# Performance work log

Hardware: AMD Instinct MI355X
Metric: run time of the kernel (lower is better)

The kernel has to match this reference:

```python
"""Two layers of a hybrid recurrent decoder trunk, run for a prompt group and a sample group sharing one set of weights.

Layer 0 (even): one combined input projection whose columns are split between an RWKV-7 time-mixing head group
(8 heads x 64) and a GLA gated-linear-attention head group (4 heads, dk=64, dv=128); their outputs are concatenated
and passed through one output projection. Layer 1 (odd): S5 diagonal complex state-space layer (64 channel groups of 16,
each driving a 64-dim complex state), then GELU and a GLU output projection. Every layer is followed by a squared-ReLU
MLP; every sub-layer uses sandwich RMSNorm (pre-norm on the input, post-norm on the output before the residual add).

Inputs:
  x_prompt (BATCH, SEQ, D_MODEL); x_sample (DEC_BATCH, DEC_SEQ, D_MODEL)
  state_rwkv_shift (N_EVEN, DEC_BATCH, RWKV_PROJ)   last projected RWKV row (token-shift buffer)
  state_rwkv_wkv   (N_EVEN, DEC_BATCH, RWKV_HEADS, RWKV_HEAD, RWKV_HEAD)  RWKV-7 matrix state (value x key)
  state_gla        (N_EVEN, DEC_BATCH, GLA_HEADS, GLA_DK, GLA_DV)          GLA matrix state
  state_s5_re, state_s5_im (N_ODD, DEC_BATCH, S5_GROUPS, S5_STATE)          S5 complex state
  then all weights.
Returns (y_prompt (BATCH,SEQ,D), y_sample (DEC_BATCH,DEC_SEQ,D),
  rwkv_shift_prompt (N_EVEN,BATCH,RWKV_PROJ), rwkv_shift_sample (N_EVEN,DEC_BATCH,RWKV_PROJ),
  rwkv_wkv_prompt (N_EVEN,BATCH,H,N,N), rwkv_wkv_sample (N_EVEN,DEC_BATCH,H,N,N),
  gla_prompt (N_EVEN,BATCH,4,64,128), gla_sample (N_EVEN,DEC_BATCH,4,64,128),
  s5_re_prompt (N_ODD,BATCH,G,P), s5_re_sample (N_ODD,DEC_BATCH,G,P),
  s5_im_prompt (N_ODD,BATCH,G,P), s5_im_sample (N_ODD,DEC_BATCH,G,P)).
"""
import math
import jax, jax.numpy as jnp
from jax import lax

D_MODEL = 1024
BATCH = 8
SEQ = 2048
DEPTH = 2
DEC_BATCH = 128
DEC_SEQ = 8

N_EVEN = (DEPTH + 1) // 2
N_ODD = DEPTH // 2
RWKV_HEADS = 8
RWKV_HEAD = 64
RWKV_W = RWKV_HEADS * RWKV_HEAD
DECAY_LORA = 64
AAA_LORA = 64
GATE_LORA = 128
RWKV_PROJ = 3 * RWKV_W + DECAY_LORA + AAA_LORA + GATE_LORA
RWKV_SPLITS = [RWKV_W, 2 * RWKV_W, 3 * RWKV_W, 3 * RWKV_W + DECAY_LORA, 3 * RWKV_W + DECAY_LORA + AAA_LORA]
GN_EPS = 64e-5
GLA_HEADS = 4
GLA_DK = 64
GLA_DV = 128
GLA_K = GLA_HEADS * GLA_DK
GLA_V = GLA_HEADS * GLA_DV
GLA_GATE_LORA = 16
GLA_TAU = 16.0
GLA_CHUNK = 32
GLA_PROJ = 2 * GLA_K + 2 * GLA_V + GLA_GATE_LORA
GLA_SPLITS = [GLA_K, 2 * GLA_K, 2 * GLA_K + GLA_V, 2 * GLA_K + GLA_V + GLA_GATE_LORA]
MIX_IN = RWKV_PROJ + GLA_PROJ
MIX_OUT = RWKV_W + GLA_V
S5_WIDTH = D_MODEL
S5_GROUP = 16
S5_GROUPS = S5_WIDTH // S5_GROUP
S5_STATE = 64
DT_MIN = 1e-3
DT_MAX = 1e-1
D_FF = 4 * D_MODEL
NORM_EPS = 1e-6


def rmsnorm(x, g):
    xf = x.astype(jnp.float32)
    y = xf * lax.rsqrt(jnp.mean(xf * xf, axis=-1, keepdims=True) + NORM_EPS)
    return (y * g.astype(jnp.float32)).astype(x.dtype)


def rwkv7_mix(p, shift0, S0, mix, w0, w2, a0, a2, g2, k_k, k_a, r_k, gn_g, gn_b):
    B, T, _ = p.shape
    prev = jnp.concatenate([shift0[:, None, :].astype(jnp.float32), p[:, :-1]], axis=1)
    z = p + (prev - p) * mix
    r, k, v, xw, xa, xg = jnp.split(z, RWKV_SPLITS, axis=-1)
    w = -jax.nn.softplus(-(w0 + jnp.tanh(xw) @ w2)) - 0.5
    decay = jnp.exp(-jnp.exp(w))
    a = jax.nn.sigmoid(a0 + xa @ a2)
    g = jax.nn.sigmoid(xg) @ g2
    heads = lambda t: t.reshape(B, T, RWKV_HEADS, RWKV_HEAD)
    kk = heads(k * k_k)
    kk = kk * lax.rsqrt(jnp.maximum(jnp.sum(kk * kk, axis=-1, keepdims=True), 1e-24))
    k = k * (1.0 + (a - 1.0) * k_a)
    rh, kh, vh, wh, ah = heads(r), heads(k), heads(v), heads(decay), heads(a)

    def step(S, inp):
        r_t, w_t, k_t, v_t, kk_t, a_t = inp
        s_kk = jnp.einsum('bhij,bhj->bhi', S, kk_t)
        S = (S * w_t[:, :, None, :]
             - s_kk[..., None] * (kk_t * a_t)[:, :, None, :]
             + v_t[..., None] * k_t[:, :, None, :])
        return S, jnp.einsum('bhij,bhj->bhi', S, r_t)

    xs = tuple(jnp.moveaxis(t, 1, 0) for t in (rh, wh, kh, vh, kk, ah))
    S_T, y = lax.scan(step, S0.astype(jnp.float32), xs)
    y = jnp.moveaxis(y, 0, 1)
    mean_y = jnp.mean(y, axis=-1, keepdims=True)
    var_y = jnp.mean(jnp.square(y - mean_y), axis=-1, keepdims=True)
    yn = ((y - mean_y) * lax.rsqrt(var_y + GN_EPS)).reshape(B, T, RWKV_W) * gn_g + gn_b
    bonus = jnp.sum(rh * kh * r_k.reshape(RWKV_HEADS, RWKV_HEAD), axis=-1, keepdims=True) * vh
    out = (yn + bonus.reshape(B, T, RWKV_W)) * g
    return out, p[:, -1], S_T


def gla_chunked(q, k, v, gk, S0):
    B, T, H, DK = q.shape
    DV = v.shape[-1]
    C = min(GLA_CHUNK, T)
    pad = (-T) % C
    if pad:
        padt = lambda t: jnp.pad(t, ((0, 0), (0, pad), (0, 0), (0, 0)))
        q, k, v, gk = padt(q), padt(k), padt(v), padt(gk)
    Tp = T + pad
    n = Tp // C
    blk = lambda t: t.reshape(B, n, C, H, t.shape[-1]).transpose(1, 0, 2, 3, 4)
    qc, kc, vc, gc = blk(q), blk(k), blk(v), blk(gk)
    bc = jnp.cumsum(gc, axis=2)
    b_last = bc[:, :, -1]
    q_t = qc * jnp.exp(bc)
    k_t = kc * jnp.exp(-bc)
    k_s = kc * jnp.exp(b_last[:, :, None] - bc)
    mask = jnp.tril(jnp.ones((C, C), dtype=bool))
    att = jnp.where(mask, jnp.einsum('nbihd,nbjhd->nbhij', q_t, k_t), 0.0)
    o_intra = jnp.einsum('nbhij,nbjhv->nbihv', att, vc)

    def step(S, inp):
        q_n, k_n, v_n, bl = inp
        o = jnp.einsum('bihd,bhdv->bihv', q_n, S)
        S = jnp.exp(bl)[..., None] * S + jnp.einsum('bjhd,bjhv->bhdv', k_n, v_n)
        return S, o

    S_T, o_inter = lax.scan(step, S0, (q_t, k_s, vc, b_last))
    o = (o_intra + o_inter).transpose(1, 0, 2, 3, 4).reshape(B, Tp, H, DV)[:, :T]
    return o, S_T


def gla_mix(p, S0, wa2, ba, g_norm):
    B, T, _ = p.shape
    q, k, v, xa, gz = jnp.split(p, GLA_SPLITS, axis=-1)
    gk = jax.nn.log_sigmoid(xa @ wa2 + ba) / GLA_TAU
    q = q * GLA_DK ** -0.5
    hk = lambda t: t.reshape(B, T, GLA_HEADS, GLA_DK)
    o, S_T = gla_chunked(hk(q), hk(k), v.reshape(B, T, GLA_HEADS, GLA_DV), hk(gk), S0.astype(jnp.float32))
    o = o * lax.rsqrt(jnp.mean(o * o, axis=-1, keepdims=True) + NORM_EPS) * g_norm
    o = o.reshape(B, T, GLA_V) * jax.nn.silu(gz)
    return o, S_T


def _cplx_affine_combine(left, right):
    ar1, ai1, br1, bi1 = left
    ar2, ai2, br2, bi2 = right
    return (ar2 * ar1 - ai2 * ai1, ar2 * ai1 + ai2 * ar1,
            ar2 * br1 - ai2 * bi1 + br2, ar2 * bi1 + ai2 * br1 + bi2)


def s5_scan(u, x0_re, x0_im, lam_re, lam_im, log_dt, b_re, b_im, c_re, c_im, d_skip):
    B, T, E = u.shape
    uf = u.astype(jnp.float32)
    ug = uf.reshape(B, T, S5_GROUPS, S5_GROUP)
    dt = jnp.exp(log_dt.astype(jnp.float32))[:, None]
    lr = lam_re.astype(jnp.float32)
    li = lam_im.astype(jnp.float32)
    mag = jnp.exp(lr * dt)
    ang = li * dt
    ab_re, ab_im = mag * jnp.cos(ang), mag * jnp.sin(ang)
    den = lr * lr + li * li
    f_re = ((ab_re - 1.0) * lr + ab_im * li) / den
    f_im = (ab_im * lr - (ab_re - 1.0) * li) / den
    bb_re = f_re[..., None] * b_re - f_im[..., None] * b_im
    bb_im = f_re[..., None] * b_im + f_im[..., None] * b_re
    e_re = jnp.einsum('btgc,gpc->tbgp', ug, bb_re)
    e_im = jnp.einsum('btgc,gpc->tbgp', ug, bb_im)
    x0r = x0_re.astype(jnp.float32)
    x0i = x0_im.astype(jnp.float32)
    e_re = e_re.at[0].add(ab_re * x0r - ab_im * x0i)
    e_im = e_im.at[0].add(ab_re * x0i + ab_im * x0r)
    a_re = jnp.broadcast_to(ab_re, (T, 1) + ab_re.shape)
    a_im = jnp.broadcast_to(ab_im, (T, 1) + ab_im.shape)
    _, _, s_re, s_im = lax.associative_scan(_cplx_affine_combine, (a_re, a_im, e_re, e_im), axis=0)
    y = jnp.einsum('tbgp,gcp->btgc', s_re, c_re) - jnp.einsum('tbgp,gcp->btgc', s_im, c_im)
    y = y.reshape(B, T, E) + d_skip * uf
    return y, s_re[-1], s_im[-1]


def even_mixer(h, shift0, wkv0, gla0, prm, i):
    p = jnp.matmul(h, prm['w_mix_in'][i]).astype(jnp.float32)
    o_r, sh, wkv = rwkv7_mix(p[..., :RWKV_PROJ], shift0, wkv0, prm['rwkv_mu'][i], prm['rwkv_w0'][i],
                             prm['rwkv_w2'][i], prm['rwkv_a0'][i], prm['rwkv_a2'][i], prm['rwkv_g2'][i],
                             prm['rwkv_k_k'][i], prm['rwkv_k_a'][i], prm['rwkv_r_k'][i],
                             prm['rwkv_gn_g'][i], prm['rwkv_gn_b'][i])
    o_g, gl = gla_mix(p[..., RWKV_PROJ:], gla0, prm['gla_wa2'][i], prm['gla_ba'][i], prm['gla_norm'][i])
    o = jnp.concatenate([o_r, o_g], axis=-1).astype(h.dtype)
    return jnp.matmul(o, prm['w_mix_out'][i]), sh, wkv, gl


def odd_mixer(h, s_re0, s_im0, prm, i):
    u = jnp.matmul(h, prm['s5_w_in'][i])
    y, s_re, s_im = s5_scan(u, s_re0, s_im0, prm['s5_lam_re'][i], prm['s5_lam_im'][i], prm['s5_log_dt'][i],
                            prm['s5_b_re'][i], prm['s5_b_im'][i], prm['s5_c_re'][i], prm['s5_c_im'][i],
                            prm['s5_d'][i])
    zo = jnp.matmul(jax.nn.gelu(y).astype(h.dtype), prm['s5_w_out'][i])
    out = zo[..., :D_MODEL] * jax.nn.sigmoid(zo[..., D_MODEL:])
    return out, s_re, s_im


def trunk(x, st_shift, st_wkv, st_gla, st_re, st_im, prm):
    new_shift, new_wkv, new_gla, new_re, new_im = [], [], [], [], []
    for layer in range(DEPTH):
        i = layer // 2
        h = rmsnorm(x, prm['norm_mix_pre'][layer])
        if layer % 2 == 0:
            m, sh, wkv, gl = even_mixer(h, st_shift[i], st_wkv[i], st_gla[i], prm, i)
            new_shift.append(sh)
            new_wkv.append(wkv)
            new_gla.append(gl)
        else:
            m, sre, sim = odd_mixer(h, st_re[i], st_im[i], prm, i)
            new_re.append(sre)
            new_im.append(sim)
        x = x + rmsnorm(m, prm['norm_mix_post'][layer])
        h = rmsnorm(x, prm['norm_ffn_pre'][layer])
        f = jnp.matmul(jnp.square(jax.nn.relu(jnp.matmul(h, prm['w_ff_up'][layer]))), prm['w_ff_down'][layer])
        x = x + rmsnorm(f, prm['norm_ffn_post'][layer])
    st = lambda lst: jnp.stack(lst).astype(x.dtype)
    return x, st(new_shift), st(new_wkv), st(new_gla), st(new_re), st(new_im)


def setup_inputs(seed: int = 0) -> dict:
    key = jax.random.key(seed)
    keys = iter(jax.random.split(key, 64))

    def nrm(shape, scale):
        return jax.random.normal(next(keys), shape, jnp.float32) * scale

    def gain(shape):
        return 1.0 + nrm(shape, 0.02)

    def unif(shape, lo, hi):
        return jax.random.uniform(next(keys), shape, jnp.float32, minval=lo, maxval=hi)

    E, L = N_EVEN, N_ODD
    G, P = S5_GROUPS, S5_STATE
    inp = {}
    inp['x_prompt'] = nrm((BATCH, SEQ, D_MODEL), 1.0)
    inp['x_sample'] = nrm((DEC_BATCH, DEC_SEQ, D_MODEL), 1.0)
    inp['state_rwkv_shift'] = nrm((E, DEC_BATCH, RWKV_PROJ), 1.0)
    inp['state_rwkv_wkv'] = nrm((E, DEC_BATCH, RWKV_HEADS, RWKV_HEAD, RWKV_HEAD), 0.5)
    inp['state_gla'] = nrm((E, DEC_BATCH, GLA_HEADS, GLA_DK, GLA_DV), 0.5)
    inp['state_s5_re'] = nrm((L, DEC_BATCH, G, P), 0.5)
    inp['state_s5_im'] = nrm((L, DEC_BATCH, G, P), 0.5)
    inp['norm_mix_pre'] = gain((DEPTH, D_MODEL))
    inp['norm_mix_post'] = gain((DEPTH, D_MODEL))
    inp['norm_ffn_pre'] = gain((DEPTH, D_MODEL))
    inp['norm_ffn_post'] = gain((DEPTH, D_MODEL))
    inp['w_mix_in'] = nrm((E, D_MODEL, MIX_IN), D_MODEL ** -0.5)
    inp['w_mix_out'] = nrm((E, MIX_OUT, D_MODEL), MIX_OUT ** -0.5)
    inp['rwkv_mu'] = unif((E, RWKV_PROJ), 0.0, 1.0)
    inp['rwkv_w0'] = unif((E, RWKV_W), -6.0, -1.0)
    inp['rwkv_w2'] = nrm((E, DECAY_LORA, RWKV_W), 0.1)
    inp['rwkv_a0'] = nrm((E, RWKV_W), 0.1)
    inp['rwkv_a2'] = nrm((E, AAA_LORA, RWKV_W), 0.1)
    inp['rwkv_g2'] = nrm((E, GATE_LORA, RWKV_W), GATE_LORA ** -0.5)
    inp['rwkv_k_k'] = 0.85 + nrm((E, RWKV_W), 0.02)
    inp['rwkv_k_a'] = 1.0 + nrm((E, RWKV_W), 0.02)
    inp['rwkv_r_k'] = nrm((E, RWKV_W), 0.1)
    inp['rwkv_gn_g'] = gain((E, RWKV_W))
    inp['rwkv_gn_b'] = nrm((E, RWKV_W), 0.02)
    inp['gla_wa2'] = nrm((E, GLA_GATE_LORA, GLA_K), GLA_GATE_LORA ** -0.5)
    inp['gla_ba'] = nrm((E, GLA_K), 0.1)
    inp['gla_norm'] = gain((E, GLA_DV))
    inp['s5_w_in'] = nrm((L, D_MODEL, S5_WIDTH), D_MODEL ** -0.5)
    inp['s5_lam_re'] = -0.5 + nrm((L, G, P), 0.01)
    inp['s5_lam_im'] = math.pi * jnp.arange(P, dtype=jnp.float32)[None, None, :] + nrm((L, G, P), 0.01)
    inp['s5_log_dt'] = unif((L, G), math.log(DT_MIN), math.log(DT_MAX))
    inp['s5_b_re'] = nrm((L, G, P, S5_GROUP), (2.0 * S5_GROUP) ** -0.5)
    inp['s5_b_im'] = nrm((L, G, P, S5_GROUP), (2.0 * S5_GROUP) ** -0.5)
    inp['s5_c_re'] = nrm((L, G, S5_GROUP, P), (2.0 * P) ** -0.5)
    inp['s5_c_im'] = nrm((L, G, S5_GROUP, P), (2.0 * P) ** -0.5)
    inp['s5_d'] = nrm((L, S5_WIDTH), 1.0)
    inp['s5_w_out'] = nrm((L, S5_WIDTH, 2 * D_MODEL), S5_WIDTH ** -0.5)
    inp['w_ff_up'] = nrm((DEPTH, D_MODEL, D_FF), D_MODEL ** -0.5)
    inp['w_ff_down'] = nrm((DEPTH, D_FF, D_MODEL), D_FF ** -0.5)
    return inp


def reference(x_prompt, x_sample, state_rwkv_shift, state_rwkv_wkv, state_gla, state_s5_re, state_s5_im,
              norm_mix_pre, norm_mix_post, norm_ffn_pre, norm_ffn_post,
              w_mix_in, w_mix_out, rwkv_mu, rwkv_w0, rwkv_w2, rwkv_a0, rwkv_a2, rwkv_g2,
              rwkv_k_k, rwkv_k_a, rwkv_r_k, rwkv_gn_g, rwkv_gn_b, gla_wa2, gla_ba, gla_norm,
              s5_w_in, s5_lam_re, s5_lam_im, s5_log_dt, s5_b_re, s5_b_im, s5_c_re, s5_c_im, s5_d, s5_w_out,
              w_ff_up, w_ff_down):
    prm = dict(norm_mix_pre=norm_mix_pre, norm_mix_post=norm_mix_post, norm_ffn_pre=norm_ffn_pre,
               norm_ffn_post=norm_ffn_post, w_mix_in=w_mix_in, w_mix_out=w_mix_out, rwkv_mu=rwkv_mu,
               rwkv_w0=rwkv_w0, rwkv_w2=rwkv_w2, rwkv_a0=rwkv_a0, rwkv_a2=rwkv_a2, rwkv_g2=rwkv_g2,
               rwkv_k_k=rwkv_k_k, rwkv_k_a=rwkv_k_a, rwkv_r_k=rwkv_r_k, rwkv_gn_g=rwkv_gn_g,
               rwkv_gn_b=rwkv_gn_b, gla_wa2=gla_wa2, gla_ba=gla_ba, gla_norm=gla_norm,
               s5_w_in=s5_w_in, s5_lam_re=s5_lam_re, s5_lam_im=s5_lam_im, s5_log_dt=s5_log_dt,
               s5_b_re=s5_b_re, s5_b_im=s5_b_im, s5_c_re=s5_c_re, s5_c_im=s5_c_im, s5_d=s5_d,
               s5_w_out=s5_w_out, w_ff_up=w_ff_up, w_ff_down=w_ff_down)
    Bp = x_prompt.shape[0]
    dt_p = x_prompt.dtype
    z_shift = jnp.zeros((N_EVEN, Bp) + state_rwkv_shift.shape[2:], dt_p)
    z_wkv = jnp.zeros((N_EVEN, Bp) + state_rwkv_wkv.shape[2:], dt_p)
    z_gla = jnp.zeros((N_EVEN, Bp) + state_gla.shape[2:], dt_p)
    z_re = jnp.zeros((N_ODD, Bp) + state_s5_re.shape[2:], dt_p)
    z_im = jnp.zeros((N_ODD, Bp) + state_s5_im.shape[2:], dt_p)
    y_prompt, sh_p, wkv_p, gla_p, re_p, im_p = trunk(x_prompt, z_shift, z_wkv, z_gla, z_re, z_im, prm)
    y_sample, sh_s, wkv_s, gla_s, re_s, im_s = trunk(x_sample, state_rwkv_shift, state_rwkv_wkv, state_gla,
                                                     state_s5_re, state_s5_im, prm)
    return (y_prompt, y_sample, sh_p, sh_s, wkv_p, wkv_s, gla_p, gla_s, re_p, re_s, im_p, im_s)
```

## Files before the change

kernel.hip:

```cpp
#include <hip/hip_runtime.h>
#include <cstdio>
#include <cstdint>
#define MK_N_LAUNCHES 1
#define PROBE_MASK 0
namespace pg8 {
#define PG8_LAS __attribute__((address_space(3)))
typedef unsigned short bf16_t;
typedef short bf16x8 __attribute__((ext_vector_type(8)));
typedef float f32x4 __attribute__((ext_vector_type(4)));
typedef unsigned u32x4 __attribute__((ext_vector_type(4)));
constexpr int BM = 256, BK = 64, HALF = 128, HTB = HALF * BK * 2  , STAGE_BYTES = 8 * HTB, NXCD = 8, WGM = 8;

__host__ __device__ __forceinline__ int lds_byte(int r, int c) { const int st = (r >> 4) * 2 + (c >> 5), rr = r & 15, cc = c & 31, ob = rr * 64 + cc * 2; return st * 1024 + (ob ^ (((ob >> 9) & 1) << 5)); }
__host__ __device__ __forceinline__ void stage_rc(int b, int& R, int& C) { const int st = b / 1024, sb = b % 1024, swz = sb ^ (((sb >> 9) & 1) << 5); R = (st >> 1) * 16 + swz / 64; C = (st & 1) * 32 + (swz % 64) / 2; }
__host__ __device__ __forceinline__ int perm32(int rho) { const int n = rho >> 4, i = rho & 15; return 8 * (i >> 2) + 4 * n + (i & 3); }

struct Unit { int pm, pn, k0, nt, slab; };
struct Gemm { const bf16_t* A; const bf16_t* Bt; int M, N, K; };

struct StaticOrder {
    int nM, nN, nwg, G, c, ntk;
    __host__ __device__ void init(int M, int N, int G_, int c_, int K_) { nM = M / BM; nN = N / BM; nwg = nM * nN; G = G_; c = c_; ntk = K_ / BK; }
    __host__ __device__ bool next(int i, Unit& u) const {
        const long L = (long)i * G + c; if (L >= nwg) return false;
        int wgid = (int)L; { const int q = nwg / NXCD, r = nwg % NXCD, xcd = wgid % NXCD, off = wgid / NXCD; wgid = (xcd < r ? xcd * (q + 1) : r * (q + 1) + (xcd - r) * q) + off; }
        const int nig = WGM * nN, gid = wgid / nig, fm = gid * WGM, gsz = (nM - fm) < WGM ? (nM - fm) : WGM;
        u.pm = fm + ((wgid % nig) % gsz); u.pn = (wgid % nig) / gsz; u.k0 = 0; u.nt = ntk; u.slab = -1; return true;
    }
    __device__ __forceinline__ void a_ready(const Unit&) const {}
    __device__ __forceinline__ void done(const Unit&) const {}
};
struct SplitOrder {
    StaticOrder P; int nwp, nsl, nts, nNs, nMs, pm0, nsub;
    __host__ __device__ void init(int Mp, int Ms, int N, int G_, int c_, int K_, int nsl_) { P.init(Mp, N, G_, c_, K_); nwp = P.nwg; nsl = nsl_; nts = (K_ / BK) / nsl_; nNs = N / BM; nMs = Ms / BM; pm0 = Mp / BM; nsub = nMs * nNs * nsl_; }
    __host__ __device__ bool next(int i, Unit& u) const {
        const long L = (long)i * P.G + P.c;
        if (L < nwp) return P.next(i, u);
        const int s = (int)(L - nwp); if (s >= nsub) return false;
        const int sl = s % nsl, t = s / nsl;
        u.pm = pm0 + (t % nMs); u.pn = t / nMs; u.k0 = sl * nts * BK; u.nt = nts; u.slab = sl; return true;
    }
    __device__ __forceinline__ void a_ready(const Unit&) const {}
    __device__ __forceinline__ void done(const Unit&) const {}
};

__device__ __forceinline__ unsigned cvt_pk_bf16(float lo, float hi) { unsigned r; asm volatile("v_cvt_pk_bf16_f32 %0, %1, %2" : "=v"(r) : "v"(lo), "v"(hi)); return r; }
typedef float f32x2 __attribute__((ext_vector_type(2)));
template <int ACT> struct EpiBf16 {
    static constexpr bool PERM = true, AFTER_DRAIN = false;
    bf16_t* O; int ldc;
    __device__ __forceinline__ void operator()(const f32x4 (&acc)[2][2][4][2], const Unit& u, int wr, int wc, int fr, int fq) const {
        const int row0 = u.pm * BM + wr * 64 + fr; const int col0 = u.pn * BM + wc * 32 + 8 * fq;
#pragma unroll
        for (int ai = 0; ai < 2; ++ai)
#pragma unroll
            for (int m = 0; m < 4; ++m) { bf16_t* rowp = O + (size_t)(row0 + ai * HALF + m * 16) * ldc + col0;
#pragma unroll
                for (int bj = 0; bj < 2; ++bj) { f32x4 v0 = acc[ai][bj][m][0], v1 = acc[ai][bj][m][1];
                    if (ACT == 3) {
#pragma unroll
                        for (int j = 0; j < 4; ++j) { const float a = fmaxf(v0[j], 0.f), b = fmaxf(v1[j], 0.f); v0[j] = a * a; v1[j] = b * b; } }
                    u32x4 w; w.x = cvt_pk_bf16(v0[0], v0[1]); w.y = cvt_pk_bf16(v0[2], v0[3]); w.z = cvt_pk_bf16(v1[0], v1[1]); w.w = cvt_pk_bf16(v1[2], v1[3]);
                    *(u32x4*)(rowp + bj * HALF) = w; } }
    }
};
struct EpiF32 {
    static constexpr bool PERM = false, AFTER_DRAIN = false;
    bf16_t* C; int ldc; float* S; int slab_row0, slab_rows;
    __device__ __forceinline__ void operator()(const f32x4 (&acc)[2][2][4][2], const Unit& u, int wr, int wc, int fr, int fq) const {
        const int row0 = u.pm * BM + wr * 64 + fr, col0 = u.pn * BM + wc * 32 + 4 * fq;
        if (u.slab >= 0) {
            float* base = S + ((ptrdiff_t)u.slab * slab_rows - slab_row0) * (ptrdiff_t)ldc;
#pragma unroll
            for (int ai = 0; ai < 2; ++ai)
#pragma unroll
                for (int m = 0; m < 4; ++m) { float* rowp = base + (size_t)(row0 + ai * HALF + m * 16) * ldc + col0;
#pragma unroll
                    for (int bj = 0; bj < 2; ++bj)
#pragma unroll
                        for (int n = 0; n < 2; ++n) *(f32x4*)(rowp + bj * HALF + n * 16) = acc[ai][bj][m][n]; }
        } else {
            typedef unsigned u32x2 __attribute__((ext_vector_type(2)));
#pragma unroll
            for (int ai = 0; ai < 2; ++ai)
#pragma unroll
                for (int m = 0; m < 4; ++m) { bf16_t* rowp = C + (size_t)(row0 + ai * HALF + m * 16) * ldc + col0;
#pragma unroll
                    for (int bj = 0; bj < 2; ++bj)
#pragma unroll
                        for (int n = 0; n < 2; ++n) { const f32x4 v = acc[ai][bj][m][n]; u32x2 w; w.x = cvt_pk_bf16(v[0], v[1]); w.y = cvt_pk_bf16(v[2], v[3]); *(u32x2*)(rowp + bj * HALF + n * 16) = w; } }
        }
    }
};

struct EpiBf16S {
    static constexpr bool PERM = true, AFTER_DRAIN = false;
    bf16_t* O; int ldc; float* S; int slab_row0, slab_rows;
    __device__ __forceinline__ void operator()(const f32x4 (&acc)[2][2][4][2], const Unit& u, int wr, int wc, int fr, int fq) const {
        const int row0 = u.pm * BM + wr * 64 + fr; const int col0 = u.pn * BM + wc * 32 + 8 * fq;
        if (u.slab >= 0) {
            float* base = S + ((ptrdiff_t)u.slab * slab_rows - slab_row0) * (ptrdiff_t)ldc;
#pragma unroll
            for (int ai = 0; ai < 2; ++ai)
#pragma unroll
                for (int m = 0; m < 4; ++m) { float* rowp = base + (size_t)(row0 + ai * HALF + m * 16) * ldc + col0;
#pragma unroll
                    for (int bj = 0; bj < 2; ++bj) { *(f32x4*)(rowp + bj * HALF) = acc[ai][bj][m][0]; *(f32x4*)(rowp + bj * HALF + 4) = acc[ai][bj][m][1]; } }
        } else {
#pragma unroll
            for (int ai = 0; ai < 2; ++ai)
#pragma unroll
                for (int m = 0; m < 4; ++m) { bf16_t* rowp = O + (size_t)(row0 + ai * HALF + m * 16) * ldc + col0;
#pragma unroll
                    for (int bj = 0; bj < 2; ++bj) { const f32x4 v0 = acc[ai][bj][m][0], v1 = acc[ai][bj][m][1];
                        u32x4 w; w.x = cvt_pk_bf16(v0[0], v0[1]); w.y = cvt_pk_bf16(v0[2], v0[3]); w.z = cvt_pk_bf16(v1[0], v1[1]); w.w = cvt_pk_bf16(v1[2], v1[3]);
                        *(u32x4*)(rowp + bj * HALF) = w; } }
        }
    }
};
struct EpiGlu {
    static constexpr bool PERM = false, AFTER_DRAIN = false;
    bf16_t* C; int ldc;
    __device__ __forceinline__ void operator()(const f32x4 (&acc)[2][2][4][2], const Unit& u, int wr, int wc, int fr, int fq) const {
        const int row0 = u.pm * BM + wr * 64 + fr, col0 = u.pn * HALF + wc * 32 + 4 * fq;
#pragma unroll
        for (int ai = 0; ai < 2; ++ai)
#pragma unroll
            for (int m = 0; m < 4; ++m) { bf16_t* rowp = C + (size_t)(row0 + ai * HALF + m * 16) * ldc + col0;
#pragma unroll
                for (int n = 0; n < 2; ++n) { const f32x4 v = acc[ai][0][m][n], g = acc[ai][1][m][n]; f32x4 o;
#pragma unroll
                    for (int j = 0; j < 4; ++j) o[j] = v[j] * __builtin_amdgcn_rcpf(1.0f + __expf(-g[j]));
                    typedef unsigned u32x2 __attribute__((ext_vector_type(2))); u32x2 w; w.x = cvt_pk_bf16(o[0], o[1]); w.y = cvt_pk_bf16(o[2], o[3]); *(u32x2*)(rowp + n * 16) = w; } }
    }
};

template <class Epi, class Sched, bool ALIGN_EPI = false, bool SP2 = false>
__device__ __forceinline__ void gemm_phase(PG8_LAS unsigned char* lds, const Gemm g, const Sched& S, const Epi& E, const int tid  ) {
    const int wid = __builtin_amdgcn_readfirstlane(tid >> 6), lane = tid & 63, wr = wid >> 2, wc = wid & 3, fr = lane & 15, fq = lane >> 4;
    const int K = g.K;
    unsigned voffA[2], voffB[2];
#pragma unroll
    for (int i = 0; i < 2; ++i) { int R, C; stage_rc(tid * 16 + i * 8192, R, C); const int Rb = Epi::PERM ? ((R & ~31) + perm32(R & 31)) : R;
        voffA[i] = (unsigned)(R * K + C) * 2u; voffB[i] = (unsigned)(Rb * K + C) * 2u; }
    const size_t kstep = (size_t)(BK * 2);
    const size_t hstep = (size_t)HALF * K * 2;
    const size_t tstep = 2 * hstep;
    const unsigned ldsw = (unsigned)wid * 1024u;
    const int aoff = lds_byte(wr * 64 + fr, fq * 8), boff = lds_byte(wc * 32 + fr, fq * 8);
#define PG8_SA(b, h) (((b) * 2 + (h)) * HTB)
#define PG8_SB(b, h) ((4 + (b) * 2 + (h)) * HTB)
#define PG8_STAGE(bufoff, gbase, voff) do { _Pragma("unroll") for (int _i = 0; _i < 2; ++_i) \
        __builtin_amdgcn_global_load_lds((const unsigned*)((const char*)(gbase) + (voff)[_i]), (PG8_LAS unsigned*)(lds + (bufoff) + ldsw + _i * 8192), 16, 0, 0); } while (0)
#define PG8_LDA(dst, b, h) do { _Pragma("unroll") for (int m = 0; m < 4; ++m) _Pragma("unroll") for (int k = 0; k < 2; ++k) dst[m][k] = *(const PG8_LAS bf16x8*)(lds + PG8_SA(b, h) + aoff + m * 2048 + k * 1024); } while (0)
#define PG8_LDB(dst, b, h) do { _Pragma("unroll") for (int n = 0; n < 2; ++n) _Pragma("unroll") for (int k = 0; k < 2; ++k) dst[n][k] = *(const PG8_LAS bf16x8*)(lds + PG8_SB(b, h) + boff + n * 2048 + k * 1024); } while (0)
#define PG8_MMA(ai, bj, At, Bt) do { __builtin_amdgcn_s_setprio(1); _Pragma("unroll") for (int m = 0; m < 4; ++m) _Pragma("unroll") for (int n = 0; n < 2; ++n) _Pragma("unroll") for (int k = 0; k < 2; ++k) \
        acc[ai][bj][m][n] = __builtin_amdgcn_mfma_f32_16x16x32_bf16(Bt[n][k], At[m][k], acc[ai][bj][m][n], 0, 0, 0); __builtin_amdgcn_s_setprio(0); } while (0)
#define PG8_WAIT_V(n) asm volatile("s_waitcnt vmcnt(" #n ")" ::: "memory")
#define PG8_WAIT_L(n) asm volatile("s_waitcnt lgkmcnt(" #n ")" ::: "memory")
#define PG8_BAR __builtin_amdgcn_s_barrier()
#define PG8_SCHED __builtin_amdgcn_sched_barrier(0)
    Unit cur, nxt; int ui = 0;
    if (!S.next(0, cur)) return;
    int nt = cur.nt;
    f32x4 acc[2][2][4][2];
#pragma unroll
    for (int a = 0; a < 2; ++a)
#pragma unroll
        for (int b = 0; b < 2; ++b)
#pragma unroll
            for (int m = 0; m < 4; ++m)
#pragma unroll
                for (int n = 0; n < 2; ++n) acc[a][b][m][n] = (f32x4){0.f, 0.f, 0.f, 0.f};
    bf16x8 At[4][2], B0[2][2], B1[2][2];
    const char* cA = (const char*)g.A + (size_t)cur.pm * tstep + (size_t)cur.k0 * 2; const char* cB = (const char*)g.Bt + (size_t)cur.pn * tstep + (size_t)cur.k0 * 2;
    S.a_ready(cur);
    if constexpr (SP2) {
        PG8_STAGE(PG8_SB(0, 0), cB, voffB); PG8_STAGE(PG8_SB(0, 1), cB + hstep, voffB); PG8_STAGE(PG8_SA(0, 0), cA, voffA); PG8_STAGE(PG8_SA(0, 1), cA + hstep, voffA);
        if (wr == 1) PG8_BAR;
        PG8_WAIT_V(2); PG8_BAR;
        PG8_STAGE(PG8_SB(1, 0), cB + kstep, voffB); PG8_STAGE(PG8_SA(1, 0), cA + kstep, voffA); PG8_STAGE(PG8_SB(1, 1), cB + hstep + kstep, voffB);
        PG8_WAIT_V(6); PG8_BAR;
    } else {
        PG8_STAGE(PG8_SB(0, 0), cB, voffB); PG8_STAGE(PG8_SA(0, 0), cA, voffA); PG8_STAGE(PG8_SB(0, 1), cB + hstep, voffB); PG8_STAGE(PG8_SA(0, 1), cA + hstep, voffA);
        if (wr == 1) PG8_BAR;
        PG8_WAIT_V(4); PG8_BAR;
        PG8_STAGE(PG8_SB(1, 0), cB + kstep, voffB); PG8_STAGE(PG8_SA(1, 0), cA + kstep, voffA); PG8_STAGE(PG8_SB(1, 1), cB + hstep + kstep, voffB);
        PG8_WAIT_V(6); PG8_BAR;
    }
    for (;;) {
        const bool has_next = S.next(ui + 1, nxt);
        const char* nA = has_next ? (const char*)g.A + (size_t)nxt.pm * tstep + (size_t)nxt.k0 * 2 : cA; const char* nB = has_next ? (const char*)g.Bt + (size_t)nxt.pn * tstep + (size_t)nxt.k0 * 2 : cB;
        for (int t = 0; t < nt; t += 2) {
            const bool last = (t == nt - 2);
            const char* a1 = cA + (size_t)(t + 1) * kstep;
            const char* a2 = last ? nA : cA + (size_t)(t + 2) * kstep; const char* b2 = last ? nB : cB + (size_t)(t + 2) * kstep;
            const char* a3 = a2 + kstep; const char* b3 = b2 + kstep;
            if (last && has_next) S.a_ready(nxt);
            if constexpr (SP2) {
            PG8_LDB(B0, 0, 0); PG8_LDB(B1, 0, 1); PG8_SCHED; PG8_LDA(At, 0, 0); PG8_STAGE(PG8_SA(1, 1), a1 + hstep, voffA);
            PG8_WAIT_V(8); PG8_WAIT_L(0); PG8_BAR; PG8_MMA(0, 0, At, B0); PG8_MMA(0, 1, At, B1); PG8_BAR; PG8_SCHED;
            PG8_LDA(At, 0, 1); PG8_STAGE(PG8_SB(0, 0), b2, voffB); PG8_STAGE(PG8_SB(0, 1), b2 + hstep, voffB); PG8_STAGE(PG8_SA(0, 0), a2, voffA);
            PG8_WAIT_V(8); PG8_WAIT_L(0); PG8_BAR; PG8_MMA(1, 0, At, B0); PG8_MMA(1, 1, At, B1); PG8_BAR; PG8_SCHED;
            PG8_LDB(B0, 1, 0); PG8_LDB(B1, 1, 1); PG8_SCHED; PG8_LDA(At, 1, 0); PG8_STAGE(PG8_SA(0, 1), a2 + hstep, voffA);
            PG8_WAIT_V(8); PG8_WAIT_L(0); PG8_BAR; PG8_MMA(0, 0, At, B0); PG8_MMA(0, 1, At, B1); PG8_BAR; PG8_SCHED;
            PG8_LDA(At, 1, 1); PG8_STAGE(PG8_SB(1, 0), b3, voffB); PG8_STAGE(PG8_SB(1, 1), b3 + hstep, voffB); PG8_STAGE(PG8_SA(1, 0), a3, voffA);
            PG8_WAIT_V(8); PG8_WAIT_L(0); PG8_BAR; PG8_MMA(1, 0, At, B0); PG8_MMA(1, 1, At, B1); PG8_BAR; PG8_SCHED;
            } else {
            PG8_LDB(B0, 0, 0); PG8_SCHED; PG8_LDA(At, 0, 0); PG8_STAGE(PG8_SA(1, 1), a1 + hstep, voffA);
            PG8_WAIT_L(8); PG8_BAR; PG8_WAIT_L(0); PG8_MMA(0, 0, At, B0); PG8_BAR; PG8_SCHED;
            PG8_LDB(B1, 0, 1); PG8_STAGE(PG8_SB(0, 0), b2, voffB);
            PG8_BAR; PG8_WAIT_L(0); PG8_MMA(0, 1, At, B1); PG8_BAR;
            PG8_LDA(At, 0, 1); PG8_STAGE(PG8_SA(0, 0), a2, voffA);
            PG8_BAR; PG8_WAIT_L(0); PG8_MMA(1, 0, At, B0); PG8_BAR; PG8_SCHED;
            PG8_STAGE(PG8_SB(0, 1), b2 + hstep, voffB);
            PG8_WAIT_V(6); PG8_BAR; PG8_MMA(1, 1, At, B1); PG8_BAR;
            PG8_LDB(B0, 1, 0); PG8_SCHED; PG8_LDA(At, 1, 0); PG8_STAGE(PG8_SA(0, 1), a2 + hstep, voffA);
            PG8_WAIT_L(8); PG8_BAR; PG8_WAIT_L(0); PG8_MMA(0, 0, At, B0); PG8_BAR; PG8_SCHED;
            PG8_LDB(B1, 1, 1); PG8_STAGE(PG8_SB(1, 0), b3, voffB);
            PG8_BAR; PG8_WAIT_L(0); PG8_MMA(0, 1, At, B1); PG8_BAR;
            PG8_LDA(At, 1, 1); PG8_STAGE(PG8_SA(1, 0), a3, voffA);
            PG8_BAR; PG8_WAIT_L(0); PG8_MMA(1, 0, At, B0); PG8_BAR; PG8_SCHED;
            PG8_STAGE(PG8_SB(1, 1), b3 + hstep, voffB);
            PG8_WAIT_V(6); PG8_BAR; PG8_MMA(1, 1, At, B1); PG8_BAR;
            }
        }
        if constexpr (ALIGN_EPI) { if (wr == 0) PG8_BAR; }
        if constexpr (!Epi::AFTER_DRAIN) { E(acc, cur, wr, wc, fr, fq); S.done(cur); }
        if (!has_next) break;
#pragma unroll
        for (int a = 0; a < 2; ++a)
#pragma unroll
            for (int b = 0; b < 2; ++b)
#pragma unroll
                for (int m = 0; m < 4; ++m)
#pragma unroll
                    for (int n = 0; n < 2; ++n) acc[a][b][m][n] = (f32x4){0.f, 0.f, 0.f, 0.f};
        cur = nxt; cA = nA; cB = nB; ++ui; nt = cur.nt;
        if constexpr (ALIGN_EPI) { if (wr == 1) PG8_BAR; }
    }
    PG8_WAIT_V(0);
    if constexpr (!ALIGN_EPI) { if (wr == 0) PG8_BAR; }
    PG8_BAR;
    if constexpr (Epi::AFTER_DRAIN) { E.fused(acc, cur, wr, wc, fr, fq, lds, wid, lane); S.done(cur); }
#undef PG8_SA
#undef PG8_SB
#undef PG8_STAGE
#undef PG8_LDA
#undef PG8_LDB
#undef PG8_MMA
#undef PG8_WAIT_V
#undef PG8_WAIT_L
#undef PG8_BAR
#undef PG8_SCHED
}
}

#define GAS __attribute__((address_space(1)))
#define LAS __attribute__((address_space(3)))
typedef unsigned short bf16;
typedef unsigned v4u __attribute__((ext_vector_type(4)));
typedef unsigned v2u __attribute__((ext_vector_type(2)));
typedef float f32x4 __attribute__((ext_vector_type(4)));
typedef float f32x2 __attribute__((ext_vector_type(2)));
typedef float f32x16 __attribute__((ext_vector_type(16)));
typedef short bf16x8 __attribute__((ext_vector_type(8)));
#define LDS_WAIT() asm volatile("s_waitcnt lgkmcnt(0)" ::: "memory")
#define LDS_BARRIER() do { asm volatile("s_waitcnt lgkmcnt(0)" ::: "memory"); __builtin_amdgcn_s_barrier(); asm volatile("" ::: "memory"); } while (0)

constexpr int NWAVES = 8;
constexpr int TP = 16384, TS = 1024, TT = 17408, D = 1024, FF = 4096;
constexpr int NMIX = 3584, NMIX_REAL = 3344, PRW = 1792, GB = 1792;
constexpr int GQ = GB, GK = GB + 256, GV = GB + 512, GXA = GB + 1024, GGZ = GB + 1040;
enum { I_XP = 0, I_XS, I_SSH, I_SWKV, I_SGLA, I_SRE, I_SIM, I_NMPRE, I_NMPOST, I_NFPRE, I_NFPOST, I_WMIXIN, I_WMIXOUT, I_MU, I_W0, I_W2, I_A0, I_A2, I_G2,
       I_KK, I_KA, I_RK, I_GNG, I_GNB, I_WA2, I_BA, I_GNORM, I_S5WIN, I_LAMRE, I_LAMIM, I_LOGDT, I_BRE, I_BIM, I_CRE, I_CIM, I_S5D, I_S5WOUT, I_WUP, I_WDN, N_IN };
constexpr size_t O_Y = 0, O_SHP = 17825792, O_SHS = 17840128, O_WKVP = 18069504, O_WKVS = 18331648, O_GLAP = 22525952, O_GLAS = 22788096,
                 O_REP = 26982400, O_RES = 27015168, O_IMP = 27539456, O_IMS = 27572224, O_END = 28096512;
constexpr size_t KiB = 1024, MiB = 1024 * 1024;
constexpr size_t WS_CTL = 0, CTL_ZERO_BYTES = 64 * KiB;
constexpr size_t WS_SLOTW = 256 * KiB;
constexpr size_t WS_RM = WS_SLOTW + 16 * MiB;
constexpr size_t WS_RH = WS_RM + 68 * MiB;
constexpr size_t WS_R2 = WS_RH + 34 * MiB;
constexpr size_t WS_END = WS_R2 + 136 * MiB;
static_assert(WS_END <= 256 * MiB, "ws map");
constexpr size_t SW_W1T = 0, SW_W2T = 7 * MiB, SW_LW2 = 9 * MiB, SW_LA2 = 9 * MiB + 64 * KiB, SW_LG2 = 9 * MiB + 128 * KiB, SW_LWA2 = 9 * MiB + 256 * KiB;
constexpr size_t SW_UP = 0, SW_DN = 8 * MiB;
constexpr size_t SW_S5IN = 0, SW_S5OUT = 2 * MiB, SW_BOP = 6 * MiB, SW_COP = 6 * MiB + 256 * KiB, SW_LAM = 6 * MiB + 768 * KiB;
constexpr int CW_BAR = 4096;
constexpr int RING_BYTES = 131072, LDSCTL_OFF = RING_BYTES, MISC_OFF = LDSCTL_OFF + 320, LDS_BYTES = 147456;
constexpr int N_PHASES = 20;

typedef __bf16 bf16x2_t __attribute__((ext_vector_type(2)));
__device__ __forceinline__ unsigned pk2h_raw(float lo, float hi) { const f32x2 v = {lo, hi}; const bf16x2_t b = __builtin_convertvector(v, bf16x2_t); return __builtin_bit_cast(unsigned, b); }
__device__ __forceinline__ unsigned pk2h(float lo, float hi) { unsigned r = pk2h_raw(lo, hi); asm("s_nop 1" : "+v"(r)); return r; }
#ifndef FENCE_PREP
#define FENCE_PREP 0
#endif
#ifndef FENCE_OPS
#define FENCE_OPS 0
#endif
#ifndef FENCE_RING
#define FENCE_RING 0
#endif
#define cvt_fence2(a, b) asm("s_nop 1" : "+v"(a), "+v"(b))
#define cvt_fence3(a, b, c) asm("s_nop 1" : "+v"(a), "+v"(b), "+v"(c))
#define cvt_fence4(a, b, c, d) asm("s_nop 1" : "+v"(a), "+v"(b), "+v"(c), "+v"(d))
#define cvt_fence8(w) asm("s_nop 1" : "+v"((w)[0]), "+v"((w)[1]), "+v"((w)[2]), "+v"((w)[3]), "+v"((w)[4]), "+v"((w)[5]), "+v"((w)[6]), "+v"((w)[7]))
__device__ __forceinline__ unsigned f2bf(float f) { unsigned u = __builtin_bit_cast(unsigned, f); return (u + 0x7fffu + ((u >> 16) & 1u)) >> 16; }
__device__ __forceinline__ unsigned pk2(float lo, float hi) { return f2bf(lo) | (f2bf(hi) << 16); }
__device__ __forceinline__ unsigned pk2i(float lo, float hi) { return pk2(lo, hi); }
__device__ __forceinline__ float bflo(unsigned u) { return __builtin_bit_cast(float, u << 16); }
__device__ __forceinline__ float bfhi(unsigned u) { return __builtin_bit_cast(float, u & 0xffff0000u); }
__device__ __forceinline__ f32x4 unpk4(v2u v) { return (f32x4){bflo(v.x), bfhi(v.x), bflo(v.y), bfhi(v.y)}; }
__device__ __forceinline__ float wave_sum(float v) {
#pragma unroll
    for (int o = 1; o < 64; o <<= 1) v += __shfl_xor(v, o);
    return v;
}
__device__ __forceinline__ float ar8(float x) {
    x += __builtin_amdgcn_update_dpp(0.f, x, 0xB1, 0xF, 0xF, true);
    x += __builtin_amdgcn_update_dpp(0.f, x, 0x4E, 0xF, 0xF, true);
    x += __builtin_amdgcn_update_dpp(0.f, x, 0x141, 0xF, 0xF, true);
    return x;
}
__device__ __forceinline__ float ar16(float x) { x = ar8(x); x += __builtin_amdgcn_update_dpp(0.f, x, 0x140, 0xF, 0xF, true); return x; }
__device__ __forceinline__ float dpp_xor1(float x) { return __builtin_amdgcn_update_dpp(0.f, x, 0xB1, 0xF, 0xF, true); }
__device__ __forceinline__ bool tok_first(int tok) { return tok < TP ? (tok & 2047) == 0 : (tok & 7) == 0; }
__device__ __forceinline__ bool tok_last(int tok) { return tok < TP ? (tok & 2047) == 2047 : (tok & 7) == 7; }
__device__ __forceinline__ float frcp(float v) { return __builtin_amdgcn_rcpf(v); }
__device__ __forceinline__ float sigmoidf_(float v) { return frcp(1.0f + __expf(-v)); }

#define XB_TMO      128
#define XB_XCNT(j)  (256  + 64 * (j))
#define XB_XSUB(j)  (1280 + 64 * (j))
#define XB_XGEN(j)  (2304 + 64 * (j))
#define XB_TOP      3328
#define XB_TOPGEN   3392
#define XCD_BAR_WORDS 3456
#define XB_SPIN_CAP (1u << 18)

__device__ __forceinline__ unsigned xb_ld(unsigned* p)              { return __hip_atomic_load(p, __ATOMIC_RELAXED, __HIP_MEMORY_SCOPE_AGENT); }
__device__ __forceinline__ unsigned xb_add(unsigned* p, unsigned v) { return __hip_atomic_fetch_add(p, v, __ATOMIC_RELAXED, __HIP_MEMORY_SCOPE_AGENT); }
__device__ __forceinline__ unsigned xb_xcc_id() { return (unsigned)__builtin_amdgcn_s_getreg((3 << 11) | 20) & 0xFu; }
#define XB_SPIN(cond, bar) do { unsigned _sp = 0; while (cond) { __builtin_amdgcn_s_sleep(1); \
    if ((++_sp & 255u) == 0u) { if (xb_ld(&(bar)[XB_TMO])) break; if (_sp > XB_SPIN_CAP) { atomicAdd(&(bar)[XB_TMO], 1u); break; } } } } while (0)

__device__ __forceinline__ bool xb_thread0(int wave) { return (__builtin_amdgcn_mbcnt_hi(~0u, __builtin_amdgcn_mbcnt_lo(~0u, 0u)) == 0u) && (wave == 0); }
struct XcdBarrier {
    unsigned* bar; unsigned x; int wave;
    volatile LAS unsigned* st;
};

__device__ __forceinline__ XcdBarrier xcd_barrier_post(unsigned* bar, volatile LAS unsigned* st, int wave) {
    XcdBarrier b; b.bar = bar; b.x = xb_xcc_id(); b.st = st; b.wave = wave;
    if (xb_thread0(wave)) (void)xb_add(&bar[XB_XCNT(b.x)], 1u);
    return b;
}
__device__ __forceinline__ void xcd_barrier_complete(unsigned* bar, unsigned x, unsigned& nloc, unsigned& nx) {
    const unsigned G = gridDim.x * gridDim.y * gridDim.z;
    unsigned sum, cnt, mine, sp = 0u;
    for (;;) {
        sum = 0u; cnt = 0u; mine = 0u;
#pragma unroll
        for (unsigned j = 0; j < 16; ++j) { const unsigned c = xb_ld(&bar[XB_XCNT(j)]); sum += c; cnt += (c > 0u) ? 1u : 0u; mine = (j == x) ? c : mine; }
        if (sum == G) break;
        __builtin_amdgcn_s_sleep(1);
        if ((++sp & 255u) == 0u) { if (xb_ld(&bar[XB_TMO])) break; if (sp > XB_SPIN_CAP) { atomicAdd(&bar[XB_TMO], 1u); break; } }
    }
    nloc = mine > 0u ? mine : 1u; nx = cnt > 0u ? cnt : 1u;
}

__device__ __forceinline__ void xcd_barrier(const XcdBarrier& b) {
    asm volatile("s_waitcnt vmcnt(0)" ::: "memory");
    __syncthreads();
    if (xb_thread0(b.wave)) {
        unsigned* bar = b.bar;
        __builtin_amdgcn_s_waitcnt(0);
        unsigned nloc = b.st[0], nx = b.st[1];
        if (nloc == 0u) { xcd_barrier_complete(bar, b.x, nloc, nx); b.st[0] = nloc; b.st[1] = nx; }
        const unsigned old = xb_add(&bar[XB_XSUB(b.x)], 1u);
        const unsigned gen = old / nloc;
        if (old + 1u == (gen + 1u) * nloc) {
            __builtin_amdgcn_fence(__ATOMIC_RELEASE, "agent");
            asm volatile("s_waitcnt vmcnt(0)" ::: "memory");
            const unsigned og = xb_add(&bar[XB_TOP], 1u);
            const unsigned tg = og / nx;
            if (og + 1u == (tg + 1u) * nx) xb_add(&bar[XB_TOPGEN], 1u);
            else XB_SPIN(xb_ld(&bar[XB_TOPGEN]) == tg, bar);
            __builtin_amdgcn_fence(__ATOMIC_ACQUIRE, "agent");
            xb_add(&bar[XB_XGEN(b.x)], 1u);
            asm volatile("s_waitcnt vmcnt(0)" ::: "memory");
        } else {
            XB_SPIN(xb_ld(&bar[XB_XGEN(b.x)]) == gen, bar);
            __builtin_amdgcn_fence(__ATOMIC_ACQUIRE, "agent");
            asm volatile("s_waitcnt vmcnt(0)" ::: "memory");
        }
    }
    __syncthreads();
}

__device__ __forceinline__ void transpose_item(const float* W, int K, int Nsrc, bf16* WT, int mode, LAS float* scr, int item, int nblk, int lane) {
    const int kb = item / nblk, nb = item % nblk, k0 = 64 * kb, n0 = 32 * nb;
    const int kr = lane >> 3, c4 = 4 * (lane & 7); const bool okc = (n0 + c4 < Nsrc);
    f32x4 v[8];
#pragma unroll
    for (int i = 0; i < 8; ++i) v[i] = okc ? *(const f32x4*)(W + (size_t)(k0 + 8 * i + kr) * Nsrc + n0 + c4) : (f32x4){0.f, 0.f, 0.f, 0.f};
#pragma unroll
    for (int i = 0; i < 8; ++i) { LAS float* d = scr + (8 * i + kr) * 33 + c4; d[0] = v[i].x; d[1] = v[i].y; d[2] = v[i].z; d[3] = v[i].w; }
    LDS_WAIT(); asm volatile("" ::: "memory");
    int rb = n0;
    if (mode == 1) { const int c = n0; rb = (c < 1024) ? (256 * (c >> 7) + (c & 127)) : (256 * ((c - 1024) >> 7) + 128 + ((c - 1024) & 127)); }
    const int c8 = lane & 7;
#pragma unroll
    for (int j = 0; j < 4; ++j) { const int n = (lane >> 3) + 8 * j; const LAS float* s = scr + (8 * c8) * 33 + n;
        v4u o; o.x = pk2h_raw(s[0 * 33], s[1 * 33]); o.y = pk2h_raw(s[2 * 33], s[3 * 33]); o.z = pk2h_raw(s[4 * 33], s[5 * 33]); o.w = pk2h_raw(s[6 * 33], s[7 * 33]); cvt_fence4(o.x, o.y, o.z, o.w);
        *(v4u*)(WT + (size_t)(rb + n) * K + k0 + 8 * c8) = o; }
    LDS_WAIT(); asm volatile("" ::: "memory");
}
__device__ __forceinline__ void transpose_matrix(const float* W, int K, int Nsrc, int Ncover, bf16* WT, int mode, LAS float* scr, int gw, int NGW, int lane) {
    const int nblk = Ncover / 32, nitems = (K / 64) * nblk;
    for (int it = gw; it < nitems; it += NGW) transpose_item(W, K, Nsrc, WT, mode, scr, it, nblk, lane);
}

struct RowRaw { f32x4 xf[4]; v2u xh[4]; v2u mh[4]; };
template <bool HAS_M, int XIN>
__device__ __forceinline__ void rowfix_load(RowRaw& R, int row, int lane, const float* xp, const float* xs, const bf16* xb, const bf16* m) {
    if (XIN == 0) { const float* xr = row < TP ? xp + (size_t)row * D : xs + (size_t)(row - TP) * D;
#pragma unroll
        for (int j = 0; j < 4; ++j) R.xf[j] = ((const f32x4*)xr)[lane + 64 * j];
    } else {
#pragma unroll
        for (int j = 0; j < 4; ++j) R.xh[j] = ((const v2u*)(xb + (size_t)row * D))[lane + 64 * j];
    }
    if (HAS_M) {
#pragma unroll
        for (int j = 0; j < 4; ++j) R.mh[j] = ((const v2u*)(m + (size_t)row * D))[lane + 64 * j];
    }
}
template <bool HAS_M, int XIN, int XOUT, bool WRITE_H, int NSLAB>
__device__ __forceinline__ void rowfix_finish(const RowRaw& R, int row, int lane, bf16* xb, const float* slabs, const f32x4 (&gp)[4], float* xout, const f32x4 (&gq)[4], bf16* h) {
    f32x4 v[4];
#pragma unroll
    for (int j = 0; j < 4; ++j) v[j] = (XIN == 0) ? R.xf[j] : unpk4(R.xh[j]);
    if (HAS_M) {
        f32x4 mm[4]; float s = 0.f;
        if (NSLAB > 0) {
#pragma unroll
            for (int j = 0; j < 4; ++j) mm[j] = (f32x4){0.f, 0.f, 0.f, 0.f};
#pragma unroll
            for (int sl = 0; sl < NSLAB; ++sl) {
                const f32x4* sp = (const f32x4*)(slabs + ((size_t)sl * 1024 + (row - TP)) * D);
#pragma unroll
                for (int j = 0; j < 4; ++j) mm[j] = mm[j] + sp[lane + 64 * j];
            }
        } else {
#pragma unroll
            for (int j = 0; j < 4; ++j) mm[j] = unpk4(R.mh[j]);
        }
#pragma unroll
        for (int j = 0; j < 4; ++j) s += (mm[j].x * mm[j].x + mm[j].y * mm[j].y) + (mm[j].z * mm[j].z + mm[j].w * mm[j].w);
        const float rs = rsqrtf(wave_sum(s) * (1.0f / D) + 1e-6f);
#pragma unroll
        for (int j = 0; j < 4; ++j) v[j] = v[j] + (mm[j] * rs) * gp[j];
    }
    if (XOUT == 2) {
#pragma unroll
        for (int j = 0; j < 4; ++j) ((f32x4*)(xout + (size_t)row * D))[lane + 64 * j] = v[j];
    }
    if (XOUT == 1) {
        unsigned long long* x8 = (unsigned long long*)(xb + (size_t)row * D) + lane; unsigned xw[8];
#pragma unroll
        for (int j = 0; j < 4; ++j) { xw[2 * j] = pk2h_raw(v[j].x, v[j].y); xw[2 * j + 1] = pk2h_raw(v[j].z, v[j].w); }
        cvt_fence8(xw);
#pragma unroll
        for (int j = 0; j < 4; ++j) x8[64 * j] = (unsigned long long)xw[2 * j] | ((unsigned long long)xw[2 * j + 1] << 32);
    }
    if (WRITE_H) {
        float s2 = 0.f;
#pragma unroll
        for (int j = 0; j < 4; ++j) s2 += (v[j].x * v[j].x + v[j].y * v[j].y) + (v[j].z * v[j].z + v[j].w * v[j].w);
        const float rs2 = rsqrtf(wave_sum(s2) * (1.0f / D) + 1e-6f);
        unsigned long long* o8 = (unsigned long long*)(h + (size_t)row * D) + lane; unsigned hw[8];
#pragma unroll
        for (int j = 0; j < 4; ++j) { const f32x4 o = (v[j] * rs2) * gq[j]; hw[2 * j] = pk2h_raw(o.x, o.y); hw[2 * j + 1] = pk2h_raw(o.z, o.w); }
        cvt_fence8(hw);
#pragma unroll
        for (int j = 0; j < 4; ++j) o8[64 * j] = (unsigned long long)hw[2 * j] | ((unsigned long long)hw[2 * j + 1] << 32);
    }
}
template <bool HAS_M, int XIN, int XOUT, bool WRITE_H, int NSLAB>
__device__ __forceinline__ void rowfix_rows(int vcu, int wave, int lane, const float* xp, const float* xs, bf16* xb, const bf16* m, const float* slabs, const float* gpost, float* xout, const float* gpre, bf16* h) {
    f32x4 gp[4], gq[4];
#pragma unroll
    for (int j = 0; j < 4; ++j) { gp[j] = HAS_M ? ((const f32x4*)gpost)[lane + 64 * j] : (f32x4){0.f, 0.f, 0.f, 0.f}; gq[j] = WRITE_H ? ((const f32x4*)gpre)[lane + 64 * j] : (f32x4){0.f, 0.f, 0.f, 0.f}; }
    if (wave < 4) { const int row = TP + 4 * vcu + wave; RowRaw R; rowfix_load<HAS_M && NSLAB == 0, XIN>(R, row, lane, xp, xs, xb, m); rowfix_finish<HAS_M, XIN, XOUT, WRITE_H, NSLAB>(R, row, lane, xb, slabs, gp, xout, gq, h); }
    asm volatile("s_waitcnt vmcnt(0)" ::: "memory");
    __syncthreads();
    for (int i = wave; i < 64; i += 2 * NWAVES) { const int ia = i, ib = i + NWAVES;
        const int rowA = 2048 * ((ia >> 1) & 7) + 2 * (4 * vcu + (ia >> 4)) + (ia & 1), rowB = 2048 * ((ib >> 1) & 7) + 2 * (4 * vcu + (ib >> 4)) + (ib & 1);
        RowRaw RA, RB; rowfix_load<HAS_M, XIN>(RA, rowA, lane, xp, xs, xb, m); rowfix_load<HAS_M, XIN>(RB, rowB, lane, xp, xs, xb, m);
        __builtin_amdgcn_sched_barrier(0);
        rowfix_finish<HAS_M, XIN, XOUT, WRITE_H, 0>(RA, rowA, lane, xb, slabs, gp, xout, gq, h);
        rowfix_finish<HAS_M, XIN, XOUT, WRITE_H, 0>(RB, rowB, lane, xb, slabs, gp, xout, gq, h); }
}

template <int K, int ACT  , bool SHIFT>
__device__ __forceinline__ void prep_afrags(bf16x8 (&A)[K / 16], const bf16* P, int tok, int colbase, const float* mu, const float* shift_state, int kh) {
    constexpr int KS = K / 16, GS = KS < 4 ? KS : 4;
    const bf16* prow = P + (size_t)tok * NMIX + colbase + 8 * kh;
    const bool first = tok_first(tok), sample_tile = tok >= TP;
#pragma unroll
    for (int g0 = 0; g0 < KS; g0 += GS) {
        v4u c[GS], p[GS]; f32x4 m0[GS], m1[GS], s0[GS], s1[GS];
#pragma unroll
        for (int ks = 0; ks < GS; ++ks) c[ks] = *(const v4u*)(prow + 16 * (g0 + ks));
        if (SHIFT) {
            const bf16* pp = first ? prow : prow - NMIX;
#pragma unroll
            for (int ks = 0; ks < GS; ++ks) p[ks] = *(const v4u*)(pp + 16 * (g0 + ks));
#pragma unroll
            for (int ks = 0; ks < GS; ++ks) { const float* mp = mu + colbase + 8 * kh + 16 * (g0 + ks); m0[ks] = *(const f32x4*)mp; m1[ks] = *(const f32x4*)(mp + 4); }
            if (__builtin_amdgcn_readfirstlane((int)sample_tile)) {
                const float* sp = shift_state + (size_t)((tok - TP) >> 3) * PRW + colbase + 8 * kh;
#pragma unroll
                for (int ks = 0; ks < GS; ++ks) { s0[ks] = *(const f32x4*)(sp + 16 * (g0 + ks)); s1[ks] = *(const f32x4*)(sp + 16 * (g0 + ks) + 4); }
            } else {
#pragma unroll
                for (int ks = 0; ks < GS; ++ks) { s0[ks] = (f32x4){0.f, 0.f, 0.f, 0.f}; s1[ks] = (f32x4){0.f, 0.f, 0.f, 0.f}; }
            }
        }
#pragma unroll
        for (int ks = 0; ks < GS; ++ks) {
            float x[8] = {bflo(c[ks].x), bfhi(c[ks].x), bflo(c[ks].y), bfhi(c[ks].y), bflo(c[ks].z), bfhi(c[ks].z), bflo(c[ks].w), bfhi(c[ks].w)};
            if (SHIFT) {
                const float pq[8] = {bflo(p[ks].x), bfhi(p[ks].x), bflo(p[ks].y), bfhi(p[ks].y), bflo(p[ks].z), bfhi(p[ks].z), bflo(p[ks].w), bfhi(p[ks].w)};
                const float sv[8] = {s0[ks].x, s0[ks].y, s0[ks].z, s0[ks].w, s1[ks].x, s1[ks].y, s1[ks].z, s1[ks].w};
                const float mv[8] = {m0[ks].x, m0[ks].y, m0[ks].z, m0[ks].w, m1[ks].x, m1[ks].y, m1[ks].z, m1[ks].w};
#pragma unroll
                for (int j = 0; j < 8; ++j) { const float pv = first ? sv[j] : pq[j]; x[j] = x[j] + (pv - x[j]) * mv[j]; }
            }
#pragma unroll
            for (int j = 0; j < 8; ++j) { if (ACT == 1) x[j] = 1.0f - 2.0f * frcp(1.0f + __expf(2.0f * x[j])); if (ACT == 2) x[j] = sigmoidf_(x[j]); }
            v4u o; o.x = pk2i(x[0], x[1]); o.y = pk2i(x[2], x[3]); o.z = pk2i(x[4], x[5]); o.w = pk2i(x[6], x[7]);
            A[g0 + ks] = __builtin_bit_cast(bf16x8, o);
        }
    }
}
template <int K>
__device__ __forceinline__ void prep_ldb(bf16x8 (&B)[K / 16], const bf16* WT, int n0, int lane) {
    const bf16* brow = WT + (size_t)(n0 + (lane & 31)) * K + 8 * (lane >> 5);
#pragma unroll
    for (int ks = 0; ks < K / 16; ++ks) B[ks] = *(const bf16x8*)(brow + 16 * ks);
}
template <int K>
__device__ __forceinline__ f32x16 prep_mma(const bf16x8 (&A)[K / 16], const bf16x8 (&B)[K / 16]) {
    f32x16 acc;
#pragma unroll
    for (int r = 0; r < 16; ++r) acc[r] = 0.f;
#pragma unroll
    for (int ks = 0; ks < K / 16; ++ks) acc = __builtin_amdgcn_mfma_f32_32x32x16_bf16(A[ks], B[ks], acc, 0, 0, 0);
    return acc;
}
#define PREP_LDSET(KK, WT, BIASP, BS, BB, ntv) do { const int ntl_ = (ntv) < nt1 ? (ntv) : nt1 - 1; BS = (BIASP)[32 * ntl_ + n]; prep_ldb<KK>(BB, WT, 32 * ntl_, lane); } while (0)
#define PREP_NT_LOOP(KK, WT, BIASP, AFRAGS_EARLY, AFRAGS_LATE, EPI) do { bf16x8 B0[(KK) / 16], B1[(KK) / 16], B2[(KK) / 16], B3[(KK) / 16]; float bs0, bs1, bs2, bs3; \
        AFRAGS_EARLY; \
        PREP_LDSET(KK, WT, BIASP, bs0, B0, nt0); PREP_LDSET(KK, WT, BIASP, bs1, B1, nt0 + 1); PREP_LDSET(KK, WT, BIASP, bs2, B2, nt0 + 2); \
        AFRAGS_LATE; \
        for (int nt_ = nt0; nt_ < nt1; nt_ += 4) { \
            PREP_LDSET(KK, WT, BIASP, bs3, B3, nt_ + 3); { const f32x16 acc = prep_mma<KK>(A, B0); const int nt = nt_; const float bias = bs0; EPI } \
            PREP_LDSET(KK, WT, BIASP, bs0, B0, nt_ + 4); { const f32x16 acc = prep_mma<KK>(A, B1); const int nt = nt_ + 1; const float bias = bs1; EPI } \
            PREP_LDSET(KK, WT, BIASP, bs1, B1, nt_ + 5); { const f32x16 acc = prep_mma<KK>(A, B2); const int nt = nt_ + 2; const float bias = bs2; EPI } \
            PREP_LDSET(KK, WT, BIASP, bs2, B2, nt_ + 6); { const f32x16 acc = prep_mma<KK>(A, B3); const int nt = nt_ + 3; const float bias = bs3; EPI } \
        } } while (0)
template <int VAR  , int JSEL = -1, int WPB = NWAVES, int T0 = 0, int NT = TT / 32>
__device__ __forceinline__ void phase_prep(int gw, int NGW, int lane, const float* const* in, const bf16* P, const bf16* w2T, const bf16* a2T, const bf16* g2T, const bf16* wa2T,
                                           float* wdec, bf16* abuf, bf16* gbuf, float* ebuf) {
    constexpr int NU = NT * (JSEL < 0 ? 8 : 4);
    const int nfull = NU / NGW, nrem = NU - nfull * NGW, nwg = NGW / WPB, vcu_ = gw / WPB, wv_ = gw % WPB, nextra = (nrem - vcu_ + nwg - 1) / nwg;
    for (int k = 0; k < nfull + nextra; ++k) {
        int u;
        if (k < nfull) u = gw + k * NGW;
        else { const int e = k - nfull; if (wv_ != ((e + vcu_) & (WPB - 1))) continue; u = nfull * NGW + vcu_ + e * nwg; }
        unsigned z_ = 0u; asm volatile("" : "+v"(z_));
        const int lane_ = (int)__builtin_amdgcn_mbcnt_hi(~0u, __builtin_amdgcn_mbcnt_lo(~0u, z_)); (void)lane;
        const int n = lane_ & 31, hh = lane_ >> 5, kh = hh;
#define lane lane_
        const int tile = T0 + (JSEL < 0 ? (u >> 3) : (u >> 2)), job = JSEL < 0 ? ((u >> 1) & 3) : (2 * JSEL + ((u >> 1) & 1)), hf = u & 1, tok0 = tile * 32, tok = tok0 + (lane & 31);
        const int nt0 = (job == 3) ? 4 * hf : 8 * hf, nt1 = nt0 + ((job == 3) ? 4 : 8);
        if (job == 0) {
            bf16x8 A[4];
            PREP_NT_LOOP(64, w2T, in[I_W0], (void)0, (prep_afrags<64, 1, true>(A, P, tok, 1536, in[I_MU], in[I_SSH], kh)), {
                _Pragma("unroll") for (int r = 0; r < 16; ++r) { const int mm = 8 * (r >> 2) + 4 * hh + (r & 3); const float v = bias + acc[r];
                    const float sg = (VAR & 2) ? v : frcp(1.0f + __expf(-v)); const float wv = (VAR & 2) ? sg * 0.5f : __expf(-0.6065306597126334f * sg); if (!(VAR & 1) || wv == 1234.5f) wdec[(size_t)(tok0 + mm) * 512 + 32 * nt + n] = wv; } });
        } else if (job == 1) {
            bf16x8 A[4];
            PREP_NT_LOOP(64, a2T, in[I_A0], (void)0, (prep_afrags<64, 0, true>(A, P, tok, 1600, in[I_MU], in[I_SSH], kh)), {
                unsigned pkv[8];
                _Pragma("unroll") for (int q = 0; q < 8; ++q) { const float e0 = (VAR & 2) ? bias + acc[2 * q] : sigmoidf_(bias + acc[2 * q]); const float e1 = (VAR & 2) ? bias + acc[2 * q + 1] : sigmoidf_(bias + acc[2 * q + 1]); const bool odd = lane & 1;
                    const float rcv = dpp_xor1(odd ? e0 : e1);
                    pkv[q] = odd ? pk2h_raw(rcv, e1) : pk2h_raw(e0, rcv); }
                if (FENCE_PREP) cvt_fence8(pkv);
                _Pragma("unroll") for (int q = 0; q < 8; ++q) { if (!(VAR & 1) || pkv[q] == 0x12345u) *(unsigned*)(abuf + (size_t)(tok0 + 8 * (q >> 1) + 4 * hh + 2 * (q & 1) + (lane & 1)) * 512 + 32 * nt + (n & ~1)) = pkv[q]; } });
        } else if (job == 2) {
            bf16x8 A[8];
            PREP_NT_LOOP(128, g2T, in[I_A0], (prep_afrags<128, 2, true>(A, P, tok, 1664, in[I_MU], in[I_SSH], kh)), (void)0, { (void)bias;
                unsigned pkv[8];
                _Pragma("unroll") for (int q = 0; q < 8; ++q) { const float e0 = acc[2 * q]; const float e1 = acc[2 * q + 1]; const bool odd = lane & 1;
                    const float rcv = dpp_xor1(odd ? e0 : e1);
                    pkv[q] = odd ? pk2h_raw(rcv, e1) : pk2h_raw(e0, rcv); }
                if (FENCE_PREP) cvt_fence8(pkv);
                _Pragma("unroll") for (int q = 0; q < 8; ++q) { if (!(VAR & 1) || pkv[q] == 0x12345u) *(unsigned*)(gbuf + (size_t)(tok0 + 8 * (q >> 1) + 4 * hh + 2 * (q & 1) + (lane & 1)) * 512 + 32 * nt + (n & ~1)) = pkv[q]; } });
        } else {
            bf16x8 A[1];
            PREP_NT_LOOP(16, wa2T, in[I_BA], (void)0, (prep_afrags<16, 0, false>(A, P, tok, GXA, nullptr, nullptr, kh)), {
                _Pragma("unroll") for (int r = 0; r < 16; ++r) { const int mm = 8 * (r >> 2) + 4 * hh + (r & 3); const float v = bias + acc[r];
                    const float ls = (VAR & 2) ? v : fminf(v, 0.f) - __logf(1.0f + __expf(-fabsf(v))); const float ev = (VAR & 2) ? ls * 0.0625f : __expf(ls * 0.0625f); if (!(VAR & 1) || ev == 1234.5f) ebuf[(size_t)(tok0 + mm) * 256 + 32 * nt + n] = ev; } });
        }
    }
}
#undef lane
#undef PREP_NT_LOOP
#undef PREP_LDSET
constexpr int SS_R = 340, SS_G = 212;
constexpr int LDS_SR = 0, LDS_SG = 2 * 16 * SS_R * 4, LDS_YR = LDS_SG + 2 * 16 * SS_G * 4, LDS_YG = LDS_YR + 2 * 256 * 4, LDS_CT = LDS_YG + 2 * 256 * 4  ,
              LDS_SH = LDS_CT + 5 * 512 * 4  , LDS_SCAN_END = LDS_SH + 24 * 192 * 4;
static_assert(LDS_SCAN_END <= RING_BYTES, "scan LDS");
struct SItem { int tok0, h, r0, kidx; const float* init; float* fin; };
struct ScanCtx { const float* const* in; float* out; const bf16* P; const float* wdec; const bf16* abuf; const float* ebuf; bf16* yr; bf16* og; int sb, nsb; };

template <int TYPE>
__device__ __forceinline__ SItem scan_item(const ScanCtx& C, int i, int half) {
    int k = 2 * i + half, it = C.sb + C.nsb * k;
    if (it >= 4096) { k = 2 * i; it = C.sb + C.nsb * k; }
    SItem d; d.kidx = k; const int b = it >> 5; d.tok0 = TP + 8 * b;
    if (TYPE == 0) { const int h = (it >> 2) & 7; d.h = h; d.r0 = 16 * (it & 3); d.init = C.in[I_SWKV] + (size_t)(b * 8 + h) * 4096; d.fin = C.out + O_WKVS + (size_t)(b * 8 + h) * 4096; }
    else { const int h = (it >> 3) & 3; d.h = h; d.r0 = 16 * (it & 7); d.init = C.in[I_SGLA] + (size_t)(b * 4 + h) * 8192; d.fin = C.out + O_GLAS + (size_t)(b * 4 + h) * 8192; }
    return d;
}
struct LRegR { v2u a0, a1, a2, p0, p1, p2, aa; f32x4 w; };
struct LRegG { v2u a0, a1, a2; f32x4 w; };
__device__ __forceinline__ void ld_issue_r(LRegR& L, const ScanCtx& C, int i, int tg) {
    const int tk = tg >> 4, jq = tg & 15; const SItem d = scan_item<0>(C, i, tk >> 3);
    const int tok = d.tok0 + (tk & 7), col = d.h * 64 + 4 * jq; const bf16* b0 = C.P + (size_t)tok * NMIX + col;
    L.a0 = *(const v2u*)b0; L.a1 = *(const v2u*)(b0 + 512); L.a2 = *(const v2u*)(b0 + 1024);
    L.p0 = *(const v2u*)(b0 - NMIX); L.p1 = *(const v2u*)(b0 - NMIX + 512); L.p2 = *(const v2u*)(b0 - NMIX + 1024);
    L.aa = *(const v2u*)(C.abuf + (size_t)tok * 512 + col);
    L.w = *(const f32x4*)(C.wdec + (size_t)tok * 512 + col);
}
__device__ __forceinline__ void ld_process_r(const LRegR& L, const ScanCtx& C, int i, int tg, LAS float* slots, const LAS float* ct, const LAS float* sh) {
    const int tk = tg >> 4, jq = tg & 15, step = tk & 7; const SItem d = scan_item<0>(C, i, tk >> 3);
    LAS float* slot = slots + (i & 1) * (16 * SS_R);
    const f32x4 r = unpk4(L.a0), kx = unpk4(L.a1), v = unpk4(L.a2);
// ... 84 lines not shown
}
__device__ __forceinline__ void gla_steps2(const LAS float* slot, LAS float* yb, int jq, int lr, f32x4& SA, f32x4& SB) {
    float yk = 0.f;
    OpG ca = ldop_g(slot, 0, jq, lr), cb = ldop_g(slot, 8, jq, lr);
#pragma unroll
    for (int s = 0; s < 8; ++s) {
        OpG na = ca, nb = cb;
        if (s + 1 < 8) na = ldop_g(slot, s + 1, jq, lr);
        __builtin_amdgcn_sched_barrier(0);
        const float ya = gla_step1(SA, ca);
        __builtin_amdgcn_sched_barrier(0);
        if (s + 1 < 8) nb = ldop_g(slot, s + 9, jq, lr);
        __builtin_amdgcn_sched_barrier(0);
        const float yb_ = gla_step1(SB, cb);
        yk = (jq == s) ? ya : ((jq == s + 8) ? yb_ : yk);
        ca = na; cb = nb;
    }
    yb[jq * 16 + lr] = yk;
}
__device__ __forceinline__ f32x4 gla_state_ld(const float* p) { f32x4 S; S.x = p[0]; S.y = p[128]; S.z = p[256]; S.w = p[384]; return S; }
__device__ __forceinline__ void gla_state_st(float* p, const f32x4& S) { p[0] = S.x; p[128] = S.y; p[256] = S.z; p[384] = S.w; }

template <int VAR>
__device__ __forceinline__ void phase_scan(const ScanCtx& C, LAS unsigned char* lds, int tid) {
    const int wave = __builtin_amdgcn_readfirstlane(tid >> 6), lane = tid & 63;
    const int tg = tid & 255, rp = lane >> 4, jq = lane & 15, lr = 4 * (wave & 3) + rp;
    const int nk = (4096 - C.sb + C.nsb - 1) / C.nsb;
    const int ni = (nk + 1) >> 1;
    LAS float* ct = (LAS float*)(lds + LDS_CT); LAS float* sh = (LAS float*)(lds + LDS_SH);
    for (int i = tid; i < 5 * 512; i += NWAVES * 64) { const int w5 = i >> 9, cc = i & 511; ct[i] = (w5 < 3) ? C.in[I_MU][w5 * 512 + cc] : (w5 == 3 ? C.in[I_KK][cc] : C.in[I_KA][cc]); }
    for (int i = tid; i < nk * 192; i += NWAVES * 64) { const int kk_ = i / 192, rem = i % 192, w3 = rem >> 6, j = rem & 63; const int it = C.sb + C.nsb * kk_, b = it >> 5, h = (it >> 2) & 7;
        sh[i] = C.in[I_SSH][(size_t)b * PRW + w3 * 512 + h * 64 + j]; }
    __syncthreads();
    if (wave < 4) {
        LAS float* slots = (LAS float*)(lds + LDS_SR); LAS float* ybuf = (LAS float*)(lds + LDS_YR);
        LRegR L0, L1; f32x4 SA, SB;
        ld_issue_r(L0, C, 0, tg); ld_issue_r(L1, C, ni > 1 ? 1 : 0, tg);
        { const SItem dA = scan_item<0>(C, 0, 0), dB = scan_item<0>(C, 0, 1); SA = *(const f32x4*)(dA.init + (size_t)(dA.r0 + lr) * 64 + 4 * jq); SB = *(const f32x4*)(dB.init + (size_t)(dB.r0 + lr) * 64 + 4 * jq); }
        ld_process_r(L0, C, 0, tg, slots, ct, sh);
        LDS_BARRIER();
#define SCAN_BODY_R(i_, LI, LP) do { const int i = (i_), inx = i + 1 < ni ? i + 1 : ni - 1, iis = i + 2 < ni ? i + 2 : ni - 1; \
            const SItem nA = scan_item<0>(C, inx, 0), nB = scan_item<0>(C, inx, 1); \
            const f32x4 NA = *(const f32x4*)(nA.init + (size_t)(nA.r0 + lr) * 64 + 4 * jq), NB = *(const f32x4*)(nB.init + (size_t)(nB.r0 + lr) * 64 + 4 * jq); \
            ld_issue_r(LI, C, iis, tg); \
            if (i > 0) flush_y<0>(C, i - 1, tg, ybuf); \
            rwkv_steps2(slots + (i & 1) * (16 * SS_R), ybuf + (i & 1) * 256, jq, lr, SA, SB); \
            { const SItem dA = scan_item<0>(C, i, 0), dB = scan_item<0>(C, i, 1); *(f32x4*)(dA.fin + (size_t)(dA.r0 + lr) * 64 + 4 * jq) = SA; *(f32x4*)(dB.fin + (size_t)(dB.r0 + lr) * 64 + 4 * jq) = SB; } \
            SA = NA; SB = NB; \
            if (i + 1 < ni) ld_process_r(LP, C, i + 1, tg, slots, ct, sh); \
            LDS_BARRIER(); } while (0)
        for (int i2 = 0; i2 < ni; i2 += 2) { SCAN_BODY_R(i2, L0, L1); if (i2 + 1 < ni) SCAN_BODY_R(i2 + 1, L1, L0); }
#undef SCAN_BODY_R
        flush_y<0>(C, ni - 1, tg, ybuf);
    } else {
        LAS float* slots = (LAS float*)(lds + LDS_SG); LAS float* ybuf = (LAS float*)(lds + LDS_YG);
        LRegG L0, L1; f32x4 SA, SB;
        ld_issue_g(L0, C, 0, tg); ld_issue_g(L1, C, ni > 1 ? 1 : 0, tg);
        { const SItem dA = scan_item<1>(C, 0, 0), dB = scan_item<1>(C, 0, 1); SA = gla_state_ld(dA.init + (size_t)(4 * jq) * 128 + dA.r0 + lr); SB = gla_state_ld(dB.init + (size_t)(4 * jq) * 128 + dB.r0 + lr); }
        ld_process_g(L0, 0, tg, slots);
        LDS_BARRIER();
#define SCAN_BODY_G(i_, LI, LP) do { const int i = (i_), inx = i + 1 < ni ? i + 1 : ni - 1, iis = i + 2 < ni ? i + 2 : ni - 1; \
            const SItem nA = scan_item<1>(C, inx, 0), nB = scan_item<1>(C, inx, 1); \
            const f32x4 NA = gla_state_ld(nA.init + (size_t)(4 * jq) * 128 + nA.r0 + lr), NB = gla_state_ld(nB.init + (size_t)(4 * jq) * 128 + nB.r0 + lr); \
            ld_issue_g(LI, C, iis, tg); \
            if (i > 0) flush_y<1>(C, i - 1, tg, ybuf); \
            gla_steps2(slots + (i & 1) * (16 * SS_G), ybuf + (i & 1) * 256, jq, lr, SA, SB); \
            { const SItem dA = scan_item<1>(C, i, 0), dB = scan_item<1>(C, i, 1); gla_state_st(dA.fin + (size_t)(4 * jq) * 128 + dA.r0 + lr, SA); gla_state_st(dB.fin + (size_t)(4 * jq) * 128 + dB.r0 + lr, SB); } \
            SA = NA; SB = NB; \
            if (i + 1 < ni) ld_process_g(LP, i + 1, tg, slots); \
            LDS_BARRIER(); } while (0)
        for (int i2 = 0; i2 < ni; i2 += 2) { SCAN_BODY_G(i2, L0, L1); if (i2 + 1 < ni) SCAN_BODY_G(i2 + 1, L1, L0); }
#undef SCAN_BODY_G
        flush_y<1>(C, ni - 1, tg, ybuf);
    }
    __syncthreads();
}

template <bool DO_R, bool DO_G>
__device__ __forceinline__ void phase_post(int gw, int NGW, int lane, const float* const* in, float* out, const bf16* P, const bf16* yr, const bf16* og, const bf16* abuf, const bf16* gbuf, bf16* A2) {
    const int c0 = 8 * lane;
    float mur[8], muk[8], muv[8], ka[8], rk[8], gng[8], gnb[8], gnorm[8];
#pragma unroll
    for (int j = 0; j < 8; ++j) { mur[j] = in[I_MU][c0 + j]; muk[j] = in[I_MU][512 + c0 + j]; muv[j] = in[I_MU][1024 + c0 + j]; ka[j] = in[I_KA][c0 + j]; rk[j] = in[I_RK][c0 + j];
        gng[j] = in[I_GNG][c0 + j]; gnb[j] = in[I_GNB][c0 + j]; gnorm[j] = in[I_GNORM][(c0 + j) & 127]; }
    for (int tok = gw; tok < TT; tok += NGW) {
        const bf16* prow = P + (size_t)tok * NMIX;
        const bool first = tok_first(tok);
        if (DO_R) {
        float r[8], kx[8], v[8], pr[8], pk[8], pv[8];
        { const v4u a = *(const v4u*)(prow + c0), b = *(const v4u*)(prow + 512 + c0), c = *(const v4u*)(prow + 1024 + c0);
          r[0] = bflo(a.x); r[1] = bfhi(a.x); r[2] = bflo(a.y); r[3] = bfhi(a.y); r[4] = bflo(a.z); r[5] = bfhi(a.z); r[6] = bflo(a.w); r[7] = bfhi(a.w);
          kx[0] = bflo(b.x); kx[1] = bfhi(b.x); kx[2] = bflo(b.y); kx[3] = bfhi(b.y); kx[4] = bflo(b.z); kx[5] = bfhi(b.z); kx[6] = bflo(b.w); kx[7] = bfhi(b.w);
          v[0] = bflo(c.x); v[1] = bfhi(c.x); v[2] = bflo(c.y); v[3] = bfhi(c.y); v[4] = bflo(c.z); v[5] = bfhi(c.z); v[6] = bflo(c.w); v[7] = bfhi(c.w); }
        if (!first) { const v4u a = *(const v4u*)(prow - NMIX + c0), b = *(const v4u*)(prow - NMIX + 512 + c0), c = *(const v4u*)(prow - NMIX + 1024 + c0);
          pr[0] = bflo(a.x); pr[1] = bfhi(a.x); pr[2] = bflo(a.y); pr[3] = bfhi(a.y); pr[4] = bflo(a.z); pr[5] = bfhi(a.z); pr[6] = bflo(a.w); pr[7] = bfhi(a.w);
          pk[0] = bflo(b.x); pk[1] = bfhi(b.x); pk[2] = bflo(b.y); pk[3] = bfhi(b.y); pk[4] = bflo(b.z); pk[5] = bfhi(b.z); pk[6] = bflo(b.w); pk[7] = bfhi(b.w);
          pv[0] = bflo(c.x); pv[1] = bfhi(c.x); pv[2] = bflo(c.y); pv[3] = bfhi(c.y); pv[4] = bflo(c.z); pv[5] = bfhi(c.z); pv[6] = bflo(c.w); pv[7] = bfhi(c.w); }
        else if (tok >= TP) { const float* s = in[I_SSH] + (size_t)((tok - TP) >> 3) * PRW + c0;
#pragma unroll
          for (int j = 0; j < 8; ++j) { pr[j] = s[j]; pk[j] = s[512 + j]; pv[j] = s[1024 + j]; } }
        else {
#pragma unroll
          for (int j = 0; j < 8; ++j) { pr[j] = 0.f; pk[j] = 0.f; pv[j] = 0.f; } }
        const v4u av = *(const v4u*)(abuf + (size_t)tok * 512 + c0), gv = *(const v4u*)(gbuf + (size_t)tok * 512 + c0);
        const float a8[8] = {bflo(av.x), bfhi(av.x), bflo(av.y), bfhi(av.y), bflo(av.z), bfhi(av.z), bflo(av.w), bfhi(av.w)};
        const float g8[8] = {bflo(gv.x), bfhi(gv.x), bflo(gv.y), bfhi(gv.y), bflo(gv.z), bfhi(gv.z), bflo(gv.w), bfhi(gv.w)};
        const v4u yv = *(const v4u*)(yr + (size_t)tok * 512 + c0);
        const float y8[8] = {bflo(yv.x), bfhi(yv.x), bflo(yv.y), bfhi(yv.y), bflo(yv.z), bfhi(yv.z), bflo(yv.w), bfhi(yv.w)};
        float dot = 0.f, sy = 0.f;
#pragma unroll
        for (int j = 0; j < 8; ++j) { r[j] = r[j] + (pr[j] - r[j]) * mur[j]; kx[j] = kx[j] + (pk[j] - kx[j]) * muk[j]; v[j] = v[j] + (pv[j] - v[j]) * muv[j];
            const float km = kx[j] * (1.0f + (a8[j] - 1.0f) * ka[j]); dot += r[j] * km * rk[j]; sy += y8[j]; }
        dot = ar8(dot); const float mean = ar8(sy) * (1.0f / 64.0f);
        float sv = 0.f;
#pragma unroll
        for (int j = 0; j < 8; ++j) { const float dd = y8[j] - mean; sv += dd * dd; }
        const float rstd = rsqrtf(ar8(sv) * (1.0f / 64.0f) + 64e-5f);
        float o[8];
#pragma unroll
        for (int j = 0; j < 8; ++j) o[j] = ((y8[j] - mean) * rstd * gng[j] + gnb[j] + dot * v[j]) * g8[j];
        { v4u w; w.x = pk2h_raw(o[0], o[1]); w.y = pk2h_raw(o[2], o[3]); w.z = pk2h_raw(o[4], o[5]); w.w = pk2h_raw(o[6], o[7]); cvt_fence4(w.x, w.y, w.z, w.w); *(v4u*)(A2 + (size_t)tok * D + c0) = w; }
        }
        if (DO_G) {
        const v4u ov = *(const v4u*)(og + (size_t)tok * 512 + c0);
        const float o8[8] = {bflo(ov.x), bfhi(ov.x), bflo(ov.y), bfhi(ov.y), bflo(ov.z), bfhi(ov.z), bflo(ov.w), bfhi(ov.w)};
        float so = 0.f;
#pragma unroll
        for (int j = 0; j < 8; ++j) so += o8[j] * o8[j];
        const float rs = rsqrtf(ar16(so) * (1.0f / 128.0f) + 1e-6f);
        const v4u zv = *(const v4u*)(prow + GGZ + c0);
        const float z8[8] = {bflo(zv.x), bfhi(zv.x), bflo(zv.y), bfhi(zv.y), bflo(zv.z), bfhi(zv.z), bflo(zv.w), bfhi(zv.w)};
        float o[8];
#pragma unroll
        for (int j = 0; j < 8; ++j) o[j] = o8[j] * rs * gnorm[j] * (z8[j] * sigmoidf_(z8[j]));
        { v4u w; w.x = pk2h_raw(o[0], o[1]); w.y = pk2h_raw(o[2], o[3]); w.z = pk2h_raw(o[4], o[5]); w.w = pk2h_raw(o[6], o[7]); cvt_fence4(w.x, w.y, w.z, w.w); *(v4u*)(A2 + (size_t)tok * D + 512 + c0) = w; }
        }
        if (DO_R && tok_last(tok)) { const int seq = tok < TP ? (tok >> 11) : 8 + ((tok - TP) >> 3);
            float* dst = (seq < 8) ? out + O_SHP + (size_t)seq * PRW : out + O_SHS + (size_t)(seq - 8) * PRW;
            for (int cc = lane; cc < PRW; cc += 64) dst[cc] = __builtin_bit_cast(float, ((unsigned)prow[cc]) << 16); }
    }
}


__device__ __forceinline__ void sincos_d(double x, double& s, double& c) {
    const double TWO_PI = 6.283185307179586476925;
    const double kq = rint(x / TWO_PI); const double r = x - kq * TWO_PI;
    const double t = r * 0.125, t2 = t * t;
    double sn = t * (1.0 + t2 * (-1.0 / 6 + t2 * (1.0 / 120 + t2 * (-1.0 / 5040 + t2 * (1.0 / 362880 + t2 * (-1.0 / 39916800 + t2 * (1.0 / 6227020800.0)))))));
    double cs = 1.0 + t2 * (-0.5 + t2 * (1.0 / 24 + t2 * (-1.0 / 720 + t2 * (1.0 / 40320 + t2 * (-1.0 / 3628800 + t2 * (1.0 / 479001600.0 + t2 * (-1.0 / 87178291200.0)))))));
#pragma unroll
    for (int i = 0; i < 3; ++i) { const double s2 = 2.0 * sn * cs, c2 = cs * cs - sn * sn; sn = s2; cs = c2; }
    s = sn; c = cs;
}
__device__ __forceinline__ void s5_tables(int gtid, int gthreads, const float* const* in, f32x2* Lam, bf16* Bop, bf16* Cop) {
    for (int idx = gtid; idx < 64 * 64; idx += gthreads) {
        const int g = idx >> 6, p = idx & 63;
        const double lr = (double)in[I_LAMRE][idx], li = (double)in[I_LAMIM][idx], dt = exp((double)in[I_LOGDT][g]);
        const double mag = exp(lr * dt); double sn, cs; sincos_d(li * dt, sn, cs);
        const double abr = mag * cs, abi = mag * sn, den = lr * lr + li * li;
        const double fr = ((abr - 1.0) * lr + abi * li) / den, fi = (abi * lr - (abr - 1.0) * li) / den;
        Lam[idx] = (f32x2){(float)abr, (float)abi};
        const float* bre = in[I_BRE] + (size_t)idx * 16; const float* bim = in[I_BIM] + (size_t)idx * 16;
#pragma unroll 4
        for (int c = 0; c < 16; ++c) { const double br = bre[c], bi = bim[c];
            Bop[((size_t)g * 128 + p) * 16 + c] = (bf16)f2bf((float)(fr * br - fi * bi)); Bop[((size_t)g * 128 + 64 + p) * 16 + c] = (bf16)f2bf((float)(fr * bi + fi * br)); }
        const int n = p & 31, q = p >> 5;
        for (int ch = 0; ch < 16; ++ch) { const float cr = in[I_CRE][((size_t)g * 16 + ch) * 64 + p], ci = in[I_CIM][((size_t)g * 16 + ch) * 64 + p];
            Cop[((size_t)g * 32 + ch) * 128 + 4 * n + q] = (bf16)f2bf(cr); Cop[((size_t)g * 32 + ch) * 128 + 4 * n + 2 + q] = (bf16)f2bf(-ci);
            Cop[((size_t)g * 32 + 16 + ch) * 128 + 4 * n + q] = 0; Cop[((size_t)g * 32 + 16 + ch) * 128 + 4 * n + 2 + q] = 0; }
    }
}
__device__ __forceinline__ float sfma(float a, float b, float c) { float d; asm("v_fma_f32 %0, %1, %2, %3" : "=v"(d) : "v"(a), "v"(b), "v"(c)); return d; }
__device__ __forceinline__ float gelu_tanh(float x) { return x * __builtin_amdgcn_rcpf(1.0f + __expf(-1.5957691216057308f * (x + 0.044715f * x * x * x))); }
constexpr int XS_PITCH = 272;
struct S5Ctx { const bf16* U; bf16* YG; const bf16* Bop; const bf16* Cop; const f32x2* Lam; const float* dskip; const float* Us; };
struct S5In { v4u au; v2u u0, u1; };
template <bool FULLOUT>
__device__ __forceinline__ S5In s5_fetch(const S5Ctx& C, int g, int tokA, int tokB, int nvalid, int lane) {
    const int m = lane & 31, kh = lane >> 5, tau = 4 * (m >> 3) + (m & 3), bsel = (m >> 2) & 1;
    const int tokrow = (bsel ? tokB : tokA) + tau;
    S5In I; I.au = (v4u){0u, 0u, 0u, 0u}; I.u0 = I.u1 = (v2u){0u, 0u};
    if (tau < nvalid) {
        if (tokrow >= TP) {
            const float* sp = C.Us + (size_t)(tokrow - TP) * D + g * 16; f32x4 s4[4];
#pragma unroll
            for (int q = 0; q < 4; ++q) s4[q] = *(const f32x4*)(sp + 4 * q);
#pragma unroll
            for (int sl = 1; sl < 4; ++sl) {
#pragma unroll
                for (int q = 0; q < 4; ++q) s4[q] = s4[q] + *(const f32x4*)(sp + (size_t)sl * 1024 * D + 4 * q); }
            unsigned w[8];
#pragma unroll
            for (int q = 0; q < 4; ++q) { w[2 * q] = pk2(s4[q].x, s4[q].y); w[2 * q + 1] = pk2(s4[q].z, s4[q].w); }
            I.au = kh ? (v4u){w[4], w[5], w[6], w[7]} : (v4u){w[0], w[1], w[2], w[3]};
            if (FULLOUT) { I.u0 = kh ? (v2u){w[2], w[3]} : (v2u){w[0], w[1]}; I.u1 = kh ? (v2u){w[6], w[7]} : (v2u){w[4], w[5]}; }
        } else { const bf16* up = C.U + (size_t)tokrow * D + g * 16; I.au = *(const v4u*)(up + 8 * kh); if (FULLOUT) { I.u0 = *(const v2u*)(up + 4 * kh); I.u1 = *(const v2u*)(up + 8 + 4 * kh); } }
    }
    return I;
}
template <bool FULLOUT>
__device__ __forceinline__ S5In s5_fetch_p(const S5Ctx& C, int g, int tokA, int tokB, int lane) {
    const int m = lane & 31, kh = lane >> 5, tau = 4 * (m >> 3) + (m & 3), bsel = (m >> 2) & 1;
    const bf16* up = C.U + (size_t)((bsel ? tokB : tokA) + tau) * D + g * 16;
    S5In I; I.au = *(const v4u*)(up + 8 * kh); I.u0 = I.u1 = (v2u){0u, 0u};
    return I;
}
__device__ __forceinline__ void s5_skip_from_au(S5In& I, int kh) {
    const unsigned s0 = kh ? I.au.x : I.au.z, s1 = kh ? I.au.y : I.au.w;
    const unsigned r0 = (unsigned)__shfl_xor((int)s0, 32), r1 = (unsigned)__shfl_xor((int)s1, 32);
    I.u0 = kh ? (v2u){r0, r1} : (v2u){I.au.x, I.au.y}; I.u1 = kh ? (v2u){I.au.z, I.au.w} : (v2u){r0, r1};
}
template <bool FULLOUT>
__device__ __forceinline__ void s5_chunk(const S5Ctx& C, const S5In& I, int g, int tokA, int tokB, int nvalid, int lane, const bf16x8 (&Bf)[4], const bf16x8 (&Cf)[8],
                                         f32x2 a0, f32x2 a1, const f32x4 (&dsk)[2], float (&st)[4], float (&cap)[4], LAS unsigned char* xs) {
    const int m = lane & 31, kh = lane >> 5, tau = 4 * (m >> 3) + (m & 3), bsel = (m >> 2) & 1;
    const int tokrow = (bsel ? tokB : tokA) + tau;
    const bf16x8 Af = __builtin_bit_cast(bf16x8, I.au);
    f32x16 e[4];
#pragma unroll
    for (int nt = 0; nt < 4; ++nt) {
#pragma unroll
        for (int r = 0; r < 16; ++r) e[nt][r] = 0.f;
        e[nt] = __builtin_amdgcn_mfma_f32_32x32x16_bf16(Af, Bf[nt], e[nt], 0, 0, 0);
    }
    float re0 = st[0], im0 = st[1], re1 = st[2], im1 = st[3];
    asm volatile("s_nop 15\n\ts_nop 15\n\ts_nop 15" : "+v"(e[0]), "+v"(e[1]), "+v"(e[2]), "+v"(e[3]));
    const float na0y = -a0.y, na1y = -a1.y;
#pragma unroll
    for (int r = 0; r < 16; ++r) {
        const float t0 = sfma(na0y, im0, e[0][r]), u0 = sfma(a0.y, re0, e[2][r]), t1 = sfma(na1y, im1, e[1][r]), u1 = sfma(a1.y, re1, e[3][r]);
        const float nr0 = sfma(a0.x, re0, t0), ni0 = sfma(a0.x, im0, u0), nr1 = sfma(a1.x, re1, t1), ni1 = sfma(a1.x, im1, u1);
        re0 = nr0; im0 = ni0; re1 = nr1; im1 = ni1;
        e[0][r] = re0; e[2][r] = im0; e[1][r] = re1; e[3][r] = im1;
        if (r == 7) { cap[0] = re0; cap[1] = im0; cap[2] = re1; cap[3] = im1; }
    }
    st[0] = re0; st[1] = im0; st[2] = re1; st[3] = im1;
    if (FULLOUT) {
        const int n = lane & 31, hh = lane >> 5;
        { v2u xw[16];
#pragma unroll
          for (int r = 0; r < 16; ++r) xw[r] = (v2u){pk2h_raw(e[0][r], e[1][r]), pk2h_raw(e[2][r], e[3][r])};
          __builtin_amdgcn_sched_barrier(0);
          LAS unsigned char* xb = xs + (4 * hh) * XS_PITCH + n * 8;
#pragma unroll
          for (int r = 0; r < 16; ++r) *(LAS v2u*)(xb + (8 * (r >> 2) + (r & 3)) * XS_PITCH) = xw[r]; }
        LDS_WAIT(); asm volatile("" ::: "memory");
        f32x16 y;
#pragma unroll
        for (int r = 0; r < 16; ++r) y[r] = 0.f;
#pragma unroll
        for (int ks = 0; ks < 8; ++ks) { const bf16x8 xf = *(const LAS bf16x8*)(xs + m * XS_PITCH + 32 * ks + 16 * kh); y = __builtin_amdgcn_mfma_f32_32x32x16_bf16(Cf[ks], xf, y, 0, 0, 0); }
        LDS_WAIT(); asm volatile("" ::: "memory");
        if (tau < nvalid) {
            const int hh2 = lane >> 5;
#pragma unroll
            for (int half = 0; half < 2; ++half) {
                const int ch = 8 * half + 4 * hh2;
                const f32x4 u4 = unpk4(half ? I.u1 : I.u0);
                const f32x4 d4 = dsk[half];
                float o[4];
#pragma unroll
                for (int j = 0; j < 4; ++j) o[j] = gelu_tanh(y[4 * half + j] + d4[j] * u4[j]);
                *(v2u*)(C.YG + (size_t)tokrow * D + g * 16 + ch) = (v2u){pk2h(o[0], o[1]), pk2h(o[2], o[3])};
            }
        }
    }
}
__device__ __forceinline__ void s5_load_frags(const S5Ctx& C, int g, int lane, bf16x8 (&Bf)[4], bf16x8 (&Cf)[8], f32x2& a0, f32x2& a1, f32x4 (&dsk)[2]) {
    const int n = lane & 31, kh = lane >> 5;
#pragma unroll
    for (int nt = 0; nt < 4; ++nt) Bf[nt] = *(const bf16x8*)(C.Bop + ((size_t)g * 128 + 32 * nt + n) * 16 + 8 * kh);
#pragma unroll
    for (int ks = 0; ks < 8; ++ks) Cf[ks] = *(const bf16x8*)(C.Cop + ((size_t)g * 32 + n) * 128 + 16 * ks + 8 * kh);
    a0 = C.Lam[g * 64 + n]; a1 = C.Lam[g * 64 + n + 32];
    dsk[0] = *(const f32x4*)(C.dskip + g * 16 + 4 * kh); dsk[1] = *(const f32x4*)(C.dskip + g * 16 + 8 + 4 * kh);
}
template <int VAR = 0>
__device__ __forceinline__ void phase_s5(const S5Ctx& C, const float* const* in, float* out, LAS unsigned char* lds, int tid, int vcu, int G) {
    const int wave = __builtin_amdgcn_readfirstlane(tid >> 6), lane = tid & 63, n = lane & 31, hh = lane >> 5;
    LAS unsigned char* xs = lds + wave * (32 * XS_PITCH);
    LAS f32x4* ebuf = (LAS f32x4*)(lds + 8 * 32 * XS_PITCH);
    bf16x8 Bf[4], Cf[8]; f32x2 a0, a1; f32x4 dsk[2]; float st[4], cap[4];
    if (!(VAR & 1)) for (int u = vcu * NWAVES + wave; u < 64 * 64; u += G * NWAVES) {
        const int bp = u >> 6, g = u & 63, b = 2 * bp + hh;
        s5_load_frags(C, g, lane, Bf, Cf, a0, a1, dsk);
        const size_t sb = ((size_t)b * 64 + g) * 64 + n;
        st[0] = in[I_SRE][sb]; st[1] = in[I_SIM][sb]; st[2] = in[I_SRE][sb + 32]; st[3] = in[I_SIM][sb + 32];
        { const S5In I = s5_fetch<true>(C, g, TP + 16 * bp, TP + 16 * bp + 8, 8, lane); s5_chunk<true>(C, I, g, TP + 16 * bp, TP + 16 * bp + 8, 8, lane, Bf, Cf, a0, a1, dsk, st, cap, xs); }
        out[O_RES + sb] = cap[0]; out[O_IMS + sb] = cap[1]; out[O_RES + sb + 32] = cap[2]; out[O_IMS + sb + 32] = cap[3];
    }
    if (!(VAR & 2)) for (int u = vcu; u < 4 * 64; u += G) {
        int lane_ = lane; asm volatile("" : "+v"(lane_));
        const int lane = lane_, n = lane & 31, hh = lane >> 5;
        const int bp = u >> 6, g = u & 63, b = 2 * bp + hh;
        s5_load_frags(C, g, lane, Bf, Cf, a0, a1, dsk);
        const int tokA = (2 * bp) * 2048 + 256 * wave, tokB = tokA + 2048;
        st[0] = st[1] = st[2] = st[3] = 0.f;
#define S5_PASS(FO) do { S5In I0 = s5_fetch_p<FO>(C, g, tokA, tokB, lane), I1 = s5_fetch_p<FO>(C, g, tokA + 16, tokB + 16, lane), I2 = s5_fetch_p<FO>(C, g, tokA + 32, tokB + 32, lane), I3; \
          for (int c = 0; c < 16; c += 4) { const int c4 = c + 4 < 16 ? c + 4 : 15, c5 = c + 5 < 16 ? c + 5 : 15, c6 = c + 6 < 16 ? c + 6 : 15; \
              I3 = s5_fetch_p<FO>(C, g, tokA + 16 * (c + 3), tokB + 16 * (c + 3), lane); if (FO) s5_skip_from_au(I0, lane >> 5); s5_chunk<FO>(C, I0, g, tokA + 16 * c, tokB + 16 * c, 16, lane, Bf, Cf, a0, a1, dsk, st, cap, xs); \
              I0 = s5_fetch_p<FO>(C, g, tokA + 16 * c4, tokB + 16 * c4, lane); if (FO) s5_skip_from_au(I1, lane >> 5); s5_chunk<FO>(C, I1, g, tokA + 16 * (c + 1), tokB + 16 * (c + 1), 16, lane, Bf, Cf, a0, a1, dsk, st, cap, xs); \
              I1 = s5_fetch_p<FO>(C, g, tokA + 16 * c5, tokB + 16 * c5, lane); if (FO) s5_skip_from_au(I2, lane >> 5); s5_chunk<FO>(C, I2, g, tokA + 16 * (c + 2), tokB + 16 * (c + 2), 16, lane, Bf, Cf, a0, a1, dsk, st, cap, xs); \
              I2 = s5_fetch_p<FO>(C, g, tokA + 16 * c6, tokB + 16 * c6, lane); if (FO) s5_skip_from_au(I3, lane >> 5); s5_chunk<FO>(C, I3, g, tokA + 16 * (c + 3), tokB + 16 * (c + 3), 16, lane, Bf, Cf, a0, a1, dsk, st, cap, xs); } } while (0)
        S5_PASS(false);
        ebuf[wave * 64 + lane] = (f32x4){st[0], st[1], st[2], st[3]};
        f32x2 p0 = a0, p1 = a1;
#pragma unroll
        for (int i = 0; i < 8; ++i) { p0 = (f32x2){p0.x * p0.x - p0.y * p0.y, 2.f * p0.x * p0.y}; p1 = (f32x2){p1.x * p1.x - p1.y * p1.y, 2.f * p1.x * p1.y}; }
        __syncthreads();
        st[0] = st[1] = st[2] = st[3] = 0.f;
        for (int v = 0; v < wave; ++v) { const f32x4 ev = ebuf[v * 64 + lane];
            const float r0 = p0.x * st[0] - p0.y * st[1] + ev.x, i0 = p0.x * st[1] + p0.y * st[0] + ev.y, r1 = p1.x * st[2] - p1.y * st[3] + ev.z, i1 = p1.x * st[3] + p1.y * st[2] + ev.w;
            st[0] = r0; st[1] = i0; st[2] = r1; st[3] = i1; }
        S5_PASS(true);
#undef S5_PASS
        if (wave == 7) { const size_t sb = ((size_t)b * 64 + g) * 64 + n;
            out[O_REP + sb] = st[0]; out[O_IMP + sb] = st[1]; out[O_REP + sb + 32] = st[2]; out[O_IMP + sb + 32] = st[3]; }
        __syncthreads();
    }
}

constexpr int GOP_STRIDE = 11264;
constexpr int GOP_QE = 0, GOP_AE = 4096, GOP_KE = 6144, GOP_GAM = 10240;
constexpr int GVT_STRIDE = 8192;
constexpr int IMG_PITCH = 144;

__device__ __forceinline__ unsigned char* gop_ptr(unsigned char* gopA, unsigned char* gopB, int bh) { return bh < 24 ? gopA + (size_t)bh * (64 * GOP_STRIDE) : gopB + (size_t)(bh - 24) * (64 * GOP_STRIDE); }
__device__ __forceinline__ void phase_pre_gla(int gw, int NGW, int lane, LAS unsigned char* lds_wave, const bf16* P, const float* ebuf, unsigned char* gopA, unsigned char* gopB, unsigned char* gvt) {
    LAS unsigned char* imgQ = lds_wave; LAS unsigned char* imgK = lds_wave + 32 * IMG_PITCH;
    LAS unsigned char* stg = lds_wave + 64 * IMG_PITCH;
    LAS unsigned char* vst = lds_wave;
    LAS unsigned char* vti = lds_wave + 8192;
    LAS unsigned char* rke = lds_wave + 64 * IMG_PITCH;
    LAS unsigned char* rae = rke + 4096;
    for (int u = gw; u < 8 * 4 * 64; u += NGW) {
        const int b = u >> 8, h = (u >> 6) & 3, c = u & 63, tok0 = b * 2048 + 32 * c;
        unsigned char* op = gop_ptr(gopA, gopB, u >> 6) + (size_t)(u & 63) * GOP_STRIDE; unsigned char* vt = gvt + (size_t)u * GVT_STRIDE;
        v4u rq[4], rk[4], re[8], rv[8];
#pragma unroll
        for (int i = 0; i < 4; ++i) { const int p = lane + 64 * i, t = p >> 3, c8 = p & 7; const bf16* prow = P + (size_t)(tok0 + t) * NMIX + h * 64 + 8 * c8; rq[i] = *(const v4u*)(prow + GQ); rk[i] = *(const v4u*)(prow + GK); }
#pragma unroll
        for (int i = 0; i < 8; ++i) { const int p = lane + 64 * i, t = p >> 4, c4 = p & 15; re[i] = *(const v4u*)(ebuf + (size_t)(tok0 + t) * 256 + h * 64 + 4 * c4); }
#pragma unroll
        for (int i = 0; i < 8; ++i) { const int p = lane + 64 * i, t = p >> 4, c8 = p & 15; rv[i] = *(const v4u*)(P + (size_t)(tok0 + t) * NMIX + GV + h * 128 + 8 * c8); }
        __builtin_amdgcn_sched_barrier(0);
#pragma unroll
        for (int i = 0; i < 4; ++i) { const int p = lane + 64 * i, t = p >> 3, c8 = p & 7; *(LAS v4u*)(imgQ + t * IMG_PITCH + 16 * c8) = rq[i]; *(LAS v4u*)(imgK + t * IMG_PITCH + 16 * c8) = rk[i]; }
        float g = 1.0f; float kin[32];
#pragma unroll
        for (int tb = 0; tb < 2; ++tb) {
#pragma unroll
            for (int i = 0; i < 4; ++i) { const int p = lane + 64 * i, t = p >> 4, c4 = p & 15; *(LAS v4u*)(stg + t * 256 + 16 * c4) = re[4 * tb + i]; }
            LDS_WAIT(); asm volatile("" ::: "memory");
            float e16[16]; unsigned qr[16], kr[16];
#pragma unroll
            for (int i = 0; i < 16; ++i) { const int t = 16 * tb + i; e16[i] = *(const LAS float*)(stg + i * 256 + 4 * lane); qr[i] = (unsigned)*(const LAS bf16*)(imgQ + t * IMG_PITCH + 2 * lane); kr[i] = (unsigned)*(const LAS bf16*)(imgK + t * IMG_PITCH + 2 * lane); }
            LDS_WAIT(); asm volatile("" ::: "memory");
#pragma unroll
            for (int i = 0; i < 16; ++i) { const int t = 16 * tb + i; g *= e16[i]; const float qg = bflo(qr[i]) * 0.125f * g, ki = bflo(kr[i]) * frcp(g); kin[t] = ki;
                *(LAS bf16*)(imgQ + t * IMG_PITCH + 2 * lane) = (bf16)f2bf(qg); *(LAS bf16*)(imgK + t * IMG_PITCH + 2 * lane) = (bf16)f2bf(ki); }
        }
        { v4u o[4];
#pragma unroll
          for (int i = 0; i < 4; ++i) { o[i].x = pk2h_raw(kin[8 * i] * g, kin[8 * i + 1] * g); o[i].y = pk2h_raw(kin[8 * i + 2] * g, kin[8 * i + 3] * g); o[i].z = pk2h_raw(kin[8 * i + 4] * g, kin[8 * i + 5] * g); o[i].w = pk2h_raw(kin[8 * i + 6] * g, kin[8 * i + 7] * g);
              cvt_fence4(o[i].x, o[i].y, o[i].z, o[i].w);
              *(LAS v4u*)(rke + lane * 64 + 16 * i) = o[i]; }
          *(float*)(op + GOP_GAM + 4 * lane) = g; }
        LDS_WAIT(); asm volatile("" ::: "memory");
        { const int m = lane & 31, kh = lane >> 5; f32x16 acc;
#pragma unroll
          for (int r = 0; r < 16; ++r) acc[r] = 0.f;
#pragma unroll
          for (int ks = 0; ks < 4; ++ks) { const bf16x8 a = *(const LAS bf16x8*)(imgQ + m * IMG_PITCH + 32 * ks + 16 * kh), bb = *(const LAS bf16x8*)(imgK + m * IMG_PITCH + 32 * ks + 16 * kh);
              acc = __builtin_amdgcn_mfma_f32_32x32x16_bf16(a, bb, acc, 0, 0, 0); }
#pragma unroll
          for (int r8 = 0; r8 < 16; r8 += 8) { unsigned pa[8];
#pragma unroll
              for (int i = 0; i < 8; ++i) { const int r = r8 + i, t = 8 * (r >> 2) + 4 * kh + (r & 3); const float v = (m <= t) ? acc[r] : 0.f; const float nb = dpp_xor1(v); pa[i] = pk2h_raw(v, nb); }
              cvt_fence8(pa);
              if (!(lane & 1)) {
#pragma unroll
                  for (int i = 0; i < 8; ++i) { const int r = r8 + i, t = 8 * (r >> 2) + 4 * kh + (r & 3); *(LAS unsigned*)(rae + t * 64 + 2 * m) = pa[i]; } } }
          LDS_WAIT(); asm volatile("" ::: "memory");
#pragma unroll
          for (int i = 0; i < 4; ++i) { const int pc = lane + 64 * i, t = pc >> 3, cc = pc & 7; *(v4u*)(op + GOP_QE + 16 * pc) = *(const LAS v4u*)(imgQ + t * IMG_PITCH + 16 * cc); }
#pragma unroll
          for (int i = 0; i < 2; ++i) { const int pc = lane + 64 * i; *(v4u*)(op + GOP_AE + 16 * pc) = *(const LAS v4u*)(rae + 16 * pc); }
#pragma unroll
          for (int i = 0; i < 4; ++i) { const int pc = lane + 64 * i; *(v4u*)(op + GOP_KE + 16 * pc) = *(const LAS v4u*)(rke + 16 * pc); }
        }
        LDS_WAIT(); asm volatile("" ::: "memory");
#pragma unroll
        for (int i = 0; i < 8; ++i) { const int p = lane + 64 * i, t = p >> 4, c8 = p & 15; *(LAS v4u*)(vst + t * 256 + 16 * c8) = rv[i]; }
        LDS_WAIT(); asm volatile("" ::: "memory");
#pragma unroll
        for (int pass = 0; pass < 2; ++pass) { const int dv = 64 * pass + lane; unsigned vraw[32];
#pragma unroll
            for (int t = 0; t < 32; ++t) vraw[t] = (unsigned)*(const LAS bf16*)(vst + t * 256 + 2 * dv);
#pragma unroll
            for (int i = 0; i < 4; ++i) *(LAS v4u*)(vti + dv * 64 + 16 * i) = (v4u){vraw[8 * i] | (vraw[8 * i + 1] << 16), vraw[8 * i + 2] | (vraw[8 * i + 3] << 16), vraw[8 * i + 4] | (vraw[8 * i + 5] << 16), vraw[8 * i + 6] | (vraw[8 * i + 7] << 16)}; }
        LDS_WAIT(); asm volatile("" ::: "memory");
#pragma unroll
        for (int i = 0; i < 8; ++i) { const int pc = lane + 64 * i; *(v4u*)(vt + 16 * pc) = *(const LAS v4u*)(vti + 16 * pc); }
        LDS_WAIT(); asm volatile("" ::: "memory");
    }
}

struct SeqOpsG { v2u qe[8]; v4u ae[2]; v4u ke[4]; v4u vt[2]; f32x4 gam[8]; };
__device__ __forceinline__ void seqg_load(SeqOpsG& L, const unsigned char* op, const unsigned char* vt, int nt, int lane) {
    const int m = lane & 31, h = lane >> 5;
#pragma unroll
    for (int ks = 0; ks < 4; ++ks) { L.qe[2 * ks] = *(const v2u*)(op + GOP_QE + m * 128 + 2 * (16 * ks + 4 * h)); L.qe[2 * ks + 1] = *(const v2u*)(op + GOP_QE + m * 128 + 2 * (16 * ks + 8 + 4 * h)); }
#pragma unroll
    for (int ks = 0; ks < 2; ++ks) { L.ae[ks] = *(const v4u*)(op + GOP_AE + m * 64 + 2 * (16 * ks + 8 * h)); L.vt[ks] = *(const v4u*)(vt + (32 * nt + m) * 64 + 2 * (16 * ks + 8 * h)); }
#pragma unroll
    for (int mt = 0; mt < 2; ++mt)
#pragma unroll
        for (int ks = 0; ks < 2; ++ks) L.ke[2 * mt + ks] = *(const v4u*)(op + GOP_KE + (32 * mt + m) * 64 + 2 * (16 * ks + 8 * h));
#pragma unroll
    for (int mt = 0; mt < 2; ++mt)
#pragma unroll
        for (int q = 0; q < 4; ++q) L.gam[4 * mt + q] = *(const f32x4*)(op + GOP_GAM + 4 * (32 * mt + 8 * q + 4 * h));
}
__device__ __forceinline__ void phase_seq_gla(int unit0, int ustride, int lane, const unsigned char* gop, const unsigned char* gvt, bf16* og, float* out) {
    for (int u = unit0; u < 8 * 4 * 4; u += ustride) {
        const int bh = u >> 2, nt = u & 3, b = bh >> 2, h = bh & 3, m = lane & 31, hh = lane >> 5;
        f32x16 H0, H1;
#pragma unroll
        for (int r = 0; r < 16; ++r) { H0[r] = 0.f; H1[r] = 0.f; }
        bf16x8 HB[4];
#pragma unroll
        for (int i = 0; i < 4; ++i) HB[i] = (bf16x8){0, 0, 0, 0, 0, 0, 0, 0};
        SeqOpsG cur, nxt;
        seqg_load(cur, gop + (size_t)(bh * 64) * GOP_STRIDE, gvt + (size_t)(bh * 64) * GVT_STRIDE, nt, lane);
        for (int c = 0; c < 64; ++c) {
            const int cn = (c + 1 < 64) ? c + 1 : c;
            seqg_load(nxt, gop + (size_t)(bh * 64 + cn) * GOP_STRIDE, gvt + (size_t)(bh * 64 + cn) * GVT_STRIDE, nt, lane);
            f32x16 O;
#pragma unroll
            for (int r = 0; r < 16; ++r) O[r] = 0.f;
#pragma unroll
            for (int ks = 0; ks < 4; ++ks) { const v4u a = {cur.qe[2 * ks].x, cur.qe[2 * ks].y, cur.qe[2 * ks + 1].x, cur.qe[2 * ks + 1].y}; O = __builtin_amdgcn_mfma_f32_32x32x16_bf16(__builtin_bit_cast(bf16x8, a), HB[ks], O, 0, 0, 0); }
#pragma unroll
            for (int ks = 0; ks < 2; ++ks) O = __builtin_amdgcn_mfma_f32_32x32x16_bf16(__builtin_bit_cast(bf16x8, cur.ae[ks]), __builtin_bit_cast(bf16x8, cur.vt[ks]), O, 0, 0, 0);
            const int tokc = b * 2048 + 32 * c;
#pragma unroll
            for (int r = 0; r < 16; ++r) { const int t = 8 * (r >> 2) + 4 * hh + (r & 3); const float v = O[r], nb = dpp_xor1(v);
                if (!(lane & 1)) *(unsigned*)(og + (size_t)(tokc + t) * 512 + h * 128 + 32 * nt + m) = pk2h(v, nb); }
#pragma unroll
            for (int r = 0; r < 16; ++r) { H0[r] *= cur.gam[r >> 2][r & 3]; H1[r] *= cur.gam[4 + (r >> 2)][r & 3]; }
#pragma unroll
            for (int ks = 0; ks < 2; ++ks) { H0 = __builtin_amdgcn_mfma_f32_32x32x16_bf16(__builtin_bit_cast(bf16x8, cur.ke[ks]), __builtin_bit_cast(bf16x8, cur.vt[ks]), H0, 0, 0, 0);
                H1 = __builtin_amdgcn_mfma_f32_32x32x16_bf16(__builtin_bit_cast(bf16x8, cur.ke[2 + ks]), __builtin_bit_cast(bf16x8, cur.vt[ks]), H1, 0, 0, 0); }
#pragma unroll
            for (int s2 = 0; s2 < 2; ++s2) { v4u p0, p1;
                p0.x = pk2h(H0[8 * s2], H0[8 * s2 + 1]); p0.y = pk2h(H0[8 * s2 + 2], H0[8 * s2 + 3]); p0.z = pk2h(H0[8 * s2 + 4], H0[8 * s2 + 5]); p0.w = pk2h(H0[8 * s2 + 6], H0[8 * s2 + 7]);
                p1.x = pk2h(H1[8 * s2], H1[8 * s2 + 1]); p1.y = pk2h(H1[8 * s2 + 2], H1[8 * s2 + 3]); p1.z = pk2h(H1[8 * s2 + 4], H1[8 * s2 + 5]); p1.w = pk2h(H1[8 * s2 + 6], H1[8 * s2 + 7]);
                HB[s2] = __builtin_bit_cast(bf16x8, p0); HB[2 + s2] = __builtin_bit_cast(bf16x8, p1); }
            cur = nxt;
        }
        float* st = out + O_GLAP + (size_t)bh * 8192;
#pragma unroll
        for (int r = 0; r < 16; ++r) { const int d = 8 * (r >> 2) + 4 * hh + (r & 3); st[(size_t)d * 128 + 32 * nt + m] = H0[r]; st[(size_t)(32 + d) * 128 + 32 * nt + m] = H1[r]; }
    }
}

constexpr int ROP_QE = 0, ROP_AE = 4096, ROP_KE = 6144, ROP_G = 10240, ROP_STRIDE = 18432;
constexpr int RVT_STRIDE = 4096;
constexpr int JT_PITCH = 80;
constexpr int PR_KKG = 0, PR_RG = 4608, PR_KI = 9216, PR_BI = 13824, PR_KKGT = 18432, PR_BIT = 23552, PR_GAM = 28672, PR_BYTES = 28928;
constexpr int PR_WAVES = 4;
static_assert(PR_WAVES * PR_BYTES <= LDSCTL_OFF, "pre_rwkv LDS");
struct RopMap { unsigned char *a, *b, *c; };
__device__ __forceinline__ unsigned char* rop_ptr(const RopMap& M, int bh) { return bh < 45 ? M.a + (size_t)bh * (64 * ROP_STRIDE) : M.b + (size_t)(bh - 45) * (64 * ROP_STRIDE); }
__device__ __forceinline__ unsigned char* rvt_ptr(const RopMap& M, int bh) { return bh < 50 ? M.b + (size_t)19 * (64 * ROP_STRIDE) + (size_t)bh * (64 * RVT_STRIDE) : M.c + (size_t)(bh - 50) * (64 * RVT_STRIDE); }

__device__ __forceinline__ bf16x8 acc_frag(const f32x16& x, int s) {
    v4u p; p.x = pk2h_raw(x[8 * s], x[8 * s + 1]); p.y = pk2h_raw(x[8 * s + 2], x[8 * s + 3]); p.z = pk2h_raw(x[8 * s + 4], x[8 * s + 5]); p.w = pk2h_raw(x[8 * s + 6], x[8 * s + 7]);
    asm("s_nop 1" : "+v"(p.x), "+v"(p.y), "+v"(p.z), "+v"(p.w));
    return __builtin_bit_cast(bf16x8, p);
}
__device__ __forceinline__ bf16x8 ld_perm(const LAS unsigned char* row, int ks, int h) {
    const v2u lo = *(const LAS v2u*)(row + 2 * (16 * ks + 4 * h)), hi = *(const LAS v2u*)(row + 2 * (16 * ks + 8 + 4 * h)); const v4u p = {lo.x, lo.y, hi.x, hi.y}; return __builtin_bit_cast(bf16x8, p);
}
__device__ __forceinline__ f32x16 zero16() { f32x16 z;
#pragma unroll
    for (int r = 0; r < 16; ++r) z[r] = 0.f;
    return z; }
#define MFMA32(a, b, c) __builtin_amdgcn_mfma_f32_32x32x16_bf16((a), (b), (c), 0, 0, 0)

__device__ __forceinline__ void phase_pre_rwkv(int vcu, int G, int wave, int lane_in, LAS unsigned char* lds, const float* const* in, const bf16* P, const float* wdec, const bf16* abuf, const RopMap& M) {
    if (wave >= PR_WAVES) return;
    LAS unsigned char* L = lds + wave * PR_BYTES;
    for (int u = vcu * PR_WAVES + wave; u < 64 * 64; u += G * PR_WAVES) {
        unsigned z_ = 0u; asm volatile("" : "+v"(z_)); const int lane = (int)__builtin_amdgcn_mbcnt_hi(~0u, __builtin_amdgcn_mbcnt_lo(~0u, z_)); (void)lane_in;
        const int m = lane & 31, hh = lane >> 5;
        const int bh = u >> 6, c = u & 63, b = bh >> 3, h = bh & 7, tok0 = b * 2048 + 32 * c, col = h * 64 + lane;
        unsigned char* op = rop_ptr(M, bh) + (size_t)c * ROP_STRIDE; unsigned char* vt = rvt_ptr(M, bh) + (size_t)c * RVT_STRIDE;
        {
            const int jg = lane & 7, tg = lane >> 3, cb = h * 64 + 8 * jg;
            float cmur[8], cmuk[8], cmuv[8], ckk[8], cka[8];
            { const float* p5[5] = {in[I_MU] + cb, in[I_MU] + 512 + cb, in[I_MU] + 1024 + cb, in[I_KK] + cb, in[I_KA] + cb};
              const f32x4 a0 = *(const f32x4*)p5[0], a1 = *(const f32x4*)(p5[0] + 4), b0 = *(const f32x4*)p5[1], b1 = *(const f32x4*)(p5[1] + 4), c0 = *(const f32x4*)p5[2], c1 = *(const f32x4*)(p5[2] + 4),
                          d0 = *(const f32x4*)p5[3], d1 = *(const f32x4*)(p5[3] + 4), e0 = *(const f32x4*)p5[4], e1 = *(const f32x4*)(p5[4] + 4);
#pragma unroll
              for (int e = 0; e < 4; ++e) { cmur[e] = a0[e]; cmur[4 + e] = a1[e]; cmuk[e] = b0[e]; cmuk[4 + e] = b1[e]; cmuv[e] = c0[e]; cmuv[4 + e] = c1[e]; ckk[e] = d0[e]; ckk[4 + e] = d1[e]; cka[e] = e0[e]; cka[4 + e] = e1[e]; } }
            v4u Lr[5], Lk[5], Lv[5], La[4]; f32x4 Lw[4][2];
            const int tfirst = tok0 + 4 * tg;
#pragma unroll
            for (int i = 0; i < 5; ++i) { const int tok = tfirst + i - 1; const bool ok = (i > 0) || (c > 0) || (tg > 0);
                if (ok) { const bf16* q = P + (size_t)tok * NMIX + cb; Lr[i] = *(const v4u*)q; Lk[i] = *(const v4u*)(q + 512); Lv[i] = *(const v4u*)(q + 1024); }
                else { Lr[i] = Lk[i] = Lv[i] = (v4u){0u, 0u, 0u, 0u}; } }
#pragma unroll
            for (int i = 0; i < 4; ++i) { const int tok = tfirst + i; La[i] = *(const v4u*)(abuf + (size_t)tok * 512 + cb); Lw[i][0] = *(const f32x4*)(wdec + (size_t)tok * 512 + cb); Lw[i][1] = *(const f32x4*)(wdec + (size_t)tok * 512 + cb + 4); }
            float lw[4][8];
#pragma unroll
            for (int e = 0; e < 8; ++e) { float acc = 1.0f;
#pragma unroll
                for (int i = 0; i < 4; ++i) { acc *= Lw[i][e >> 2][e & 3]; lw[i][e] = acc; } }
            float Pin[8], Eex[8];
#pragma unroll
            for (int e = 0; e < 8; ++e) { float p = lw[3][e];
#pragma unroll
                for (int dd = 1; dd < 8; dd <<= 1) { const float o = __shfl_up(p, 8 * dd); p = (tg >= dd) ? p * o : p; }
                Pin[e] = p; const float ex = __shfl_up(p, 8); Eex[e] = (tg >= 1) ? ex : 1.0f; }
            if (tg == 7) { *(LAS f32x4*)(L + PR_GAM + 4 * (8 * jg)) = (f32x4){Pin[0], Pin[1], Pin[2], Pin[3]}; *(LAS f32x4*)(L + PR_GAM + 4 * (8 * jg + 4)) = (f32x4){Pin[4], Pin[5], Pin[6], Pin[7]}; }
            unsigned kkgt[8], bit[8], vtt[8];
#pragma unroll
            for (int i = 0; i < 4; ++i) {
                float r8[8], k8[8], v8[8], pr8[8], pk8[8], pv8[8], a8[8];
                { const v4u x = Lr[i + 1], y = Lk[i + 1], z = Lv[i + 1], xp = Lr[i], yp = Lk[i], zp = Lv[i], aa = La[i];
                  const unsigned xr[4] = {x.x, x.y, x.z, x.w}, yr[4] = {y.x, y.y, y.z, y.w}, zr4[4] = {z.x, z.y, z.z, z.w}, xq[4] = {xp.x, xp.y, xp.z, xp.w}, yq[4] = {yp.x, yp.y, yp.z, yp.w}, zq[4] = {zp.x, zp.y, zp.z, zp.w}, aq[4] = {aa.x, aa.y, aa.z, aa.w};
#pragma unroll
                  for (int e = 0; e < 4; ++e) { r8[2 * e] = bflo(xr[e]); r8[2 * e + 1] = bfhi(xr[e]); k8[2 * e] = bflo(yr[e]); k8[2 * e + 1] = bfhi(yr[e]); v8[2 * e] = bflo(zr4[e]); v8[2 * e + 1] = bfhi(zr4[e]);
                      pr8[2 * e] = bflo(xq[e]); pr8[2 * e + 1] = bfhi(xq[e]); pk8[2 * e] = bflo(yq[e]); pk8[2 * e + 1] = bfhi(yq[e]); pv8[2 * e] = bflo(zq[e]); pv8[2 * e + 1] = bfhi(zq[e]); a8[2 * e] = bflo(aq[e]); a8[2 * e + 1] = bfhi(aq[e]); } }
                float zr[8], zk[8], zv[8], kkr[8]; float ss = 0.f;
#pragma unroll
                for (int e = 0; e < 8; ++e) { zr[e] = r8[e] + (pr8[e] - r8[e]) * cmur[e]; zk[e] = k8[e] + (pk8[e] - k8[e]) * cmuk[e]; zv[e] = v8[e] + (pv8[e] - v8[e]) * cmuv[e]; kkr[e] = zk[e] * ckk[e]; ss += kkr[e] * kkr[e]; }
                ss = ar8(ss); const float inv = rsqrtf(fmaxf(ss, 1e-24f));
                float okkg[8], org[8], oki[8], obi[8];
#pragma unroll
                for (int e = 0; e < 8; ++e) { const float kk = kkr[e] * inv, kmod = zk[e] * (1.0f + (a8[e] - 1.0f) * cka[e]), bb = kk * a8[e];
                    const float gp = Eex[e] * ((i == 0) ? 1.0f : lw[(i == 0) ? 0 : i - 1][e]), gt = Eex[e] * lw[i][e], ig = frcp(gt);
                    okkg[e] = kk * gp; org[e] = zr[e] * gt; oki[e] = kmod * ig; obi[e] = bb * ig; }
                const int t = 4 * tg + i;
                v4u w0, w1, w2, w3;
                w0.x = pk2h_raw(okkg[0], okkg[1]); w0.y = pk2h_raw(okkg[2], okkg[3]); w0.z = pk2h_raw(okkg[4], okkg[5]); w0.w = pk2h_raw(okkg[6], okkg[7]);
                w1.x = pk2h_raw(org[0], org[1]); w1.y = pk2h_raw(org[2], org[3]); w1.z = pk2h_raw(org[4], org[5]); w1.w = pk2h_raw(org[6], org[7]);
                w2.x = pk2h_raw(oki[0], oki[1]); w2.y = pk2h_raw(oki[2], oki[3]); w2.z = pk2h_raw(oki[4], oki[5]); w2.w = pk2h_raw(oki[6], oki[7]);
                w3.x = pk2h_raw(obi[0], obi[1]); w3.y = pk2h_raw(obi[2], obi[3]); w3.z = pk2h_raw(obi[4], obi[5]); w3.w = pk2h_raw(obi[6], obi[7]);
                unsigned pw0[8], pw1[8], pw2[8];
                if (i & 1) {
#pragma unroll
                    for (int e = 0; e < 8; ++e) { pw0[e] = pk2h_raw(__builtin_bit_cast(float, kkgt[e]), okkg[e]); pw1[e] = pk2h_raw(__builtin_bit_cast(float, bit[e]), obi[e]); pw2[e] = pk2h_raw(__builtin_bit_cast(float, vtt[e]), zv[e]); }
                } else {
#pragma unroll
// ... 144 lines not shown
}
__device__ __forceinline__ int gs_piece_off(int p) {
    if (p < 256) return GS_QE + (p >> 3) * 144 + (p & 7) * 16;
    if (p < 384) { const int q = p - 256; return GS_AE + (q >> 2) * 80 + (q & 3) * 16; }
    if (p < 640) { const int q = p - 384; return GS_KE + (q >> 2) * 80 + (q & 3) * 16; }
    if (p < 656) return GS_GAM + (p - 640) * 16;
    const int q = p - 656; return GS_VT + (q >> 2) * 80 + (q & 3) * 16;
}
template <bool IS_GLA> struct SeqCfg;
template <> struct SeqCfg<false> { static constexpr int NC = 2, NL = 6, NPIECE = 1408, SLOT = RS_SLOT, PPL = 4; };
template <> struct SeqCfg<true>  { static constexpr int NC = 4, NL = 4, NPIECE = 1168, SLOT = GS_SLOT, PPL = 5; };

__device__ __forceinline__ bf16x8 lds_frag(const LAS unsigned char* row, int ks, int h) { return *(const LAS bf16x8*)(row + 32 * ks + 16 * h); }

template <bool IS_GLA, int VAR = 0  >
__device__ __forceinline__ void phase_seq_ring(int head, int wave, int lane, LAS unsigned char* lds, const unsigned char* op0, int op_stride, const unsigned char* vt0, int vt_stride, bf16* yout, float* stout) {
    typedef SeqCfg<IS_GLA> Cfg;
    constexpr int PPL = Cfg::PPL, NLT = Cfg::NL * 64, NREC = IS_GLA ? 656 : 1152;
    if (wave >= Cfg::NC) {
        const int lt = (wave - Cfg::NC) * 64 + lane;
        const unsigned char* src[PPL]; unsigned sst[PPL]; int dst[PPL];
#pragma unroll
        for (int i = 0; i < PPL; ++i) { int p = lt + i * NLT; p = p < Cfg::NPIECE ? p : Cfg::NPIECE - 1; const bool isop = p < NREC;
            src[i] = isop ? op0 + 16 * p : vt0 + 16 * (p - NREC); sst[i] = isop ? (unsigned)op_stride : (unsigned)vt_stride; dst[i] = IS_GLA ? gs_piece_off(p) : rs_piece_off(p); }
        v4u R0[PPL], R1[PPL], R2[PPL], R3[PPL];
#define SEQ_ISSUE(RS, j) do { const int jj_ = (j) < 63 ? (j) : 63; _Pragma("unroll") for (int i = 0; i < PPL; ++i) { if (VAR & 1) RS[i] = (v4u){(unsigned)jj_, 0u, 0u, 0u}; else RS[i] = *(const v4u*)(src[i] + (size_t)jj_ * sst[i]); } } while (0)
#define SEQ_WRITE(RS, s) do { _Pragma("unroll") for (int i = 0; i < PPL; ++i) *(LAS v4u*)(lds + (s) * Cfg::SLOT + dst[i]) = RS[i]; } while (0)
        SEQ_ISSUE(R0, 0); SEQ_ISSUE(R1, 1); SEQ_ISSUE(R2, 2); SEQ_ISSUE(R3, 3);
        SEQ_WRITE(R0, 0); SEQ_ISSUE(R0, 4); SEQ_WRITE(R1, 1); SEQ_ISSUE(R1, 5);
        LDS_BARRIER();
        for (int c4 = 0; c4 < 64; c4 += 4) {
            SEQ_WRITE(R2, 2); SEQ_ISSUE(R2, c4 + 6); LDS_BARRIER();
            SEQ_WRITE(R3, 3); SEQ_ISSUE(R3, c4 + 7); LDS_BARRIER();
            SEQ_WRITE(R0, 0); SEQ_ISSUE(R0, c4 + 8); LDS_BARRIER();
            SEQ_WRITE(R1, 1); SEQ_ISSUE(R1, c4 + 9); LDS_BARRIER();
        }
#undef SEQ_ISSUE
#undef SEQ_WRITE
    } else {
        const int m = lane & 31, hh = lane >> 5, nt = wave;
        const int b = IS_GLA ? (head >> 2) : (head >> 3), h = IS_GLA ? (head & 3) : (head & 7);
        f32x16 H0 = zero16(), H1 = zero16();
        bf16x8 HB[4];
#pragma unroll
        for (int i = 0; i < 4; ++i) HB[i] = (bf16x8){0, 0, 0, 0, 0, 0, 0, 0};
        LDS_BARRIER();
        f32x16 Oprev = zero16();
#define SEQ_STORE_O(OV, cc) do { bf16* yb_ = yout + (size_t)(b * 2048 + 32 * (cc) + 4 * hh + (lane & 1)) * 512 + (IS_GLA ? h * 128 : h * 64) + 32 * nt + (m & ~1); \
            _Pragma("unroll") for (int q = 0; q < 8; ++q) { const float e0 = OV[2 * q], e1 = OV[2 * q + 1]; const bool odd = lane & 1; const float snd = odd ? e0 : e1, rcv = dpp_xor1(snd); \
                *(unsigned*)(yb_ + (size_t)(8 * (q >> 1) + 2 * (q & 1)) * 512) = odd ? pk2h(rcv, e1) : pk2h(e0, rcv); } } while (0)
        for (int c4 = 0; c4 < 64; c4 += 4) {
#pragma unroll
            for (int ci = 0; ci < 4; ++ci) {
                const int c = c4 + ci;
                if (VAR & 2) { LDS_BARRIER(); continue; }
                const LAS unsigned char* S = lds + ci * Cfg::SLOT;
                const LAS unsigned char* qrow = S + RS_QE + m * 144; const LAS unsigned char* arow = S + RS_AE + m * 80;
                const LAS unsigned char* vrow = S + (IS_GLA ? GS_VT : RS_VT) + (32 * nt + m) * 80;
                const LAS unsigned char* k0row = S + RS_KE + m * 80; const LAS unsigned char* k1row = S + RS_KE + (32 + m) * 80;
                const LAS unsigned char* g0row = S + RS_G + m * 144; const LAS unsigned char* g1row = S + RS_G + (32 + m) * 144;
                bf16x8 fq[4], fg0[4], fg1[4];
                f32x4 gm0[4], gm1[4];
#pragma unroll
                for (int ks = 0; ks < 4; ++ks) fq[ks] = ld_perm(qrow, ks, hh);
                if (!IS_GLA) {
#pragma unroll
                    for (int ks = 0; ks < 4; ++ks) { fg0[ks] = ld_perm(g0row, ks, hh); fg1[ks] = ld_perm(g1row, ks, hh); }
                } else {
#pragma unroll
                    for (int q = 0; q < 4; ++q) { gm0[q] = *(const LAS f32x4*)(S + GS_GAM + 4 * (8 * q + 4 * hh)); gm1[q] = *(const LAS f32x4*)(S + GS_GAM + 4 * (32 + 8 * q + 4 * hh)); }
                }
                const bf16x8 fv0 = lds_frag(vrow, 0, hh), fv1 = lds_frag(vrow, 1, hh), fa0 = lds_frag(arow, 0, hh), fa1 = lds_frag(arow, 1, hh);
                const bf16x8 fk00 = lds_frag(k0row, 0, hh), fk01 = lds_frag(k0row, 1, hh), fk10 = lds_frag(k1row, 0, hh), fk11 = lds_frag(k1row, 1, hh);
                __builtin_amdgcn_sched_barrier(0);
                const int cprev = c > 0 ? c - 1 : 0;
                bf16* ybp = yout + (size_t)(b * 2048 + 32 * cprev + 4 * hh + (lane & 1)) * 512 + (IS_GLA ? h * 128 : h * 64) + 32 * nt + (m & ~1);
#define SEQ_PIECE2(qa, qb_) do { const bool odd_ = lane & 1; const float a0_ = Oprev[2 * (qa)], a1_ = Oprev[2 * (qa) + 1], b0_ = Oprev[2 * (qb_)], b1_ = Oprev[2 * (qb_) + 1]; \
                    const float ra_ = dpp_xor1(odd_ ? a0_ : a1_), rb_ = dpp_xor1(odd_ ? b0_ : b1_); \
                    unsigned pa_ = odd_ ? pk2h_raw(ra_, a1_) : pk2h_raw(a0_, ra_), pb_ = odd_ ? pk2h_raw(rb_, b1_) : pk2h_raw(b0_, rb_); if (FENCE_RING) cvt_fence2(pa_, pb_); \
                    *(unsigned*)(ybp + (size_t)(8 * ((qa) >> 1) + 2 * ((qa) & 1)) * 512) = pa_; *(unsigned*)(ybp + (size_t)(8 * ((qb_) >> 1) + 2 * ((qb_) & 1)) * 512) = pb_; } while (0)
                f32x16 O = zero16(), N0, N1;
                if (IS_GLA) {
                    N0 = H0; N1 = H1;
                    O = MFMA32(fq[0], HB[0], O); O = MFMA32(fq[1], HB[1], O);
#pragma unroll
                    for (int q = 0; q < 4; ++q) {
#pragma unroll
                        for (int e = 0; e < 4; ++e) { N0[4 * q + e] *= gm0[q][e]; N1[4 * q + e] *= gm1[q][e]; } }
                    __builtin_amdgcn_sched_barrier(0);
                    O = MFMA32(fq[2], HB[2], O); N0 = MFMA32(fk00, fv0, N0); SEQ_PIECE2(0, 1); __builtin_amdgcn_sched_barrier(0);
                    O = MFMA32(fq[3], HB[3], O); N1 = MFMA32(fk10, fv0, N1); SEQ_PIECE2(2, 3); __builtin_amdgcn_sched_barrier(0);
                    O = MFMA32(fa0, fv0, O); N0 = MFMA32(fk01, fv1, N0); SEQ_PIECE2(4, 5); __builtin_amdgcn_sched_barrier(0);
                    O = MFMA32(fa1, fv1, O); N1 = MFMA32(fk11, fv1, N1); SEQ_PIECE2(6, 7); __builtin_amdgcn_sched_barrier(0);
                } else {
                    N0 = zero16(); N1 = zero16();
                    O = MFMA32(fq[0], HB[0], O); N0 = MFMA32(fg0[0], HB[0], N0); N1 = MFMA32(fg1[0], HB[0], N1); __builtin_amdgcn_sched_barrier(0);
                    O = MFMA32(fq[1], HB[1], O); N0 = MFMA32(fg0[1], HB[1], N0); N1 = MFMA32(fg1[1], HB[1], N1); SEQ_PIECE2(0, 1); __builtin_amdgcn_sched_barrier(0);
                    O = MFMA32(fq[2], HB[2], O); N0 = MFMA32(fg0[2], HB[2], N0); N1 = MFMA32(fg1[2], HB[2], N1); __builtin_amdgcn_sched_barrier(0);
                    O = MFMA32(fq[3], HB[3], O); N0 = MFMA32(fg0[3], HB[3], N0); N1 = MFMA32(fg1[3], HB[3], N1); SEQ_PIECE2(2, 3); __builtin_amdgcn_sched_barrier(0);
                    O = MFMA32(fa0, fv0, O); N0 = MFMA32(fk00, fv0, N0); N1 = MFMA32(fk10, fv0, N1); SEQ_PIECE2(4, 5); __builtin_amdgcn_sched_barrier(0);
                    O = MFMA32(fa1, fv1, O); N0 = MFMA32(fk01, fv1, N0); N1 = MFMA32(fk11, fv1, N1); SEQ_PIECE2(6, 7); __builtin_amdgcn_sched_barrier(0);
                }
#undef SEQ_PIECE2
                H0 = N0; H1 = N1;
                HB[0] = acc_frag(H0, 0); HB[1] = acc_frag(H0, 1); HB[2] = acc_frag(H1, 0); HB[3] = acc_frag(H1, 1);
                Oprev = O;
                LDS_BARRIER();
            }
        }
        if (!(VAR & 2)) SEQ_STORE_O(Oprev, 63);
#undef SEQ_STORE_O
        if (IS_GLA) { float* st = stout + (size_t)head * 8192 + (size_t)(4 * hh) * 128 + 32 * nt + m;
#pragma unroll
            for (int r = 0; r < 16; ++r) { const int dc = 8 * (r >> 2) + (r & 3); st[(size_t)dc * 128] = H0[r]; st[(size_t)(32 + dc) * 128] = H1[r]; }
        } else { float* st = stout + (size_t)head * 4096 + (size_t)(32 * nt + m) * 64 + 4 * hh;
#pragma unroll
            for (int q = 0; q < 4; ++q) { *(f32x4*)(st + 8 * q) = (f32x4){H0[4 * q], H0[4 * q + 1], H0[4 * q + 2], H0[4 * q + 3]}; *(f32x4*)(st + 32 + 8 * q) = (f32x4){H1[4 * q], H1[4 * q + 1], H1[4 * q + 2], H1[4 * q + 3]}; }
        }
    }
    __syncthreads();
}

struct Args { const float* in[N_IN]; float* out; unsigned char* ws; int ph_lo, ph_hi, use_bar, pad; };
#ifndef MK_N_LAUNCHES
#define MK_N_LAUNCHES 1
#endif

__global__ void __launch_bounds__(NWAVES * 64, 2) mega_fwd(Args args) {
    extern __shared__ __attribute__((aligned(16))) unsigned char lds_raw[];
    LAS unsigned char* lds = (LAS unsigned char*)lds_raw;
    volatile LAS unsigned* MISC = (volatile LAS unsigned*)(lds + MISC_OFF);
    const int tid = threadIdx.x, lane = tid & 63, wave = __builtin_amdgcn_readfirstlane(tid >> 6);
    const int G = gridDim.x, bx = blockIdx.x, vcu = (G % 8 == 0) ? (bx % 8) * (G / 8) + bx / 8 : bx;
    const int gw = vcu * NWAVES + wave, NGW = G * NWAVES;
    const float* const* in = args.in; float* out = args.out; unsigned char* ws = args.ws;
    for (int u = tid; u < (LDS_BYTES - LDSCTL_OFF) / 4; u += NWAVES * 64) ((LAS unsigned*)(lds + LDSCTL_OFF))[u] = 0u;
    __syncthreads();
    unsigned* ctl = (unsigned*)(ws + WS_CTL);
    XcdBarrier bar; bar.bar = ctl + CW_BAR; bar.x = 0; bar.st = nullptr; bar.wave = wave;
    if (args.use_bar) bar = xcd_barrier_post(ctl + CW_BAR, MISC + 8, wave);
    const int lo = args.ph_lo, hi = args.ph_hi;
#ifndef PROBE_MASK
#define PROBE_MASK 0
#endif
#ifndef PROBE_SUB
#define PROBE_SUB 0
#endif
#define REPS(k) (1 + ((PROBE_MASK >> (k)) & 1))
#define IN_PH(k) (lo <= (k) && (k) < hi)
#define PH_BEGIN(k) if (IN_PH(k)) { int lane = (int)__builtin_amdgcn_mbcnt_hi(~0u, __builtin_amdgcn_mbcnt_lo(~0u, 0u)); int tid = wave * 64 + lane;   _Pragma("unroll 1") for (int rep_ = 0; rep_ < REPS(k); ++rep_) { if (rep_ > 0) xcd_barrier(bar);
#define PH_END }}
#define SEAM(k) do { if (IN_PH(k) && IN_PH((k) + 1)) xcd_barrier(bar); } while (0)
    unsigned char* slotw = ws + WS_SLOTW;
    bf16* w2t = (bf16*)(out + O_REP);
    float* RM = (float*)(ws + WS_RM); bf16* RMB = (bf16*)(ws + WS_RM); bf16* RH = (bf16*)(ws + WS_RH);
    bf16* P = (bf16*)(ws + WS_R2); bf16* gbuf = (bf16*)(ws + WS_R2 + 119 * MiB); bf16* HID = (bf16*)(ws + WS_R2); bf16* UB = (bf16*)(ws + WS_R2);
    bf16* yr = (bf16*)RM; bf16* og = (bf16*)out;
    unsigned char* gopA = ws + WS_RM + 17 * MiB; unsigned char* gopB = ws + WS_RM + 50 * MiB; unsigned char* gvt = ws + WS_RM + 34 * MiB;
    float* wdec = out; bf16* abuf = (bf16*)((unsigned char*)out + 34 * MiB); float* ebuf = (float*)((unsigned char*)out + 51 * MiB);
    bf16* xresb = (bf16*)(ws + WS_RM + 34 * MiB);
    LAS float* scr = (LAS float*)(lds + wave * 16384);

    PH_BEGIN(0) {
        transpose_matrix(in[I_WMIXIN], 1024, NMIX_REAL, NMIX, (bf16*)(slotw + SW_W1T), 0, scr, gw, NGW, lane);
        transpose_matrix(in[I_WMIXOUT], 1024, 1024, 1024, w2t, 0, scr, gw, NGW, lane);
        transpose_matrix(in[I_W2], 64, 512, 512, (bf16*)(slotw + SW_LW2), 0, scr, gw, NGW, lane);
        transpose_matrix(in[I_A2], 64, 512, 512, (bf16*)(slotw + SW_LA2), 0, scr, gw, NGW, lane);
        transpose_matrix(in[I_G2], 128, 512, 512, (bf16*)(slotw + SW_LG2), 0, scr, gw, NGW, lane);
        { bf16* wa2T = (bf16*)(slotw + SW_LWA2); for (int i = bx * (NWAVES * 64) + tid; i < 256 * 16; i += G * NWAVES * 64) { const int n = i >> 4, k = i & 15; wa2T[i] = (bf16)f2bf(in[I_WA2][k * 256 + n]); } }
        rowfix_rows<false, 0, 0, true, 0>(vcu, wave, lane, in[I_XP], in[I_XS], nullptr, nullptr, nullptr, nullptr, nullptr, in[I_NMPRE], RH);
    }
    PH_END
    SEAM(0);
    PH_BEGIN(1) { pg8::Gemm g{RH, (const bf16*)(slotw + SW_W1T), TT, NMIX, 1024}; pg8::StaticOrder S; S.init(TT, NMIX, G, bx, 1024);
        pg8::EpiBf16<0> E{P, NMIX}; pg8::gemm_phase<pg8::EpiBf16<0>, pg8::StaticOrder, true, true>(lds, g, S, E, tid); }
    PH_END
    SEAM(1);
    PH_BEGIN(2) phase_prep<0, 0, NWAVES, 0, TP / 32>(gw, NGW, lane, in, P, (const bf16*)(slotw + SW_LW2), (const bf16*)(slotw + SW_LA2), (const bf16*)(slotw + SW_LG2), (const bf16*)(slotw + SW_LWA2), wdec, abuf, gbuf, ebuf);
    PH_END
    SEAM(2);
#define FFN_WEIGHTS(layer, wb, gw_, NGW_) do { \
        transpose_matrix(in[I_WUP] + (size_t)(layer) * 1024 * 4096, 1024, 4096, 4096, (bf16*)((wb) + SW_UP), 0, scr, gw_, NGW_, lane); \
        transpose_matrix(in[I_WDN] + (size_t)(layer) * 4096 * 1024, 4096, 1024, 1024, (bf16*)((wb) + SW_DN), 0, scr, gw_, NGW_, lane); } while (0)
    RopMap rmap; rmap.a = ws + WS_RM + 17 * MiB; rmap.b = (unsigned char*)RH; rmap.c = slotw + SW_W1T;
    PH_BEGIN(3) {
        if (wave < 4) phase_pre_rwkv(vcu, G, wave, 0, lds, in, P, wdec, abuf, rmap);
        else { phase_prep<0, 1, 4>(vcu * 4 + (wave - 4), G * 4, 0, in, P, (const bf16*)(slotw + SW_LW2), (const bf16*)(slotw + SW_LA2), (const bf16*)(slotw + SW_LG2), (const bf16*)(slotw + SW_LWA2), wdec, abuf, gbuf, ebuf);
            phase_prep<0, 0, 4, TP / 32, TS / 32>(vcu * 4 + (wave - 4), G * 4, 0, in, P, (const bf16*)(slotw + SW_LW2), (const bf16*)(slotw + SW_LA2), (const bf16*)(slotw + SW_LG2), (const bf16*)(slotw + SW_LWA2), wdec, abuf, gbuf, ebuf); } }
    PH_END
    SEAM(3);
    PH_BEGIN(4) {
        const bool do_ring = !(rep_ > 0 && PROBE_SUB == 2), do_scan = !(rep_ > 0 && PROBE_SUB == 1);
        if (bx < 64) { if (do_ring) phase_seq_ring<false>(bx, wave, lane, lds, rop_ptr(rmap, bx), ROP_STRIDE, rvt_ptr(rmap, bx), RVT_STRIDE, yr, out + O_WKVP); }
        else if (do_scan) { ScanCtx C; C.in = in; C.out = out; C.P = P; C.wdec = wdec; C.abuf = abuf; C.ebuf = ebuf; C.yr = yr; C.og = og; C.sb = bx - 64; C.nsb = G - 64; phase_scan<0>(C, lds, tid); }
    }
    PH_END
    SEAM(4);
    PH_BEGIN(5) phase_pre_gla(gw, NGW, lane, lds + wave * 16384, P, ebuf, gopA, gopB, gvt);
    PH_END
    SEAM(5);
    PH_BEGIN(6) { const bool do_ring = !(rep_ > 0 && PROBE_SUB == 2), do_post = !(rep_ > 0 && PROBE_SUB == 1);
        if (bx < 32) { if (do_ring) phase_seq_ring<true>(bx, wave, lane, lds, gop_ptr(gopA, gopB, bx), GOP_STRIDE, gvt + (size_t)bx * 64 * GVT_STRIDE, GVT_STRIDE, og, out + O_GLAP); }
        else if (do_post) { phase_post<true, false>((bx - 32) * NWAVES + wave, (G - 32) * NWAVES, lane, in, out, P, yr, og, abuf, gbuf, RH);
            if (rep_ == 0) FFN_WEIGHTS(0, slotw, (bx - 32) * NWAVES + wave, (G - 32) * NWAVES); } }
    PH_END
    SEAM(6);
    PH_BEGIN(7) phase_post<false, true>(gw, NGW, lane, in, out, P, yr, og, abuf, gbuf, RH);
    PH_END
    SEAM(7);
    PH_BEGIN(8) { pg8::Gemm g{RH, w2t, TT, 1024, 1024}; pg8::SplitOrder S; S.init(TP, TS, 1024, G, bx, 1024, 4);
        pg8::EpiF32 E{RMB, 1024, (float*)(ws + WS_R2), TP, TS}; pg8::gemm_phase<pg8::EpiF32, pg8::SplitOrder, true, true>(lds, g, S, E, tid); }
    PH_END
    SEAM(8);
#define FFN_UP(wb) do { pg8::Gemm g{RH, (const bf16*)((wb) + SW_UP), TT, 4096, 1024}; pg8::StaticOrder S; S.init(TT, 4096, G, bx, 1024); \
        pg8::EpiBf16<3> E{HID, 4096}; pg8::gemm_phase<pg8::EpiBf16<3>, pg8::StaticOrder, true, true>(lds, g, S, E, tid); } while (0)
#define FFN_DOWN(wb) do { pg8::Gemm g{HID, (const bf16*)((wb) + SW_DN), TT, 1024, 4096}; pg8::SplitOrder S; S.init(TP, TS, 1024, G, bx, 4096, 8); \
        pg8::EpiF32 E{RMB, 1024, (float*)RH, TP, TS}; pg8::gemm_phase<pg8::EpiF32, pg8::SplitOrder, true, true>(lds, g, S, E, tid); } while (0)
    unsigned char* lateW = (unsigned char*)out; unsigned char* s5w = lateW + 16 * MiB;
    PH_BEGIN(9) { rowfix_rows<true, 0, 1, true, 4>(vcu, wave, lane, in[I_XP], in[I_XS], xresb, RMB, (const float*)(ws + WS_R2), in[I_NMPOST], nullptr, in[I_NFPRE], RH); }
    PH_END
    SEAM(9);
    PH_BEGIN(10) { FFN_UP(slotw);
        const int nlast = (TT / 256) * 16 - 4 * G;
        if (G == 256 && bx >= nlast) { const int gw2 = (bx - nlast) * NWAVES + wave, NGW2 = (G - nlast) * NWAVES;
            FFN_WEIGHTS(1, lateW, gw2, NGW2);
            transpose_matrix(in[I_S5WIN], 1024, 1024, 1024, (bf16*)(s5w + SW_S5IN), 0, scr, gw2, NGW2, lane);
            transpose_matrix(in[I_S5WOUT], 1024, 2048, 2048, (bf16*)(s5w + SW_S5OUT), 1, scr, gw2, NGW2, lane);
            s5_tables((bx - nlast) * (NWAVES * 64) + tid, (G - nlast) * NWAVES * 64, in, (f32x2*)(s5w + SW_LAM), (bf16*)(s5w + SW_BOP), (bf16*)(s5w + SW_COP)); } }
    PH_END
    SEAM(10);
    PH_BEGIN(11) FFN_DOWN(slotw);
    PH_END
    SEAM(11);
    PH_BEGIN(12) {
        rowfix_rows<true, 1, 1, true, 8>(vcu, wave, lane, nullptr, nullptr, xresb, RMB, (const float*)RH, in[I_NFPOST], nullptr, in[I_NMPRE] + 1024, RH);
    }
    PH_END
    SEAM(12);
    PH_BEGIN(13) { pg8::Gemm g{RH, (const bf16*)(s5w + SW_S5IN), TT, 1024, 1024}; pg8::SplitOrder S; S.init(TP, TS, 1024, G, bx, 1024, 4);
        pg8::EpiBf16S E{UB, 1024, (float*)(ws + WS_R2 + 40 * MiB), TP, TS}; pg8::gemm_phase<pg8::EpiBf16S, pg8::SplitOrder, true, true>(lds, g, S, E, tid); }
    PH_END
    SEAM(13);
    PH_BEGIN(14) { S5Ctx C; C.U = UB; C.YG = RH; C.Bop = (const bf16*)(s5w + SW_BOP); C.Cop = (const bf16*)(s5w + SW_COP); C.Lam = (const f32x2*)(s5w + SW_LAM); C.dskip = in[I_S5D]; C.Us = (const float*)(ws + WS_R2 + 40 * MiB);
        phase_s5<0>(C, in, out, lds, tid, vcu, G); }
    PH_END
    SEAM(14);
    PH_BEGIN(15) { pg8::Gemm g{RH, (const bf16*)(s5w + SW_S5OUT), TT, 2048, 1024}; pg8::StaticOrder S; S.init(TT, 2048, G, bx, 1024);
        pg8::EpiGlu E{RMB, 1024}; pg8::gemm_phase<pg8::EpiGlu, pg8::StaticOrder, true, true>(lds, g, S, E, tid); }
    PH_END
    SEAM(15);
    PH_BEGIN(16) { rowfix_rows<true, 1, 1, true, 0>(vcu, wave, lane, nullptr, nullptr, xresb, RMB, nullptr, in[I_NMPOST] + 1024, nullptr, in[I_NFPRE] + 1024, RH); }
    PH_END
    SEAM(16);
    PH_BEGIN(17) FFN_UP(lateW);
    PH_END
    SEAM(17);
    PH_BEGIN(18) FFN_DOWN(lateW);
    PH_END
    SEAM(18);
    PH_BEGIN(19) rowfix_rows<true, 1, 2, false, 8>(vcu, wave, lane, nullptr, nullptr, xresb, RMB, (const float*)RH, in[I_NFPOST] + 1024, out + O_Y, nullptr, nullptr);
    PH_END
#ifdef PROBE_EXTRA
    if (args.use_bar) { xcd_barrier(bar); int lane = (int)__builtin_amdgcn_mbcnt_hi(~0u, __builtin_amdgcn_mbcnt_lo(~0u, 0u)); int tid = wave * 64 + lane;
#if PROBE_EXTRA == 1
        FFN_UP(slotw);
#elif PROBE_EXTRA == 2
        FFN_DOWN(slotw);
#elif PROBE_EXTRA == 3
        { pg8::Gemm g{RH, (const bf16*)(slotw), TT, NMIX, 1024}; pg8::StaticOrder S; S.init(TT, NMIX, G, bx, 1024); pg8::EpiBf16<0> E{P, NMIX}; pg8::gemm_phase<pg8::EpiBf16<0>, pg8::StaticOrder, true, true>(lds, g, S, E, tid); }
#elif PROBE_EXTRA >= 10 && PROBE_EXTRA < 20
        { ScanCtx C; C.in = in; C.out = (float*)(ws + WS_R2); C.P = P; C.wdec = (float*)(ws + WS_RM); C.abuf = (bf16*)(ws + WS_RH); C.ebuf = (float*)(ws + WS_RM); C.yr = (bf16*)(ws + WS_RH); C.og = (bf16*)(ws + WS_RH); C.sb = bx; C.nsb = G; phase_scan<PROBE_EXTRA - 10>(C, lds, tid); }
#elif PROBE_EXTRA >= 40 && PROBE_EXTRA < 44
        phase_prep<PROBE_EXTRA - 40>(gw, NGW, lane, in, P, (const bf16*)(slotw + SW_LW2), (const bf16*)(slotw + SW_LA2), (const bf16*)(slotw + SW_LG2), (const bf16*)(slotw + SW_LWA2), (float*)(ws + WS_RM), (bf16*)(ws + WS_RM + 36 * MiB), (bf16*)(ws + WS_RH), (float*)(ws + WS_R2 + 100 * MiB));
#elif PROBE_EXTRA == 5
        for (int i_ = 0; i_ < 20; ++i_) xcd_barrier(bar);
#elif PROBE_EXTRA == 6
        phase_post<true, true>(gw, NGW, lane, in, (float*)(ws + WS_R2), P, yr, og, abuf, gbuf, RH);
#elif PROBE_EXTRA == 7
        rowfix_rows<true, 1, 1, true, 0>(vcu, wave, lane, nullptr, nullptr, (bf16*)(ws + WS_R2), RMB, nullptr, in[I_NMPOST], nullptr, in[I_NFPRE], RH);
#elif PROBE_EXTRA == 8
        FFN_WEIGHTS(1, slotw, gw, NGW);
#elif PROBE_EXTRA == 20
        if (bx < 32) phase_seq_ring<true>(bx, wave, lane, lds, gop_ptr(gopA, gopB, bx), GOP_STRIDE, gvt + (size_t)bx * 64 * GVT_STRIDE, GVT_STRIDE, (bf16*)(ws + WS_R2), (float*)(ws + WS_R2 + 64 * MiB));
#elif PROBE_EXTRA == 23 || PROBE_EXTRA == 24
        if (bx < 64) phase_seq_ring<false, PROBE_EXTRA - 22>(bx, wave, lane, lds, rop_ptr(rmap, bx), ROP_STRIDE, rvt_ptr(rmap, bx), RVT_STRIDE, (bf16*)(ws + WS_R2), (float*)(ws + WS_R2 + 64 * MiB));
#elif PROBE_EXTRA == 21
        if (bx < 64) phase_seq_ring<false>(bx, wave, lane, lds, rop_ptr(rmap, bx), ROP_STRIDE, rvt_ptr(rmap, bx), RVT_STRIDE, (bf16*)(ws + WS_R2), (float*)(ws + WS_R2 + 64 * MiB));
#elif PROBE_EXTRA == 30 || PROBE_EXTRA == 31
        { S5Ctx C; C.U = UB; C.YG = (bf16*)(ws + WS_R2 + 64 * MiB); C.Bop = (const bf16*)(s5w + SW_BOP); C.Cop = (const bf16*)(s5w + SW_COP); C.Lam = (const f32x2*)(s5w + SW_LAM); C.dskip = in[I_S5D]; C.Us = (const float*)(ws + WS_R2 + 40 * MiB);
          phase_s5<PROBE_EXTRA == 30 ? 2 : 1>(C, in, (float*)(ws + WS_R2 + 100 * MiB) - O_REP, lds, tid, vcu, G); }
#elif PROBE_EXTRA == 32
        { RopMap dm; dm.a = ws + WS_R2; dm.b = ws + WS_R2 + 60 * MiB; dm.c = ws + WS_R2 + 100 * MiB; phase_pre_rwkv(vcu, G, wave, lane, lds, in, P, (const float*)(ws + WS_RM), (const bf16*)(ws + WS_RM), dm); }
#elif PROBE_EXTRA == 22
        if (bx >= 64) { ScanCtx C; C.in = in; C.out = (float*)(ws + WS_R2); C.P = P; C.wdec = (float*)(ws + WS_RM); C.abuf = (bf16*)(ws + WS_RH); C.ebuf = (float*)(ws + WS_RM); C.yr = (bf16*)(ws + WS_RH); C.og = (bf16*)(ws + WS_RH); C.sb = bx - 64; C.nsb = G - 64; phase_scan<0>(C, lds, tid); }
#elif PROBE_EXTRA == 4
        { pg8::Gemm g{RH, (const bf16*)(slotw), TT, 1024, 1024}; pg8::StaticOrder S; S.init(TT, 1024, G, bx, 1024); pg8::EpiF32 E{RMB, 1024, nullptr, 0, 0}; pg8::gemm_phase<pg8::EpiF32, pg8::StaticOrder, true, true>(lds, g, S, E, tid); }
#endif
    }
#endif
}

extern "C" void kernel_launch(void* const* d_in, const int* in_sizes, int n_in, void* d_out, int out_size, void* d_ws, size_t ws_size, hipStream_t stream) {
    static int grid = 0;
    if (grid == 0) {
        if (n_in != N_IN || out_size != (int)O_END || ws_size < WS_END) { fprintf(stderr, "kernel_launch: unexpected problem shape (n_in %d, out %d, ws %zu); nothing launched\n", n_in, out_size, ws_size); grid = -1; return; }
        int dev = 0, cus = 0, per_cu = 0;
        if (hipGetDevice(&dev) != hipSuccess || hipDeviceGetAttribute(&cus, hipDeviceAttributeMultiprocessorCount, dev) != hipSuccess) { grid = -1; return; }
        if (hipFuncSetAttribute((const void*)mega_fwd, hipFuncAttributeMaxDynamicSharedMemorySize, LDS_BYTES) != hipSuccess) { fprintf(stderr, "kernel_launch: hipFuncSetAttribute failed\n"); grid = -1; return; }
        if (hipOccupancyMaxActiveBlocksPerMultiprocessor(&per_cu, (const void*)mega_fwd, NWAVES * 64, LDS_BYTES) != hipSuccess || per_cu < 1) { fprintf(stderr, "kernel_launch: occupancy query reports %d blocks per CU\n", per_cu); per_cu = 0; }
        (void)hipGetLastError();
        if (cus < 256 || per_cu < 1) { fprintf(stderr, "kernel_launch: needs 256 CUs with one resident workgroup each (cus %d, per_cu %d); nothing launched\n", cus, per_cu); grid = -1; return; }
        grid = 256;
    }
    if (grid < 0) return;
    if (hipMemsetAsync((char*)d_ws + WS_CTL, 0, CTL_ZERO_BYTES, stream) != hipSuccess) return;
    Args a{};
    for (int i = 0; i < N_IN; ++i) a.in[i] = (const float*)d_in[i];
    a.out = (float*)d_out; a.ws = (unsigned char*)d_ws;
#if MK_N_LAUNCHES == 1
    a.ph_lo = 0; a.ph_hi = N_PHASES; a.use_bar = 1;
    { void* kargs[] = {&a}; hipError_t e = hipLaunchCooperativeKernel((const void*)mega_fwd, dim3(grid), dim3(NWAVES * 64), kargs, LDS_BYTES, stream);
      if (e != hipSuccess) fprintf(stderr, "kernel_launch: cooperative launch failed: %s\n", hipGetErrorString(e)); }
#else
    for (int li = 0; li < N_PHASES; ++li) { a.ph_lo = li; a.ph_hi = li + 1; a.use_bar = 0;
        hipLaunchKernelGGL(mega_fwd, dim3(grid), dim3(NWAVES * 64), LDS_BYTES, stream, a); }
#endif
}
```

Measured before the change: 1.322 ms.

## Recast S5 chunk scan as precomputed-operator MFMA passes and restructure GLA op staging

```diff
diff --git a/kernel.hip b/kernel.hip
--- a/kernel.hip
+++ b/kernel.hip
@@ -9,7 +9,7 @@
 typedef short bf16x8 __attribute__((ext_vector_type(8)));
 typedef float f32x4 __attribute__((ext_vector_type(4)));
 typedef unsigned u32x4 __attribute__((ext_vector_type(4)));
-constexpr int BM = 256, BK = 64, HALF = 128, HTB = HALF * BK * 2  , STAGE_BYTES = 8 * HTB, NXCD = 8, WGM = 8;
+constexpr int BM = 256, BK = 64, HALF = 128, HTB = HALF * BK * 2  , STAGE_BYTES = 8 * HTB, NXCD = 8, WGM = 4;
 
 __host__ __device__ __forceinline__ int lds_byte(int r, int c) { const int st = (r >> 4) * 2 + (c >> 5), rr = r & 15, cc = c & 31, ob = rr * 64 + cc * 2; return st * 1024 + (ob ^ (((ob >> 9) & 1) << 5)); }
 __host__ __device__ __forceinline__ void stage_rc(int b, int& R, int& C) { const int st = b / 1024, sb = b % 1024, swz = sb ^ (((sb >> 9) & 1) << 5); R = (st >> 1) * 16 + swz / 64; C = (st & 1) * 32 + (swz % 64) / 2; }
@@ -286,7 +286,7 @@
 static_assert(WS_END <= 256 * MiB, "ws map");
 constexpr size_t SW_W1T = 0, SW_W2T = 7 * MiB, SW_LW2 = 9 * MiB, SW_LA2 = 9 * MiB + 64 * KiB, SW_LG2 = 9 * MiB + 128 * KiB, SW_LWA2 = 9 * MiB + 256 * KiB;
 constexpr size_t SW_UP = 0, SW_DN = 8 * MiB;
-constexpr size_t SW_S5IN = 0, SW_S5OUT = 2 * MiB, SW_BOP = 6 * MiB, SW_COP = 6 * MiB + 256 * KiB, SW_LAM = 6 * MiB + 768 * KiB;
+constexpr size_t SW_S5IN = 0, SW_S5OUT = 2 * MiB, SW_BOP = 6 * MiB, SW_COP = 6 * MiB + 256 * KiB, SW_LAM = 6 * MiB + 768 * KiB, SW_WOP = 8 * MiB  , SW_GOP = 12 * MiB  , SW_MOP = 16 * MiB  , SW_BF32 = 24 * MiB  ;
 constexpr int CW_BAR = 4096;
 constexpr int RING_BYTES = 131072, LDSCTL_OFF = RING_BYTES, MISC_OFF = LDSCTL_OFF + 320, LDS_BYTES = 147456;
 constexpr int N_PHASES = 20;
@@ -498,7 +498,7 @@
     asm volatile("s_waitcnt vmcnt(0)" ::: "memory");
     __syncthreads();
     for (int i = wave; i < 64; i += 2 * NWAVES) { const int ia = i, ib = i + NWAVES;
-        const int rowA = 2048 * ((ia >> 1) & 7) + 2 * (4 * vcu + (ia >> 4)) + (ia & 1), rowB = 2048 * ((ib >> 1) & 7) + 2 * (4 * vcu + (ib >> 4)) + (ib & 1);
+        const int rowA = NSLAB == 8 ? 2048 * ((ia >> 1) & 7) + 2 * (4 * vcu + (ia >> 4)) + (ia & 1) : 64 * vcu + ia, rowB = NSLAB == 8 ? 2048 * ((ib >> 1) & 7) + 2 * (4 * vcu + (ib >> 4)) + (ib & 1) : 64 * vcu + ib;
         RowRaw RA, RB; rowfix_load<HAS_M, XIN>(RA, rowA, lane, xp, xs, xb, m); rowfix_load<HAS_M, XIN>(RB, rowB, lane, xp, xs, xb, m);
         __builtin_amdgcn_sched_barrier(0);
         rowfix_finish<HAS_M, XIN, XOUT, WRITE_H, 0>(RA, rowA, lane, xb, slabs, gp, xout, gq, h);
@@ -889,6 +889,48 @@
     for (int i = 0; i < 3; ++i) { const double s2 = 2.0 * sn * cs, c2 = cs * cs - sn * sn; sn = s2; cs = c2; }
     s = sn; c = cs;
 }
+__device__ __forceinline__ void s5_disc(float lr, float li, float dt, f32x2& Lb, f32x2& f) {
+    const float x = lr * dt, y = li * dt, em1 = expm1f(x), mag = em1 + 1.0f, sh = __sinf(0.5f * y), cm1 = -2.0f * sh * sh, sn = __sinf(y), cs = cm1 + 1.0f;
+    Lb = (f32x2){mag * cs, mag * sn};
+    const float ar = em1 * cs + cm1, ai = mag * sn, den = __builtin_amdgcn_rcpf(lr * lr + li * li);
+    f = (f32x2){(ar * lr + ai * li) * den, (ai * lr - ar * li) * den};
+}
+__device__ __forceinline__ void s5_wop(int gtid, int gthreads, const float* const* in, bf16* Wop) {
+    for (int i3 = gtid; i3 < 64 * 64 * 16; i3 += gthreads) {
+        const int p = i3 & 63, tau = (i3 >> 6) & 15, g = i3 >> 10, idx = g * 64 + p; const float kpow = (float)(15 - tau), dt = __expf(in[I_LOGDT][g]);
+        f32x2 Lb, ff; s5_disc(in[I_LAMRE][idx], in[I_LAMIM][idx], dt, Lb, ff);
+        const float magk = __expf(in[I_LAMRE][idx] * dt * kpow), angk = in[I_LAMIM][idx] * dt * kpow, pr = magk * __cosf(angk), pi = magk * __sinf(angk);
+        const float gr = pr * ff.x - pi * ff.y, gi = pr * ff.y + pi * ff.x;
+        const f32x4* bre = (const f32x4*)(in[I_BRE] + (size_t)idx * 16); const f32x4* bim = (const f32x4*)(in[I_BIM] + (size_t)idx * 16);
+        unsigned wr_[8], wi_[8];
+#pragma unroll
+        for (int c4 = 0; c4 < 4; ++c4) { const f32x4 br = bre[c4], bi = bim[c4];
+            wr_[2 * c4] = f2bf(gr * br.x - gi * bi.x) | (f2bf(gr * br.y - gi * bi.y) << 16); wr_[2 * c4 + 1] = f2bf(gr * br.z - gi * bi.z) | (f2bf(gr * br.w - gi * bi.w) << 16);
+            wi_[2 * c4] = f2bf(gr * bi.x + gi * br.x) | (f2bf(gr * bi.y + gi * br.y) << 16); wi_[2 * c4 + 1] = f2bf(gr * bi.z + gi * br.z) | (f2bf(gr * bi.w + gi * br.w) << 16); }
+        v4u* wre = (v4u*)(Wop + (((size_t)g * 16 + tau) * 128 + p) * 16); v4u* wim = wre + 64 * 2;
+        wre[0] = (v4u){wr_[0], wr_[1], wr_[2], wr_[3]}; wre[1] = (v4u){wr_[4], wr_[5], wr_[6], wr_[7]};
+        wim[0] = (v4u){wi_[0], wi_[1], wi_[2], wi_[3]}; wim[1] = (v4u){wi_[4], wi_[5], wi_[6], wi_[7]};
+    }
+}
+__device__ __forceinline__ void s5_gop(int gtid, int gthreads, const float* const* in, bf16* Gop) {
+    for (int i4 = gtid; i4 < 64 * 16 * 8 * 16; i4 += gthreads) {
+        const int ch = i4 & 15, ks = (i4 >> 4) & 7, tau = (i4 >> 7) & 15, g = i4 >> 11; const float k2 = (float)(tau + 1) * __expf(in[I_LOGDT][g]);
+        unsigned w[8]; f32x4 crv[2], civ[2], lrv[2], liv[2];
+#pragma unroll
+        for (int q = 0; q < 2; ++q) { crv[q] = *(const f32x4*)(in[I_CRE] + ((size_t)g * 16 + ch) * 64 + 4 * ks + 32 * q); civ[q] = *(const f32x4*)(in[I_CIM] + ((size_t)g * 16 + ch) * 64 + 4 * ks + 32 * q);
+            lrv[q] = *(const f32x4*)(in[I_LAMRE] + g * 64 + 4 * ks + 32 * q); liv[q] = *(const f32x4*)(in[I_LAMIM] + g * 64 + 4 * ks + 32 * q); }
+#pragma unroll
+        for (int nn = 0; nn < 4; ++nn) { float v4[4];
+#pragma unroll
+            for (int q = 0; q < 2; ++q) {
+                const float mg = __expf(lrv[q][nn] * k2), ang = liv[q][nn] * k2, Lr = mg * __cosf(ang), Li = mg * __sinf(ang);
+                const float cr = crv[q][nn], ci = civ[q][nn];
+                v4[q] = cr * Lr - ci * Li; v4[2 + q] = -(cr * Li + ci * Lr); }
+            w[2 * nn] = f2bf(v4[0]) | (f2bf(v4[1]) << 16); w[2 * nn + 1] = f2bf(v4[2]) | (f2bf(v4[3]) << 16); }
+        v4u* dst = (v4u*)(Gop + (((size_t)g * 8 + ks) * 256 + tau * 16 + ch) * 16);
+        dst[0] = (v4u){w[0], w[1], w[2], w[3]}; dst[1] = (v4u){w[4], w[5], w[6], w[7]};
+    }
+}
 __device__ __forceinline__ void s5_tables(int gtid, int gthreads, const float* const* in, f32x2* Lam, bf16* Bop, bf16* Cop) {
     for (int idx = gtid; idx < 64 * 64; idx += gthreads) {
         const int g = idx >> 6, p = idx & 63;
@@ -907,10 +949,37 @@
             Cop[((size_t)g * 32 + 16 + ch) * 128 + 4 * n + q] = 0; Cop[((size_t)g * 32 + 16 + ch) * 128 + 4 * n + 2 + q] = 0; }
     }
 }
+__device__ __forceinline__ void s5_mop(int gtid, int gthreads, const float* const* in, bf16* Mop) {
+    for (int t8 = gtid; t8 < 64 * 16 * 16 * 8; t8 += gthreads) {
+        const int it = t8 >> 3, pl = t8 & 7, g = it >> 8, ch = (it >> 4) & 15, cp = it & 15;
+        float k[16];
+#pragma unroll
+        for (int d = 0; d < 16; ++d) k[d] = 0.f;
+        f32x4 crv[2], civ[2]; f32x2 bbv[8], lmv[8]; const float dtg = __expf(in[I_LOGDT][g]);
+#pragma unroll
+        for (int h2 = 0; h2 < 2; ++h2) { crv[h2] = *(const f32x4*)(in[I_CRE] + ((size_t)g * 16 + ch) * 64 + 8 * pl + 4 * h2); civ[h2] = *(const f32x4*)(in[I_CIM] + ((size_t)g * 16 + ch) * 64 + 8 * pl + 4 * h2); }
+#pragma unroll
+        for (int pi = 0; pi < 8; ++pi) { const int idx = g * 64 + 8 * pl + pi; f32x2 ff; s5_disc(in[I_LAMRE][idx], in[I_LAMIM][idx], dtg, lmv[pi], ff);
+            const float br = in[I_BRE][(size_t)idx * 16 + cp], bi = in[I_BIM][(size_t)idx * 16 + cp]; bbv[pi] = (f32x2){ff.x * br - ff.y * bi, ff.x * bi + ff.y * br}; }
+#pragma unroll
+        for (int pi = 0; pi < 8; ++pi) {
+            const float cr = crv[pi >> 2][pi & 3], ci = civ[pi >> 2][pi & 3];
+            const f32x2 bb = bbv[pi], lam = lmv[pi];
+            float wr = cr * bb.x - ci * bb.y, wi = cr * bb.y + ci * bb.x;
+#pragma unroll
+            for (int d = 0; d < 16; ++d) { k[d] += wr; const float nr = wr * lam.x - wi * lam.y, ni = wr * lam.y + wi * lam.x; wr = nr; wi = ni; }
+        }
+#pragma unroll
+        for (int d = 0; d < 16; ++d) k[d] = ar8(k[d]);
+        if (ch == cp) k[0] += in[I_S5D][g * 16 + ch];
+#pragma unroll
+        for (int d = 0; d < 16; ++d) if ((d >> 1) == pl) Mop[(((size_t)g * 16 + d) * 16 + ch) * 16 + cp] = (bf16)f2bf(k[d]);
+    }
+}
 __device__ __forceinline__ float sfma(float a, float b, float c) { float d; asm("v_fma_f32 %0, %1, %2, %3" : "=v"(d) : "v"(a), "v"(b), "v"(c)); return d; }
 __device__ __forceinline__ float gelu_tanh(float x) { return x * __builtin_amdgcn_rcpf(1.0f + __expf(-1.5957691216057308f * (x + 0.044715f * x * x * x))); }
 constexpr int XS_PITCH = 272;
-struct S5Ctx { const bf16* U; bf16* YG; const bf16* Bop; const bf16* Cop; const f32x2* Lam; const float* dskip; const float* Us; };
+struct S5Ctx { const bf16* U; bf16* YG; const bf16* Bop; const bf16* Cop; const f32x2* Lam; const float* dskip; const float* Us; const bf16* Wop; const bf16* Gop; const bf16* Mop; };
 struct S5In { v4u au; v2u u0, u1; };
 template <bool FULLOUT>
 __device__ __forceinline__ S5In s5_fetch(const S5Ctx& C, int g, int tokA, int tokB, int nvalid, int lane) {
@@ -947,7 +1016,7 @@
     const unsigned r0 = (unsigned)__shfl_xor((int)s0, 32), r1 = (unsigned)__shfl_xor((int)s1, 32);
     I.u0 = kh ? (v2u){r0, r1} : (v2u){I.au.x, I.au.y}; I.u1 = kh ? (v2u){I.au.z, I.au.w} : (v2u){r0, r1};
 }
-template <bool FULLOUT>
+template <bool FULLOUT, int PV = 0  >
 __device__ __forceinline__ void s5_chunk(const S5Ctx& C, const S5In& I, int g, int tokA, int tokB, int nvalid, int lane, const bf16x8 (&Bf)[4], const bf16x8 (&Cf)[8],
                                          f32x2 a0, f32x2 a1, const f32x4 (&dsk)[2], float (&st)[4], float (&cap)[4], LAS unsigned char* xs) {
     const int m = lane & 31, kh = lane >> 5, tau = 4 * (m >> 3) + (m & 3), bsel = (m >> 2) & 1;
@@ -998,7 +1067,8 @@
                 float o[4];
 #pragma unroll
                 for (int j = 0; j < 4; ++j) o[j] = gelu_tanh(y[4 * half + j] + d4[j] * u4[j]);
-                *(v2u*)(C.YG + (size_t)tokrow * D + g * 16 + ch) = (v2u){pk2h(o[0], o[1]), pk2h(o[2], o[3])};
+                const v2u ow = (v2u){pk2h(o[0], o[1]), pk2h(o[2], o[3])};
+                if (!(PV & 4) || ow.x == 0x12345u) *(v2u*)(C.YG + (size_t)tokrow * D + g * 16 + ch) = ow;
             }
         }
     }
@@ -1011,6 +1081,105 @@
     for (int ks = 0; ks < 8; ++ks) Cf[ks] = *(const bf16x8*)(C.Cop + ((size_t)g * 32 + n) * 128 + 16 * ks + 8 * kh);
     a0 = C.Lam[g * 64 + n]; a1 = C.Lam[g * 64 + n + 32];
     dsk[0] = *(const f32x4*)(C.dskip + g * 16 + 4 * kh); dsk[1] = *(const f32x4*)(C.dskip + g * 16 + 8 + 4 * kh);
+}
+__device__ __forceinline__ void s5_pass_a(const S5Ctx& C, int g, int tokA, int tokB, int lane, const LAS unsigned char* wl, f32x2 a0, f32x2 a1, float (&st)[4], f32x16 (&z)[4], v4u (&A)[16]) {
+    const int m = lane & 31, kh = lane >> 5, cc = 4 * (m >> 3) + (m & 3), bsel = (m >> 2) & 1;
+    const bf16* up = C.U + (size_t)((bsel ? tokB : tokA) + 16 * cc) * D + g * 16 + 8 * kh;
+#pragma unroll
+    for (int tau = 0; tau < 16; ++tau) A[tau] = *(const v4u*)(up + (size_t)tau * D);
+#pragma unroll
+    for (int nt = 0; nt < 4; ++nt) {
+#pragma unroll
+        for (int r = 0; r < 16; ++r) z[nt][r] = 0.f; }
+    const LAS unsigned char* wf = wl + m * 32 + 16 * kh;
+#pragma unroll
+    for (int tau = 0; tau < 16; ++tau) {
+        bf16x8 w[4];
+#pragma unroll
+        for (int nt = 0; nt < 4; ++nt) w[nt] = *(const LAS bf16x8*)(wf + (tau * 128 + 32 * nt) * 32);
+#pragma unroll
+        for (int nt = 0; nt < 4; ++nt) z[nt] = __builtin_amdgcn_mfma_f32_32x32x16_bf16(__builtin_bit_cast(bf16x8, A[tau]), w[nt], z[nt], 0, 0, 0);
+    }
+    f32x2 p0 = a0, p1 = a1;
+#pragma unroll
+    for (int i = 0; i < 4; ++i) { p0 = (f32x2){p0.x * p0.x - p0.y * p0.y, 2.f * p0.x * p0.y}; p1 = (f32x2){p1.x * p1.x - p1.y * p1.y, 2.f * p1.x * p1.y}; }
+    asm volatile("s_nop 15\n\ts_nop 15\n\ts_nop 15" : "+v"(z[0]), "+v"(z[1]), "+v"(z[2]), "+v"(z[3]));
+    float re0 = 0.f, im0 = 0.f, re1 = 0.f, im1 = 0.f; const float np0y = -p0.y, np1y = -p1.y;
+#pragma unroll
+    for (int r = 0; r < 16; ++r) {
+        const float t0 = sfma(np0y, im0, z[0][r]), u0 = sfma(p0.y, re0, z[2][r]), t1 = sfma(np1y, im1, z[1][r]), u1 = sfma(p1.y, re1, z[3][r]);
+        const float nr0 = sfma(p0.x, re0, t0), ni0 = sfma(p0.x, im0, u0), nr1 = sfma(p1.x, re1, t1), ni1 = sfma(p1.x, im1, u1);
+        re0 = nr0; im0 = ni0; re1 = nr1; im1 = ni1;
+    }
+    st[0] = re0; st[1] = im0; st[2] = re1; st[3] = im1;
+}
+template <int PV>
+__device__ __forceinline__ void s5_pass_b(const S5Ctx& C, int g, int tokA, int tokB, int lane, int tid, LAS unsigned char* lds, LAS unsigned char* xs, f32x2 a0, f32x2 a1, const f32x16 (&z)[4], const v4u (&A)[16], float (&st)[4]) {
+    const int m = lane & 31, n = m, hh = lane >> 5, kh = hh;
+    f32x2 p0 = a0, p1 = a1;
+#pragma unroll
+    for (int i = 0; i < 4; ++i) { p0 = (f32x2){p0.x * p0.x - p0.y * p0.y, 2.f * p0.x * p0.y}; p1 = (f32x2){p1.x * p1.x - p1.y * p1.y, 2.f * p1.x * p1.y}; }
+    float re0 = st[0], im0 = st[1], re1 = st[2], im1 = st[3]; const float np0y = -p0.y, np1y = -p1.y;
+    v2u xw[16];
+#pragma unroll
+    for (int c = 0; c < 16; ++c) {
+        xw[c] = (v2u){pk2h_raw(re0, re1), pk2h_raw(im0, im1)};
+        const float t0 = np0y * im0 + z[0][c], u0 = p0.y * re0 + z[2][c], t1 = np1y * im1 + z[1][c], u1 = p1.y * re1 + z[3][c];
+        const float nr0 = p0.x * re0 + t0, ni0 = p0.x * im0 + u0, nr1 = p1.x * re1 + t1, ni1 = p1.x * im1 + u1;
+        re0 = nr0; im0 = ni0; re1 = nr1; im1 = ni1;
+    }
+    st[0] = re0; st[1] = im0; st[2] = re1; st[3] = im1;
+    __builtin_amdgcn_sched_barrier(0);
+    { LAS unsigned char* xb = xs + (4 * hh) * XS_PITCH + n * 8;
+#pragma unroll
+      for (int c = 0; c < 16; ++c) *(LAS v2u*)(xb + (8 * (c >> 2) + (c & 3)) * XS_PITCH) = xw[c]; }
+    LDS_WAIT(); asm volatile("" ::: "memory");
+    bf16x8 Ax[8];
+#pragma unroll
+    for (int ks = 0; ks < 8; ++ks) Ax[ks] = *(const LAS bf16x8*)(xs + m * XS_PITCH + 32 * ks + 16 * kh);
+    LDS_WAIT(); asm volatile("" ::: "memory");
+    const int cc = 4 * (m >> 3) + (m & 3), bsel = (m >> 2) & 1;
+    bf16* yrow8 = C.YG + (size_t)((bsel ? tokB : tokA) + 16 * cc) * D + g * 16 + 8 * hh;
+    const unsigned char* gsrc = (const unsigned char*)(C.Gop + (size_t)g * 8 * 256 * 16);
+    const unsigned char* msrc = (const unsigned char*)(C.Mop + (size_t)g * 16 * 16 * 16);
+    LAS unsigned char* tb = lds + 80 * 1024;
+    const unsigned char* sbase[3]; int sf[3], sd0[3];
+#pragma unroll
+    for (int i = 0; i < 3; ++i) { const int pc = tid + 512 * i, f = pc >> 6, off = pc & 63; sf[i] = f; sd0[i] = (off >> 5) - (f - 8);
+        sbase[i] = (f < 8) ? gsrc + (size_t)f * 8192 + 16 * off : msrc + (ptrdiff_t)sd0[i] * 512 + ((off >> 1) & 15) * 32 + 16 * (off & 1); }
+#define S5_SLICE_LOAD(R, jj) do { _Pragma("unroll") for (int i = 0; i < 3; ++i) { \
+        if (sf[i] < 10 + 2 * (jj)) R[i] = (sf[i] < 8 || 2 * (jj) + sd0[i] >= 0) ? *(const v4u*)(sbase[i] + 1024 * (jj)) : (v4u){0u, 0u, 0u, 0u}; } } while (0)
+#define S5_SLICE_STORE(R, jj) do { _Pragma("unroll") for (int i = 0; i < 3; ++i) { const int pc = tid + 512 * i; if ((pc >> 6) < 10 + 2 * (jj)) *(LAS v4u*)(tb + ((jj) & 1) * 24576 + 16 * pc) = R[i]; } } while (0)
+    { v4u R0[3]; S5_SLICE_LOAD(R0, 0); S5_SLICE_STORE(R0, 0); }
+    LDS_WAIT(); __builtin_amdgcn_s_barrier(); asm volatile("" ::: "memory");
+#pragma unroll
+    for (int j = 0; j < 8; ++j) {
+        v4u R[3];
+        if (j + 1 < 8) S5_SLICE_LOAD(R, j + 1);
+        const LAS unsigned char* sl = tb + (j & 1) * 24576 + m * 32 + 16 * kh;
+        f32x16 acc;
+#pragma unroll
+        for (int r = 0; r < 16; ++r) acc[r] = 0.f;
+#pragma unroll
+        for (int ks = 0; ks < 8; ++ks) acc = __builtin_amdgcn_mfma_f32_32x32x16_bf16(*(const LAS bf16x8*)(sl + ks * 1024), Ax[ks], acc, 0, 0, 0);
+#pragma unroll
+        for (int sg = 0; sg < 2 * j + 2; ++sg) acc = __builtin_amdgcn_mfma_f32_32x32x16_bf16(*(const LAS bf16x8*)(sl + (8 + sg) * 1024), __builtin_bit_cast(bf16x8, A[sg]), acc, 0, 0, 0);
+#pragma unroll
+        for (int t2 = 0; t2 < 2; ++t2) { v2u oq[2];
+#pragma unroll
+            for (int h2 = 0; h2 < 2; ++h2) { float o[4];
+#pragma unroll
+                for (int e = 0; e < 4; ++e) o[e] = gelu_tanh(acc[4 * (2 * t2 + h2) + e]);
+                oq[h2] = (v2u){pk2h(o[0], o[1]), pk2h(o[2], o[3])}; }
+            const v2u snd = hh ? oq[0] : oq[1];
+            const v2u rcv = (v2u){(unsigned)__shfl_xor((int)snd.x, 32), (unsigned)__shfl_xor((int)snd.y, 32)};
+            const v4u ow = hh ? (v4u){rcv.x, rcv.y, oq[1].x, oq[1].y} : (v4u){oq[0].x, oq[0].y, rcv.x, rcv.y};
+            if (!(PV & 4) || ow.x == 0x12345u) *(v4u*)(yrow8 + (size_t)(2 * j + t2) * D) = ow; }
+        if (j + 1 < 8) S5_SLICE_STORE(R, j + 1);
+        LDS_WAIT(); __builtin_amdgcn_s_barrier(); asm volatile("" ::: "memory");
+    }
+#undef S5_SLICE_LOAD
+#undef S5_SLICE_STORE
 }
 template <int VAR = 0>
 __device__ __forceinline__ void phase_s5(const S5Ctx& C, const float* const* in, float* out, LAS unsigned char* lds, int tid, int vcu, int G) {
@@ -1030,16 +1199,18 @@
         int lane_ = lane; asm volatile("" : "+v"(lane_));
         const int lane = lane_, n = lane & 31, hh = lane >> 5;
         const int bp = u >> 6, g = u & 63, b = 2 * bp + hh;
-        s5_load_frags(C, g, lane, Bf, Cf, a0, a1, dsk);
         const int tokA = (2 * bp) * 2048 + 256 * wave, tokB = tokA + 2048;
-        st[0] = st[1] = st[2] = st[3] = 0.f;
-#define S5_PASS(FO) do { S5In I0 = s5_fetch_p<FO>(C, g, tokA, tokB, lane), I1 = s5_fetch_p<FO>(C, g, tokA + 16, tokB + 16, lane), I2 = s5_fetch_p<FO>(C, g, tokA + 32, tokB + 32, lane), I3; \
-          for (int c = 0; c < 16; c += 4) { const int c4 = c + 4 < 16 ? c + 4 : 15, c5 = c + 5 < 16 ? c + 5 : 15, c6 = c + 6 < 16 ? c + 6 : 15; \
-              I3 = s5_fetch_p<FO>(C, g, tokA + 16 * (c + 3), tokB + 16 * (c + 3), lane); if (FO) s5_skip_from_au(I0, lane >> 5); s5_chunk<FO>(C, I0, g, tokA + 16 * c, tokB + 16 * c, 16, lane, Bf, Cf, a0, a1, dsk, st, cap, xs); \
-              I0 = s5_fetch_p<FO>(C, g, tokA + 16 * c4, tokB + 16 * c4, lane); if (FO) s5_skip_from_au(I1, lane >> 5); s5_chunk<FO>(C, I1, g, tokA + 16 * (c + 1), tokB + 16 * (c + 1), 16, lane, Bf, Cf, a0, a1, dsk, st, cap, xs); \
-              I1 = s5_fetch_p<FO>(C, g, tokA + 16 * c5, tokB + 16 * c5, lane); if (FO) s5_skip_from_au(I2, lane >> 5); s5_chunk<FO>(C, I2, g, tokA + 16 * (c + 2), tokB + 16 * (c + 2), 16, lane, Bf, Cf, a0, a1, dsk, st, cap, xs); \
-              I2 = s5_fetch_p<FO>(C, g, tokA + 16 * c6, tokB + 16 * c6, lane); if (FO) s5_skip_from_au(I3, lane >> 5); s5_chunk<FO>(C, I3, g, tokA + 16 * (c + 3), tokB + 16 * (c + 3), 16, lane, Bf, Cf, a0, a1, dsk, st, cap, xs); } } while (0)
-        S5_PASS(false);
+        __syncthreads();
+        { const v4u* wsrc = (const v4u*)(C.Wop + (size_t)g * 16 * 128 * 16);
+          v4u wv[8];
+#pragma unroll
+          for (int i = 0; i < 8; ++i) wv[i] = wsrc[tid + 512 * i];
+#pragma unroll
+          for (int i = 0; i < 8; ++i) *(LAS v4u*)(lds + 16 * (tid + 512 * i)) = wv[i]; }
+        a0 = C.Lam[g * 64 + n]; a1 = C.Lam[g * 64 + n + 32];
+        __syncthreads();
+        f32x16 zc[4]; v4u Au[16];
+        s5_pass_a(C, g, tokA, tokB, lane, lds, a0, a1, st, zc, Au);
         ebuf[wave * 64 + lane] = (f32x4){st[0], st[1], st[2], st[3]};
         f32x2 p0 = a0, p1 = a1;
 #pragma unroll
@@ -1049,8 +1220,7 @@
         for (int v = 0; v < wave; ++v) { const f32x4 ev = ebuf[v * 64 + lane];
             const float r0 = p0.x * st[0] - p0.y * st[1] + ev.x, i0 = p0.x * st[1] + p0.y * st[0] + ev.y, r1 = p1.x * st[2] - p1.y * st[3] + ev.z, i1 = p1.x * st[3] + p1.y * st[2] + ev.w;
             st[0] = r0; st[1] = i0; st[2] = r1; st[3] = i1; }
-        S5_PASS(true);
-#undef S5_PASS
+        s5_pass_b<VAR>(C, g, tokA, tokB, lane, tid, lds, xs, a0, a1, zc, Au, st);
         if (wave == 7) { const size_t sb = ((size_t)b * 64 + g) * 64 + n;
             out[O_REP + sb] = st[0]; out[O_IMP + sb] = st[1]; out[O_REP + sb + 32] = st[2]; out[O_IMP + sb + 32] = st[3]; }
         __syncthreads();
@@ -1065,44 +1235,37 @@
 __device__ __forceinline__ unsigned char* gop_ptr(unsigned char* gopA, unsigned char* gopB, int bh) { return bh < 24 ? gopA + (size_t)bh * (64 * GOP_STRIDE) : gopB + (size_t)(bh - 24) * (64 * GOP_STRIDE); }
 __device__ __forceinline__ void phase_pre_gla(int gw, int NGW, int lane, LAS unsigned char* lds_wave, const bf16* P, const float* ebuf, unsigned char* gopA, unsigned char* gopB, unsigned char* gvt) {
     LAS unsigned char* imgQ = lds_wave; LAS unsigned char* imgK = lds_wave + 32 * IMG_PITCH;
-    LAS unsigned char* stg = lds_wave + 64 * IMG_PITCH;
-    LAS unsigned char* vst = lds_wave;
-    LAS unsigned char* vti = lds_wave + 8192;
-    LAS unsigned char* rke = lds_wave + 64 * IMG_PITCH;
-    LAS unsigned char* rae = rke + 4096;
     for (int u = gw; u < 8 * 4 * 64; u += NGW) {
         const int b = u >> 8, h = (u >> 6) & 3, c = u & 63, tok0 = b * 2048 + 32 * c;
         unsigned char* op = gop_ptr(gopA, gopB, u >> 6) + (size_t)(u & 63) * GOP_STRIDE; unsigned char* vt = gvt + (size_t)u * GVT_STRIDE;
-        v4u rq[4], rk[4], re[8], rv[8];
-#pragma unroll
-        for (int i = 0; i < 4; ++i) { const int p = lane + 64 * i, t = p >> 3, c8 = p & 7; const bf16* prow = P + (size_t)(tok0 + t) * NMIX + h * 64 + 8 * c8; rq[i] = *(const v4u*)(prow + GQ); rk[i] = *(const v4u*)(prow + GK); }
-#pragma unroll
-        for (int i = 0; i < 8; ++i) { const int p = lane + 64 * i, t = p >> 4, c4 = p & 15; re[i] = *(const v4u*)(ebuf + (size_t)(tok0 + t) * 256 + h * 64 + 4 * c4); }
-#pragma unroll
-        for (int i = 0; i < 8; ++i) { const int p = lane + 64 * i, t = p >> 4, c8 = p & 15; rv[i] = *(const v4u*)(P + (size_t)(tok0 + t) * NMIX + GV + h * 128 + 8 * c8); }
+        unsigned vraw[2][32];
+#pragma unroll
+        for (int pass = 0; pass < 2; ++pass)
+#pragma unroll
+            for (int i = 0; i < 32; ++i) vraw[pass][i] = (unsigned)P[(size_t)(tok0 + i) * NMIX + GV + h * 128 + 64 * pass + lane];
         __builtin_amdgcn_sched_barrier(0);
-#pragma unroll
-        for (int i = 0; i < 4; ++i) { const int p = lane + 64 * i, t = p >> 3, c8 = p & 7; *(LAS v4u*)(imgQ + t * IMG_PITCH + 16 * c8) = rq[i]; *(LAS v4u*)(imgK + t * IMG_PITCH + 16 * c8) = rk[i]; }
         float g = 1.0f; float kin[32];
 #pragma unroll
         for (int tb = 0; tb < 2; ++tb) {
-#pragma unroll
-            for (int i = 0; i < 4; ++i) { const int p = lane + 64 * i, t = p >> 4, c4 = p & 15; *(LAS v4u*)(stg + t * 256 + 16 * c4) = re[4 * tb + i]; }
-            LDS_WAIT(); asm volatile("" ::: "memory");
-            float e16[16]; unsigned qr[16], kr[16];
-#pragma unroll
-            for (int i = 0; i < 16; ++i) { const int t = 16 * tb + i; e16[i] = *(const LAS float*)(stg + i * 256 + 4 * lane); qr[i] = (unsigned)*(const LAS bf16*)(imgQ + t * IMG_PITCH + 2 * lane); kr[i] = (unsigned)*(const LAS bf16*)(imgK + t * IMG_PITCH + 2 * lane); }
-            LDS_WAIT(); asm volatile("" ::: "memory");
-#pragma unroll
-            for (int i = 0; i < 16; ++i) { const int t = 16 * tb + i; g *= e16[i]; const float qg = bflo(qr[i]) * 0.125f * g, ki = bflo(kr[i]) * frcp(g); kin[t] = ki;
+            float e8[16]; unsigned qr[16], kr[16];
+#pragma unroll
+            for (int i = 0; i < 16; ++i) { const int tok = tok0 + 16 * tb + i; const bf16* prow = P + (size_t)tok * NMIX;
+                e8[i] = ebuf[(size_t)tok * 256 + h * 64 + lane]; qr[i] = (unsigned)prow[GQ + h * 64 + lane]; kr[i] = (unsigned)prow[GK + h * 64 + lane]; }
+            __builtin_amdgcn_sched_barrier(0);
+#pragma unroll
+            for (int i = 0; i < 16; ++i) { const int t = 16 * tb + i; g *= e8[i]; const float qg = bflo(qr[i]) * 0.125f * g, ki = bflo(kr[i]) * frcp(g); kin[t] = ki;
                 *(LAS bf16*)(imgQ + t * IMG_PITCH + 2 * lane) = (bf16)f2bf(qg); *(LAS bf16*)(imgK + t * IMG_PITCH + 2 * lane) = (bf16)f2bf(ki); }
         }
         { v4u o[4];
 #pragma unroll
           for (int i = 0; i < 4; ++i) { o[i].x = pk2h_raw(kin[8 * i] * g, kin[8 * i + 1] * g); o[i].y = pk2h_raw(kin[8 * i + 2] * g, kin[8 * i + 3] * g); o[i].z = pk2h_raw(kin[8 * i + 4] * g, kin[8 * i + 5] * g); o[i].w = pk2h_raw(kin[8 * i + 6] * g, kin[8 * i + 7] * g);
-              cvt_fence4(o[i].x, o[i].y, o[i].z, o[i].w);
-              *(LAS v4u*)(rke + lane * 64 + 16 * i) = o[i]; }
+              if (FENCE_OPS) cvt_fence4(o[i].x, o[i].y, o[i].z, o[i].w);
+              *(v4u*)(op + GOP_KE + lane * 64 + 16 * i) = o[i]; }
           *(float*)(op + GOP_GAM + 4 * lane) = g; }
+#pragma unroll
+        for (int pass = 0; pass < 2; ++pass) { const int dv = 64 * pass + lane;
+#pragma unroll
+            for (int i = 0; i < 4; ++i) *(v4u*)(vt + dv * 64 + 16 * i) = (v4u){vraw[pass][8 * i] | (vraw[pass][8 * i + 1] << 16), vraw[pass][8 * i + 2] | (vraw[pass][8 * i + 3] << 16), vraw[pass][8 * i + 4] | (vraw[pass][8 * i + 5] << 16), vraw[pass][8 * i + 6] | (vraw[pass][8 * i + 7] << 16)}; }
         LDS_WAIT(); asm volatile("" ::: "memory");
         { const int m = lane & 31, kh = lane >> 5; f32x16 acc;
 #pragma unroll
@@ -1114,31 +1277,13 @@
           for (int r8 = 0; r8 < 16; r8 += 8) { unsigned pa[8];
 #pragma unroll
               for (int i = 0; i < 8; ++i) { const int r = r8 + i, t = 8 * (r >> 2) + 4 * kh + (r & 3); const float v = (m <= t) ? acc[r] : 0.f; const float nb = dpp_xor1(v); pa[i] = pk2h_raw(v, nb); }
-              cvt_fence8(pa);
+              if (FENCE_OPS) cvt_fence8(pa);
               if (!(lane & 1)) {
 #pragma unroll
-                  for (int i = 0; i < 8; ++i) { const int r = r8 + i, t = 8 * (r >> 2) + 4 * kh + (r & 3); *(LAS unsigned*)(rae + t * 64 + 2 * m) = pa[i]; } } }
-          LDS_WAIT(); asm volatile("" ::: "memory");
-#pragma unroll
-          for (int i = 0; i < 4; ++i) { const int pc = lane + 64 * i, t = pc >> 3, cc = pc & 7; *(v4u*)(op + GOP_QE + 16 * pc) = *(const LAS v4u*)(imgQ + t * IMG_PITCH + 16 * cc); }
-#pragma unroll
-          for (int i = 0; i < 2; ++i) { const int pc = lane + 64 * i; *(v4u*)(op + GOP_AE + 16 * pc) = *(const LAS v4u*)(rae + 16 * pc); }
-#pragma unroll
-          for (int i = 0; i < 4; ++i) { const int pc = lane + 64 * i; *(v4u*)(op + GOP_KE + 16 * pc) = *(const LAS v4u*)(rke + 16 * pc); }
-        }
-        LDS_WAIT(); asm volatile("" ::: "memory");
-#pragma unroll
-        for (int i = 0; i < 8; ++i) { const int p = lane + 64 * i, t = p >> 4, c8 = p & 15; *(LAS v4u*)(vst + t * 256 + 16 * c8) = rv[i]; }
-        LDS_WAIT(); asm volatile("" ::: "memory");
-#pragma unroll
-        for (int pass = 0; pass < 2; ++pass) { const int dv = 64 * pass + lane; unsigned vraw[32];
-#pragma unroll
-            for (int t = 0; t < 32; ++t) vraw[t] = (unsigned)*(const LAS bf16*)(vst + t * 256 + 2 * dv);
-#pragma unroll
-            for (int i = 0; i < 4; ++i) *(LAS v4u*)(vti + dv * 64 + 16 * i) = (v4u){vraw[8 * i] | (vraw[8 * i + 1] << 16), vraw[8 * i + 2] | (vraw[8 * i + 3] << 16), vraw[8 * i + 4] | (vraw[8 * i + 5] << 16), vraw[8 * i + 6] | (vraw[8 * i + 7] << 16)}; }
-        LDS_WAIT(); asm volatile("" ::: "memory");
-#pragma unroll
-        for (int i = 0; i < 8; ++i) { const int pc = lane + 64 * i; *(v4u*)(vt + 16 * pc) = *(const LAS v4u*)(vti + 16 * pc); }
+                  for (int i = 0; i < 8; ++i) { const int r = r8 + i, t = 8 * (r >> 2) + 4 * kh + (r & 3); *(unsigned*)(op + GOP_AE + t * 64 + 2 * m) = pa[i]; } } }
+#pragma unroll
+          for (int i = 0; i < 4; ++i) { const int pc = lane + 64 * i, t = pc >> 3, cc = pc & 7; *(v4u*)(op + GOP_QE + t * 128 + 16 * cc) = *(const LAS v4u*)(imgQ + t * IMG_PITCH + 16 * cc); }
+        }
         LDS_WAIT(); asm volatile("" ::: "memory");
     }
 }
@@ -1589,6 +1734,7 @@
 #define PH_END }}
 #define SEAM(k) do { if (IN_PH(k) && IN_PH((k) + 1)) xcd_barrier(bar); } while (0)
     unsigned char* slotw = ws + WS_SLOTW;
+    unsigned char* lateW = (unsigned char*)out; unsigned char* s5w = lateW + 16 * MiB;
     bf16* w2t = (bf16*)(out + O_REP);
     float* RM = (float*)(ws + WS_RM); bf16* RMB = (bf16*)(ws + WS_RM); bf16* RH = (bf16*)(ws + WS_RH);
     bf16* P = (bf16*)(ws + WS_R2); bf16* gbuf = (bf16*)(ws + WS_R2 + 119 * MiB); bf16* HID = (bf16*)(ws + WS_R2); bf16* UB = (bf16*)(ws + WS_R2);
@@ -1653,7 +1799,6 @@
         pg8::EpiBf16<3> E{HID, 4096}; pg8::gemm_phase<pg8::EpiBf16<3>, pg8::StaticOrder, true, true>(lds, g, S, E, tid); } while (0)
 #define FFN_DOWN(wb) do { pg8::Gemm g{HID, (const bf16*)((wb) + SW_DN), TT, 1024, 4096}; pg8::SplitOrder S; S.init(TP, TS, 1024, G, bx, 4096, 8); \
         pg8::EpiF32 E{RMB, 1024, (float*)RH, TP, TS}; pg8::gemm_phase<pg8::EpiF32, pg8::SplitOrder, true, true>(lds, g, S, E, tid); } while (0)
-    unsigned char* lateW = (unsigned char*)out; unsigned char* s5w = lateW + 16 * MiB;
     PH_BEGIN(9) { rowfix_rows<true, 0, 1, true, 4>(vcu, wave, lane, in[I_XP], in[I_XS], xresb, RMB, (const float*)(ws + WS_R2), in[I_NMPOST], nullptr, in[I_NFPRE], RH); }
     PH_END
     SEAM(9);
@@ -1663,10 +1808,13 @@
             FFN_WEIGHTS(1, lateW, gw2, NGW2);
             transpose_matrix(in[I_S5WIN], 1024, 1024, 1024, (bf16*)(s5w + SW_S5IN), 0, scr, gw2, NGW2, lane);
             transpose_matrix(in[I_S5WOUT], 1024, 2048, 2048, (bf16*)(s5w + SW_S5OUT), 1, scr, gw2, NGW2, lane);
-            s5_tables((bx - nlast) * (NWAVES * 64) + tid, (G - nlast) * NWAVES * 64, in, (f32x2*)(s5w + SW_LAM), (bf16*)(s5w + SW_BOP), (bf16*)(s5w + SW_COP)); } }
+            s5_tables((bx - nlast) * (NWAVES * 64) + tid, (G - nlast) * NWAVES * 64, in, (f32x2*)(s5w + SW_LAM), (bf16*)(s5w + SW_BOP), (bf16*)(s5w + SW_COP));
+            s5_gop((bx - nlast) * (NWAVES * 64) + tid, (G - nlast) * NWAVES * 64, in, (bf16*)(s5w + SW_GOP)); } }
     PH_END
     SEAM(10);
-    PH_BEGIN(11) FFN_DOWN(slotw);
+    PH_BEGIN(11) { FFN_DOWN(slotw);
+        if (G == 256 && bx >= 128) { s5_wop((bx - 128) * (NWAVES * 64) + tid, (G - 128) * NWAVES * 64, in, (bf16*)(s5w + SW_WOP));
+            s5_mop((bx - 128) * (NWAVES * 64) + tid, (G - 128) * NWAVES * 64, in, (bf16*)(s5w + SW_MOP)); } }
     PH_END
     SEAM(11);
     PH_BEGIN(12) {
@@ -1678,7 +1826,7 @@
         pg8::EpiBf16S E{UB, 1024, (float*)(ws + WS_R2 + 40 * MiB), TP, TS}; pg8::gemm_phase<pg8::EpiBf16S, pg8::SplitOrder, true, true>(lds, g, S, E, tid); }
     PH_END
     SEAM(13);
-    PH_BEGIN(14) { S5Ctx C; C.U = UB; C.YG = RH; C.Bop = (const bf16*)(s5w + SW_BOP); C.Cop = (const bf16*)(s5w + SW_COP); C.Lam = (const f32x2*)(s5w + SW_LAM); C.dskip = in[I_S5D]; C.Us = (const float*)(ws + WS_R2 + 40 * MiB);
+    PH_BEGIN(14) { S5Ctx C; C.U = UB; C.YG = RH; C.Bop = (const bf16*)(s5w + SW_BOP); C.Cop = (const bf16*)(s5w + SW_COP); C.Lam = (const f32x2*)(s5w + SW_LAM); C.Wop = (const bf16*)(s5w + SW_WOP); C.Gop = (const bf16*)(s5w + SW_GOP); C.Mop = (const bf16*)(s5w + SW_MOP); C.dskip = in[I_S5D]; C.Us = (const float*)(ws + WS_R2 + 40 * MiB);
         phase_s5<0>(C, in, out, lds, tid, vcu, G); }
     PH_END
     SEAM(14);
@@ -1723,9 +1871,9 @@
         if (bx < 64) phase_seq_ring<false, PROBE_EXTRA - 22>(bx, wave, lane, lds, rop_ptr(rmap, bx), ROP_STRIDE, rvt_ptr(rmap, bx), RVT_STRIDE, (bf16*)(ws + WS_R2), (float*)(ws + WS_R2 + 64 * MiB));
 #elif PROBE_EXTRA == 21
         if (bx < 64) phase_seq_ring<false>(bx, wave, lane, lds, rop_ptr(rmap, bx), ROP_STRIDE, rvt_ptr(rmap, bx), RVT_STRIDE, (bf16*)(ws + WS_R2), (float*)(ws + WS_R2 + 64 * MiB));
-#elif PROBE_EXTRA == 30 || PROBE_EXTRA == 31
-        { S5Ctx C; C.U = UB; C.YG = (bf16*)(ws + WS_R2 + 64 * MiB); C.Bop = (const bf16*)(s5w + SW_BOP); C.Cop = (const bf16*)(s5w + SW_COP); C.Lam = (const f32x2*)(s5w + SW_LAM); C.dskip = in[I_S5D]; C.Us = (const float*)(ws + WS_R2 + 40 * MiB);
-          phase_s5<PROBE_EXTRA == 30 ? 2 : 1>(C, in, (float*)(ws + WS_R2 + 100 * MiB) - O_REP, lds, tid, vcu, G); }
+#elif PROBE_EXTRA == 30 || PROBE_EXTRA == 31 || PROBE_EXTRA == 33
+        { S5Ctx C; C.U = UB; C.YG = (bf16*)(ws + WS_R2 + 64 * MiB); C.Bop = (const bf16*)(s5w + SW_BOP); C.Cop = (const bf16*)(s5w + SW_COP); C.Lam = (const f32x2*)(s5w + SW_LAM); C.Wop = (const bf16*)(s5w + SW_WOP); C.Gop = (const bf16*)(s5w + SW_GOP); C.Mop = (const bf16*)(s5w + SW_MOP); C.dskip = in[I_S5D]; C.Us = (const float*)(ws + WS_R2 + 40 * MiB);
+          phase_s5<PROBE_EXTRA == 30 ? 2 : (PROBE_EXTRA == 31 ? 1 : 5)>(C, in, (float*)(ws + WS_R2 + 100 * MiB) - O_REP, lds, tid, vcu, G); }
 #elif PROBE_EXTRA == 32
         { RopMap dm; dm.a = ws + WS_R2; dm.b = ws + WS_R2 + 60 * MiB; dm.c = ws + WS_R2 + 100 * MiB; phase_pre_rwkv(vcu, G, wave, lane, lds, in, P, (const float*)(ws + WS_RM), (const bf16*)(ws + WS_RM), dm); }
 #elif PROBE_EXTRA == 22
```

New measurement: 1.312 ms. Within noise of the previous version (-0.7%).
